# Kernel tuning notes

Measured on AMD Instinct MI355X. Metric: run time of the kernel, lower is better.

The kernel has to match this reference:

```python
"""One inference step of a 4-layer hybrid autoregressive decoder trunk, run for a prompt group and a sample group that share one set of weights.

Layer pattern: even layers = HGRN2 gated linear recurrence (mixer A) and native sparse attention (mixer B) as parallel head groups, with one combined input projection and one output projection. Odd layers = chunked gMLP spatial gating (mixer C). Every layer is followed by a squared-ReLU MLP. Pre-RMSNorm, plain residual adds, final RMSNorm, NoPE.

Inputs
  x_prompt      (BATCH, SEQ, D_MODEL)                         prompt tokens, positions 0..SEQ-1
  x_sample      (DEC_BATCH, DEC_SEQ, D_MODEL)                 new tokens, positions PAST_LEN..PAST_LEN+DEC_SEQ-1
  cache_cmp_kv  (N_AB, N_POOL, PAGE_SIZE, 2, N_KV_B, HD_B)    paged raw K/V rows, NSA compressed branch
  cache_sel_kv  (N_AB, N_POOL, PAGE_SIZE, 2, N_KV_B, HD_B)    paged raw K/V rows, NSA selected branch
  state_win_kv  (N_AB, DEC_BATCH, min(WINDOW, PAST_LEN), 2, N_KV_B, HD_B)  sliding-window K/V buffer
  state_hgrn    (N_AB, DEC_BATCH, H_A, DK_A, DV_A)            HGRN2 recurrent states
  page_table    (DEC_BATCH, N_PAGES) int32, with N_PAGES = PAST_LEN // PAGE_SIZE
  followed by the weights.

Returns (y_prompt, y_sample, new_cmp_prompt, new_cmp_sample, new_sel_prompt, new_sel_sample,
         new_win_prompt, new_win_sample, new_hgrn_prompt, new_hgrn_sample, new_chunk_v_sample)
  y_prompt           (BATCH, SEQ, D_MODEL)
  y_sample           (DEC_BATCH, DEC_SEQ, D_MODEL)
  new_cmp_prompt     (N_AB, BATCH, SEQ, 2, N_KV_B, HD_B)          rows to append to cache_cmp_kv
  new_cmp_sample     (N_AB, DEC_BATCH, DEC_SEQ, 2, N_KV_B, HD_B)
  new_sel_prompt     (N_AB, BATCH, SEQ, 2, N_KV_B, HD_B)          rows to append to cache_sel_kv
  new_sel_sample     (N_AB, DEC_BATCH, DEC_SEQ, 2, N_KV_B, HD_B)
  new_win_prompt     (N_AB, BATCH, min(WINDOW, SEQ), 2, N_KV_B, HD_B)
  new_win_sample     (N_AB, DEC_BATCH, min(WINDOW, PAST_LEN), 2, N_KV_B, HD_B)
  new_hgrn_prompt    (N_AB, BATCH, H_A, DK_A, DV_A)
  new_hgrn_sample    (N_AB, DEC_BATCH, H_A, DK_A, DV_A)
  new_chunk_v_sample (N_C, DEC_BATCH, DEC_SEQ, D_C)               gMLP v rows of the new open chunk
"""
import jax, jax.numpy as jnp
from jax import lax

D_MODEL = 1024
BATCH = 4
SEQ = 4096
DEPTH = 4
DEC_BATCH = 32
DEC_SEQ = 1
PAST_LEN = 8192
PAGE_SIZE = 128

N_AB = (DEPTH + 1) // 2
N_C = DEPTH // 2
D_A = D_MODEL // 2
DK_A = 128
H_A = D_A // DK_A
DV_A = D_A // H_A
CHUNK_A = 64
D_B = D_MODEL // 2
HD_B = 64
H_B = D_B // HD_B
N_KV_B = 2
REP_B = H_B // N_KV_B
CMP_BLOCK = 32
CMP_STRIDE = 16
CMP_HIDDEN = 2 * HD_B
SEL_BLOCK = 64
N_SEL = 16
N_LOCAL = 2
WINDOW = 512
WIN_BLOCK = 128
QB_SEL = 64
D_C = D_MODEL
CHUNK_C = 128
G_C = 8
GC_DIM = D_C // G_C
D_FF = 4 * D_MODEL
A_COLS = 4 * D_A
KV_COLS = 2 * N_KV_B * HD_B
B_COLS = D_B + 3 * KV_COLS + 3 * H_B
AB_COLS = A_COLS + B_COLS
ATT_SCALE = HD_B ** -0.5
EPS = 1e-6
BIG = 1e6


def rmsnorm(x, g):
    xf = x.astype(jnp.float32)
    y = xf * lax.rsqrt(jnp.mean(xf * xf, axis=-1, keepdims=True) + EPS)
    return (y * g.astype(jnp.float32)).astype(x.dtype)


def layernorm(x, g, b):
    xf = x.astype(jnp.float32)
    mu = jnp.mean(xf, axis=-1, keepdims=True)
    var = jnp.mean(jnp.square(xf - mu), axis=-1, keepdims=True)
    y = (xf - mu) * lax.rsqrt(var + EPS) * g.astype(jnp.float32) + b.astype(jnp.float32)
    return y.astype(x.dtype)


def masked_softmax(s, mask):
    s = jnp.where(mask, s.astype(jnp.float32), -jnp.inf)
    m = jnp.max(s, axis=-1, keepdims=True)
    m = jnp.where(jnp.isfinite(m), m, 0.0)
    e = jnp.exp(s - m)
    return e / jnp.maximum(jnp.sum(e, axis=-1, keepdims=True), 1e-30)


def ffn(h, w1, w2):
    return jnp.square(jax.nn.relu(h @ w1)) @ w2


def hgrn2_chunked(q, k, v, logf, s0):
    B, T, H = q.shape[:3]
    c = min(CHUNK_A, T)
    pad = (-T) % c
    nc = (T + pad) // c

    def prep(a):
        a = jnp.pad(a.astype(jnp.float32), ((0, 0), (0, pad), (0, 0), (0, 0)))
        return a.reshape(B, nc, c, H, a.shape[-1]).transpose(1, 0, 3, 2, 4)

    qc, kc, vc, fc = prep(q), prep(k), prep(v), prep(logf)
    causal = jnp.tril(jnp.ones((c, c), dtype=bool))

    def step(S, inp):
        qi, ki, vi, fi = inp
        b = jnp.cumsum(fi, axis=2)
        o_inter = jnp.einsum('bhtd,bhde->bhte', qi * jnp.exp(b), S)
        diff = b[:, :, :, None, :] - b[:, :, None, :, :]
        decay = jnp.exp(jnp.where(causal[:, :, None], diff, -jnp.inf))
        att = jnp.einsum('bhtd,bhsd,bhtsd->bhts', qi, ki, decay)
        o = o_inter + jnp.einsum('bhts,bhse->bhte', att, vi)
        b_last = b[:, :, -1:, :]
        S = jnp.exp(b_last[:, :, 0, :, None]) * S + jnp.einsum('bhsd,bhse->bhde', ki * jnp.exp(b_last - b), vi)
        return S, o

    S, o = lax.scan(step, s0.astype(jnp.float32), (qc, kc, vc, fc))
    o = o.transpose(1, 0, 3, 2, 4).reshape(B, nc * c, H, v.shape[-1])[:, :T]
    return o, S


def hgrn2_mixer(za, s0, lb, norm_g):
    B, T = za.shape[:2]
    q, f, i, g = jnp.split(za.astype(jnp.float32), 4, axis=-1)
    lbf = lb.astype(jnp.float32)
    fgate = lbf + (1.0 - lbf) * jax.nn.sigmoid(f)
    heads = lambda a: a.reshape(B, T, H_A, -1)
    o, S = hgrn2_chunked(heads(jax.nn.silu(q)), heads(1.0 - fgate), heads(i), heads(jnp.log(fgate)), s0)
    o = rmsnorm(o, norm_g) * heads(jax.nn.silu(g))
    return o.reshape(B, T, D_A), S


def split_ab(z):
    B, T = z.shape[:2]
    o = A_COLS
    za = z[..., :o]
    q = z[..., o:o + D_B].reshape(B, T, N_KV_B, REP_B, HD_B)
    o += D_B
    kv_cmp = z[..., o:o + KV_COLS].reshape(B, T, 2, N_KV_B, HD_B)
    o += KV_COLS
    kv_sel = z[..., o:o + KV_COLS].reshape(B, T, 2, N_KV_B, HD_B)
    o += KV_COLS
    kv_win = z[..., o:o + KV_COLS].reshape(B, T, 2, N_KV_B, HD_B)
    o += KV_COLS
    gates = jax.nn.sigmoid(z[..., o:].astype(jnp.float32)).reshape(B, T, N_KV_B, REP_B, 3)
    return za, q, kv_cmp, kv_sel, kv_win, gates


def compress_blocks(kv, pe, w1, w2):
    B, L = kv.shape[:2]
    nseg = L // CMP_STRIDE
    r = CMP_BLOCK // CMP_STRIDE
    n_cmp = nseg - r + 1
    segs = kv[:, :nseg * CMP_STRIDE].reshape(B, nseg, CMP_STRIDE, 2, N_KV_B, HD_B)
    blocks = jnp.concatenate([segs[:, j:j + n_cmp] for j in range(r)], axis=2)
    blocks = blocks + pe.transpose(1, 0, 2)[:, :, None, :]
    flat = blocks.transpose(0, 1, 3, 4, 2, 5).reshape(B, n_cmp, 2, N_KV_B, CMP_BLOCK * HD_B)
    hid = jax.nn.gelu(jnp.einsum('bnkgf,kfh->bnkgh', flat, w1))
    return jnp.einsum('bnkgh,khd->bnkgd', hid, w2)


def nsa_cmp_sel(q, kv_cmp, kv_sel, q_pos, pe, w1, w2):
    B, T = q.shape[:2]
    L = kv_cmp.shape[1]
    qf = q.astype(jnp.float32)
    kc = compress_blocks(kv_cmp, pe, w1, w2).astype(jnp.float32)
    n_cmp = kc.shape[1]
    cstart = jnp.arange(n_cmp) * CMP_STRIDE
    cmask = (cstart + CMP_BLOCK - 1)[None, :] <= q_pos[:, None]
    s = jnp.einsum('btgrd,bngd->bgrtn', qf, kc[:, :, 0]) * ATT_SCALE
    p = masked_softmax(s, cmask)
    o_cmp = jnp.einsum('bgrtn,bngd->btgrd', p, kc[:, :, 1])
    n_sel = -(-L // SEL_BLOCK)
    sstart = jnp.arange(n_sel) * SEL_BLOCK
    overlap = ((cstart[:, None] < sstart[None, :] + SEL_BLOCK) &
               (cstart[:, None] + CMP_BLOCK > sstart[None, :])).astype(jnp.float32)
    imp = jnp.einsum('bgrtn,nj->bgtj', p, overlap)
    pad = n_sel * SEL_BLOCK - L
    ks = jnp.pad(kv_sel.astype(jnp.float32), ((0, 0), (0, pad), (0, 0), (0, 0), (0, 0)))
    ks = ks.reshape(B, n_sel, SEL_BLOCK, 2, N_KV_B, HD_B).transpose(0, 4, 1, 2, 3, 5)
    k_top = min(N_SEL, n_sel)
    qb = QB_SEL if T % QB_SEL == 0 else T
    nqb = T // qb
    bi = jnp.arange(B)[:, None, None, None]
    gi = jnp.arange(N_KV_B)[None, :, None, None]
    jsel = jnp.arange(n_sel)

    def sel_block(args):
        qi, impi, posi = args
        cur = posi // SEL_BLOCK
        valid = jsel[None, :] <= cur[:, None]
        dist = cur[:, None] - jsel[None, :]
        forced = (jsel[None, :] == 0) | ((dist >= 0) & (dist < N_LOCAL))
        rank = jnp.where(valid, impi + BIG * forced.astype(jnp.float32), -BIG)
        _, idx = lax.top_k(rank, k_top)
        kvg = ks[bi, gi, idx].reshape(B, N_KV_B, qb, k_top * SEL_BLOCK, 2, HD_B)
        kpos = idx[..., None] * SEL_BLOCK + jnp.arange(SEL_BLOCK)
        kmask = (kpos <= posi[None, None, :, None, None]).reshape(B, N_KV_B, qb, k_top * SEL_BLOCK)
        sc = jnp.einsum('btgrd,bgtkd->bgrtk', qi, kvg[..., 0, :]) * ATT_SCALE
        pr = masked_softmax(sc, kmask[:, :, None])
        return jnp.einsum('bgrtk,bgtkd->btgrd', pr, kvg[..., 1, :])

    q_blocks = qf.reshape(B, nqb, qb, N_KV_B, REP_B, HD_B).transpose(1, 0, 2, 3, 4, 5)
    imp_blocks = imp.reshape(B, N_KV_B, nqb, qb, n_sel).transpose(2, 0, 1, 3, 4)
    o_sel = lax.map(sel_block, (q_blocks, imp_blocks, q_pos.reshape(nqb, qb)))
    o_sel = o_sel.transpose(1, 0, 2, 3, 4, 5).reshape(B, T, N_KV_B, REP_B, HD_B)
    return o_cmp, o_sel


def window_attn_prompt(q, kv):
    B, S = q.shape[:2]
    nb = S // WIN_BLOCK
    nback = WINDOW // WIN_BLOCK
    kb_len = (nback + 1) * WIN_BLOCK
    kvp = jnp.pad(kv.astype(jnp.float32), ((0, 0), (WINDOW, 0), (0, 0), (0, 0), (0, 0)))
    band = jnp.concatenate([kvp[:, j * WIN_BLOCK:j * WIN_BLOCK + S].reshape(B, nb, WIN_BLOCK, 2, N_KV_B, HD_B)
                            for j in range(nback + 1)], axis=2)
    qpos = jnp.arange(S).reshape(nb, WIN_BLOCK)
    kpos = jnp.arange(nb)[:, None] * WIN_BLOCK - WINDOW + jnp.arange(kb_len)[None, :]
    d = qpos[:, :, None] - kpos[:, None, :]
    mask = (kpos[:, None, :] >= 0) & (d >= 0) & (d < WINDOW)
    qblk = q.astype(jnp.float32).reshape(B, nb, WIN_BLOCK, N_KV_B, REP_B, HD_B)
    s = jnp.einsum('bctgrd,bckgd->bcgrtk', qblk, band[:, :, :, 0]) * ATT_SCALE
    p = masked_softmax(s, mask[None, :, None, None])
    o = jnp.einsum('bcgrtk,bckgd->bctgrd', p, band[:, :, :, 1])
    return o.reshape(B, S, N_KV_B, REP_B, HD_B)


def window_attn_dense(q, kv, q_pos, k_pos):
    d = q_pos[:, None] - k_pos[None, :]
    mask = (d >= 0) & (d < WINDOW)
    kvf = kv.astype(jnp.float32)
    s = jnp.einsum('btgrd,bkgd->bgrtk', q.astype(jnp.float32), kvf[:, :, 0]) * ATT_SCALE
    p = masked_softmax(s, mask)
    return jnp.einsum('bgrtk,bkgd->btgrd', p, kvf[:, :, 1])


def merge_ab(o_a, o_cmp, o_sel, o_win, gates, w_out, dtype):
    B, T = o_a.shape[:2]
    o_b = gates[..., 0:1] * o_cmp + gates[..., 1:2] * o_sel + gates[..., 2:3] * o_win
    o = jnp.concatenate([o_a.astype(dtype), o_b.reshape(B, T, D_B).astype(dtype)], axis=-1)
    return o @ w_out


def ab_prompt(h, w_in, w_out, lb, hnorm, pe, w1, w2):
    B, S = h.shape[:2]
    za, q, kv_cmp, kv_sel, kv_win, gates = split_ab(h @ w_in)
    o_a, s_fin = hgrn2_mixer(za, jnp.zeros((B, H_A, DK_A, DV_A), jnp.float32), lb, hnorm)
    o_cmp, o_sel = nsa_cmp_sel(q, kv_cmp, kv_sel, jnp.arange(S), pe, w1, w2)
    o_win = window_attn_prompt(q, kv_win)
    out = merge_ab(o_a, o_cmp, o_sel, o_win, gates, w_out, h.dtype)
    return out, kv_cmp, kv_sel, kv_win[:, S - min(WINDOW, S):], s_fin


def gather_pages(cache, page_table):
    rows = cache[page_table]
    return rows.reshape(rows.shape[0], -1, *rows.shape[3:])


def ab_sample(h, page_table, cache_cmp, cache_sel, win_buf, s_hgrn, w_in, w_out, lb, hnorm, pe, w1, w2):
    T = h.shape[1]
    za, q, kv_cmp, kv_sel, kv_win, gates = split_ab(h @ w_in)
    o_a, s_new = hgrn2_mixer(za, s_hgrn, lb, hnorm)
    full_cmp = jnp.concatenate([gather_pages(cache_cmp, page_table).astype(kv_cmp.dtype), kv_cmp], axis=1)
    full_sel = jnp.concatenate([gather_pages(cache_sel, page_table).astype(kv_sel.dtype), kv_sel], axis=1)
    q_pos = PAST_LEN + jnp.arange(T)
    o_cmp, o_sel = nsa_cmp_sel(q, full_cmp, full_sel, q_pos, pe, w1, w2)
    w_buf = win_buf.shape[1]
    kv_w = jnp.concatenate([win_buf.astype(kv_win.dtype), kv_win], axis=1)
    k_pos = PAST_LEN - w_buf + jnp.arange(w_buf + T)
    o_win = window_attn_dense(q, kv_w, q_pos, k_pos)
    out = merge_ab(o_a, o_cmp, o_sel, o_win, gates, w_out, h.dtype)
    return out, kv_cmp, kv_sel, kv_w[:, T:], s_new


def chunk_mlp(h, w_in, ln_g, ln_b, w_s, b_s, w_out):
    B, T = h.shape[:2]
    z = jax.nn.gelu(h @ w_in)
    u, v = jnp.split(z, 2, axis=-1)
    v = layernorm(v, ln_g, ln_b)
    c = min(CHUNK_C, T)
    pad = (-T) % c
    vv = jnp.pad(v, ((0, 0), (0, pad), (0, 0))).reshape(B, (T + pad) // c, c, G_C, GC_DIM)
    ws = jnp.tril(w_s[:, :c, :c])
    mix = jnp.einsum('gts,bnsgc->bntgc', ws, vv) + b_s[:, :c].T[None, None, :, :, None]
    mix = mix.reshape(B, T + pad, D_C)[:, :T]
    return (u * mix) @ w_out, v


def setup_inputs(seed: int = 0) -> dict:
    key = jax.random.key(seed)
    ks = jax.random.split(key, 32)
    nrm = lambda k, shape, scale: jax.random.normal(k, shape, jnp.float32) * scale
    n_pages = PAST_LEN // PAGE_SIZE
    n_pool = (DEC_BATCH * n_pages * 5) // 4
    w_buf = min(WINDOW, PAST_LEN)
    page_table = jax.random.permutation(ks[0], n_pool)[:DEC_BATCH * n_pages].reshape(DEC_BATCH, n_pages).astype(jnp.int32)
    return {
        "x_prompt": nrm(ks[1], (BATCH, SEQ, D_MODEL), 1.0),
        "x_sample": nrm(ks[2], (DEC_BATCH, DEC_SEQ, D_MODEL), 1.0),
        "cache_cmp_kv": nrm(ks[3], (N_AB, n_pool, PAGE_SIZE, 2, N_KV_B, HD_B), 1.0),
        "cache_sel_kv": nrm(ks[4], (N_AB, n_pool, PAGE_SIZE, 2, N_KV_B, HD_B), 1.0),
        "state_win_kv": nrm(ks[5], (N_AB, DEC_BATCH, w_buf, 2, N_KV_B, HD_B), 1.0),
        "state_hgrn": nrm(ks[6], (N_AB, DEC_BATCH, H_A, DK_A, DV_A), 0.5),
        "page_table": page_table,
        "norm_mix": 1.0 + nrm(ks[7], (DEPTH, D_MODEL), 0.1),
        "norm_ffn": 1.0 + nrm(ks[8], (DEPTH, D_MODEL), 0.1),
        "norm_final": 1.0 + nrm(ks[9], (D_MODEL,), 0.1),
        "w_in_ab": nrm(ks[10], (N_AB, D_MODEL, AB_COLS), D_MODEL ** -0.5),
        "w_out_ab": nrm(ks[11], (N_AB, D_A + D_B, D_MODEL), (D_A + D_B) ** -0.5),
        "hgrn_lower_bounds": nrm(ks[12], (N_AB, D_A), 0.5),
        "hgrn_norm": 1.0 + nrm(ks[13], (N_AB, DV_A), 0.1),
        "cmp_pe": nrm(ks[14], (N_AB, 2, CMP_BLOCK, HD_B), 0.1),
        "cmp_w1": nrm(ks[15], (N_AB, 2, CMP_BLOCK * HD_B, CMP_HIDDEN), (CMP_BLOCK * HD_B) ** -0.5),
        "cmp_w2": nrm(ks[16], (N_AB, 2, CMP_HIDDEN, HD_B), CMP_HIDDEN ** -0.5),
        "w_in_c": nrm(ks[17], (N_C, D_MODEL, 2 * D_C), D_MODEL ** -0.5),
        "ln_c_g": 1.0 + nrm(ks[18], (N_C, D_C), 0.1),
        "ln_c_b": nrm(ks[19], (N_C, D_C), 0.1),
        "w_s": nrm(ks[20], (N_C, G_C, CHUNK_C, CHUNK_C), CHUNK_C ** -0.5),
        "b_s": 1.0 + nrm(ks[21], (N_C, G_C, CHUNK_C), 0.1),
        "w_out_c": nrm(ks[22], (N_C, D_C, D_MODEL), D_C ** -0.5),
        "w_ffn1": nrm(ks[23], (DEPTH, D_MODEL, D_FF), D_MODEL ** -0.5),
        "w_ffn2": nrm(ks[24], (DEPTH, D_FF, D_MODEL), D_FF ** -0.5),
    }


def reference(x_prompt, x_sample, cache_cmp_kv, cache_sel_kv, state_win_kv, state_hgrn, page_table,
              norm_mix, norm_ffn, norm_final, w_in_ab, w_out_ab, hgrn_lower_bounds, hgrn_norm,
              cmp_pe, cmp_w1, cmp_w2, w_in_c, ln_c_g, ln_c_b, w_s, b_s, w_out_c, w_ffn1, w_ffn2):
    lbs = jax.nn.softmax(hgrn_lower_bounds.astype(jnp.float32), axis=0)
    lbs = jnp.cumsum(lbs, axis=0) - lbs[0:1]
    hp, hs = x_prompt, x_sample
    cmp_p, cmp_s, sel_p, sel_s, win_p, win_s, hg_p, hg_s, cv_s = [], [], [], [], [], [], [], [], []
    for layer in range(DEPTH):
        j = layer // 2
        hpn = rmsnorm(hp, norm_mix[layer])
        hsn = rmsnorm(hs, norm_mix[layer])
        if layer % 2 == 0:
            op, kc, ksl, kw, st = ab_prompt(hpn, w_in_ab[j], w_out_ab[j], lbs[j], hgrn_norm[j],
                                            cmp_pe[j], cmp_w1[j], cmp_w2[j])
            cmp_p.append(kc); sel_p.append(ksl); win_p.append(kw); hg_p.append(st)
            osm, kc, ksl, kw, st = ab_sample(hsn, page_table, cache_cmp_kv[j], cache_sel_kv[j], state_win_kv[j],
                                             state_hgrn[j], w_in_ab[j], w_out_ab[j], lbs[j], hgrn_norm[j],
                                             cmp_pe[j], cmp_w1[j], cmp_w2[j])
            cmp_s.append(kc); sel_s.append(ksl); win_s.append(kw); hg_s.append(st)
        else:
            op, _ = chunk_mlp(hpn, w_in_c[j], ln_c_g[j], ln_c_b[j], w_s[j], b_s[j], w_out_c[j])
            osm, v_new = chunk_mlp(hsn, w_in_c[j], ln_c_g[j], ln_c_b[j], w_s[j], b_s[j], w_out_c[j])
            cv_s.append(v_new)
        hp = hp + op.astype(hp.dtype)
        hs = hs + osm.astype(hs.dtype)
        hp = hp + ffn(rmsnorm(hp, norm_ffn[layer]), w_ffn1[layer], w_ffn2[layer])
        hs = hs + ffn(rmsnorm(hs, norm_ffn[layer]), w_ffn1[layer], w_ffn2[layer])
    y_prompt = rmsnorm(hp, norm_final)
    y_sample = rmsnorm(hs, norm_final)
    return (y_prompt, y_sample, jnp.stack(cmp_p), jnp.stack(cmp_s), jnp.stack(sel_p), jnp.stack(sel_s),
            jnp.stack(win_p), jnp.stack(win_s), jnp.stack(hg_p), jnp.stack(hg_s), jnp.stack(cv_s))
```

## Files before the change

kernel.hip:

```cpp
#include <hip/hip_runtime.h>
#include <cstdio>
#include <cstdint>

#ifndef MK_ONE_LAUNCH
#define MK_ONE_LAUNCH 1
#endif

#define DI __device__ __forceinline__
#define LAS __attribute__((address_space(3)))
#define GAS __attribute__((address_space(1)))
typedef unsigned short bf16;
typedef short bf16x8 __attribute__((ext_vector_type(8)));
typedef short s16x4 __attribute__((ext_vector_type(4)));
typedef float f32x4 __attribute__((ext_vector_type(4)));
typedef float f32x2 __attribute__((ext_vector_type(2)));
typedef unsigned u32x4 __attribute__((ext_vector_type(4)));
typedef unsigned u32x2 __attribute__((ext_vector_type(2)));
typedef unsigned long long u64;

constexpr int D = 1024, BATCH = 4, SEQ = 4096, MP = BATCH * SEQ, DB = 32, PAST = 8192, NPAGES = 64, NPOOL = 2560;
constexpr int ABC = 3352, ABP = 3584, FF = 4096;
constexpr float EPS = 1e-6f;
constexpr int C_Q = 0, C_F = 512, C_I = 1024, C_G = 1536, C_QB = 2048, C_CMP = 2560, C_SEL = 2816, C_WIN = 3072, C_GATE = 3328;

constexpr size_t O_YP = 0, O_YS = 16777216, O_CMP_P = O_YS + 32768, O_CMP_S = O_CMP_P + 8388608, O_SEL_P = O_CMP_S + 16384, O_SEL_S = O_SEL_P + 8388608,
                 O_WIN_P = O_SEL_S + 16384, O_WIN_S = O_WIN_P + 1048576, O_HG_P = O_WIN_S + 8388608, O_HG_S = O_HG_P + 524288, O_CV_S = O_HG_S + 4194304, O_END = O_CV_S + 65536;

constexpr size_t MiB = 1u << 20;
constexpr size_t WS_CTL = 0, CTL_ZERO_BYTES = 1 * MiB;
constexpr size_t WS_WINAB = 2 * MiB, WS_WOUTAB = 16 * MiB, WS_WINC = 20 * MiB, WS_WOUTC = 28 * MiB, WS_WF1 = 32 * MiB, WS_WF2 = 64 * MiB, WS_WC1 = 96 * MiB, WS_WC2 = 98 * MiB,
                 WS_TRIL = 99 * MiB, WS_SMALL = 100 * MiB, WS_HP = 104 * MiB, WS_HB = 168 * MiB, WS_SSQ = 200 * MiB, WS_VSTAT = 201 * MiB, WS_ZB = 204 * MiB, WS_HFF = 316 * MiB,
                 WS_OC = 444 * MiB, WS_LT = 476 * MiB, WS_DL = 540 * MiB, WS_KCP = 541 * MiB, WS_KCS = 542 * MiB, WS_SMP = 558 * MiB, WS_END = 560 * MiB, WS_DUMMY = 560 * MiB;
constexpr size_t WS_MSK = WS_SMALL + 1 * MiB;
constexpr size_t SMP_HS = 0, SMP_ZS = 128 * 1024, SMP_OCS = 576 * 1024, SMP_HFFS = 704 * 1024, SMP_UVS = 1216 * 1024, SMP_HSB = 1472 * 1024;

constexpr int LDS_BYTES = 163840;
constexpr int MISC_OFF = LDS_BYTES - 64;

DI unsigned pk2(float lo, float hi) { typedef __bf16 bf2 __attribute__((ext_vector_type(2))); f32x2 v = {lo, hi}; bf2 b = __builtin_convertvector(v, bf2); return __builtin_bit_cast(unsigned, b); }
DI bf16 f2bf(float x) { return (bf16)(pk2(x, 0.f) & 0xffffu); }
DI float bf2f(bf16 h) { return __uint_as_float((unsigned)h << 16); }
DI float bflo(unsigned u) { return __uint_as_float(u << 16); }
DI float bfhi(unsigned u) { return __uint_as_float(u & 0xffff0000u); }
DI float sigmoidf_(float x) { return __builtin_amdgcn_rcpf(1.f + __expf(-x)); }
DI float siluf_(float x) { return x * __builtin_amdgcn_rcpf(1.f + __expf(-x)); }
DI float gelu_tanh(float x) { const float u = 0.7978845608028654f * (x + 0.044715f * x * x * x); return x * __builtin_amdgcn_rcpf(1.f + __expf(-2.f * u)); }
DI float wave_sum(float v) {
#pragma unroll
    for (int o = 1; o < 64; o <<= 1) v += __shfl_xor(v, o);
    return v;
}
DI float wave_max(float v) {
#pragma unroll
    for (int o = 1; o < 64; o <<= 1) v = fmaxf(v, __shfl_xor(v, o));
    return v;
}
DI float fmax2(float a, float b) { float r; asm("v_max_f32 %0, %1, %2" : "=v"(r) : "v"(a), "v"(b)); return r; }
DI float fmax3(float a, float b, float c) { float r; asm("v_max3_f32 %0, %1, %2, %3" : "=v"(r) : "v"(a), "v"(b), "v"(c)); return r; }
DI float quad_max(float v) {
    auto a = __builtin_amdgcn_permlane16_swap(__float_as_uint(v), __float_as_uint(v), false, false); v = fmax2(__uint_as_float(a[0]), __uint_as_float(a[1]));
    auto b = __builtin_amdgcn_permlane32_swap(__float_as_uint(v), __float_as_uint(v), false, false); return fmax2(__uint_as_float(b[0]), __uint_as_float(b[1]));
}
DI float quad_sum(float v) {
    auto a = __builtin_amdgcn_permlane16_swap(__float_as_uint(v), __float_as_uint(v), false, false); v = __uint_as_float(a[0]) + __uint_as_float(a[1]);
    auto b = __builtin_amdgcn_permlane32_swap(__float_as_uint(v), __float_as_uint(v), false, false); return __uint_as_float(b[0]) + __uint_as_float(b[1]);
}
DI bf16x8 pack8(f32x4 a, f32x4 b) { u32x4 p; p.x = pk2(a.x, a.y); p.y = pk2(a.z, a.w); p.z = pk2(b.x, b.y); p.w = pk2(b.z, b.w); return __builtin_bit_cast(bf16x8, p); }
DI int otid() { int t = threadIdx.x; asm volatile("" : "+v"(t)); return t; }
#define MFMA16(a, b, c) __builtin_amdgcn_mfma_f32_16x16x32_bf16((a), (b), (c), 0, 0, 0)
DI s16x4 vtr(const bf16* p) { return __builtin_bit_cast(s16x4, __builtin_amdgcn_ds_read_tr16_b64_v4i16((LAS s16x4*)(LAS char*)p)); }
DI bf16x8 tr_frag(const bf16* img, int stride, int k0, int c0, int r16, int quad) {
    const bf16* p = img + (k0 + quad * 8 + (r16 >> 2)) * stride + c0 + (r16 & 3) * 4;
    const s16x4 lo = vtr(p), hi = vtr(p + 4 * stride);
    return __builtin_shufflevector(lo, hi, 0, 1, 2, 3, 4, 5, 6, 7);
}

namespace pg8 {
#define PG8_LAS __attribute__((address_space(3)))
constexpr int BM = 256, BK = 64, HALF = 128, HTB = HALF * BK * 2, STAGE_BYTES = 8 * HTB, NXCD = 8, WGM = 4;
__host__ __device__ __forceinline__ int lds_byte(int r, int c) { const int st = (r >> 4) * 2 + (c >> 5), rr = r & 15, cc = c & 31, ob = rr * 64 + cc * 2; return st * 1024 + (ob ^ (((ob >> 9) & 1) << 5)); }
__host__ __device__ __forceinline__ void stage_rc(int b, int& R, int& C) { const int st = b / 1024, sb = b % 1024, swz = sb ^ (((sb >> 9) & 1) << 5); R = (st >> 1) * 16 + swz / 64; C = (st & 1) * 32 + (swz % 64) / 2; }
__host__ __device__ __forceinline__ int perm32(int rho) { const int n = rho >> 4, i = rho & 15; return 8 * (i >> 2) + 4 * n + (i & 3); }
struct Unit { int pm, pn; };
struct Gemm { const bf16* A; const bf16* Bt; int M, N, K; };
struct StaticOrder {
    int nM, nN, nwg, G, c, wgm;
    __host__ __device__ void init(int M, int N, int G_, int c_, int wgm_ = WGM) { nM = M / BM; nN = N / BM; nwg = nM * nN; G = G_; c = c_; wgm = wgm_; }
    __host__ __device__ bool next(int i, Unit& u) const {
        const long L = (long)i * G + c; if (L >= nwg) return false;
        int wgid = (int)L; { const int q = nwg / NXCD, r = nwg % NXCD, xcd = wgid % NXCD, off = wgid / NXCD; wgid = (xcd < r ? xcd * (q + 1) : r * (q + 1) + (xcd - r) * q) + off; }
        const int nig = wgm * nN, gid = wgid / nig, fm = gid * wgm, gsz = (nM - fm) < wgm ? (nM - fm) : wgm;
        u.pm = fm + ((wgid % nig) % gsz); u.pn = (wgid % nig) / gsz; return true;
    }
    __device__ __forceinline__ void a_ready(const Unit&) const {}
    __device__ __forceinline__ void done(const Unit&) const {}
};
template <class Epi, class Sched, bool ALIGN_EPI = false, bool SP2 = false>
__device__ __forceinline__ void gemm_phase(PG8_LAS unsigned char* lds, const Gemm g, const Sched& S, const Epi& E) {
    const int tid = otid(), wid = __builtin_amdgcn_readfirstlane(tid >> 6), lane = tid & 63, wr = wid >> 2, wc = wid & 3, fr = lane & 15, fq = lane >> 4;
    const int K = g.K, nt = K / BK;
    unsigned voffA[2], voffB[2];
#pragma unroll
    for (int i = 0; i < 2; ++i) { int R, C; stage_rc(tid * 16 + i * 8192, R, C); const int Rb = Epi::PERM ? ((R & ~31) + perm32(R & 31)) : R;
        voffA[i] = (unsigned)(R * K + C) * 2u; voffB[i] = (unsigned)(Rb * K + C) * 2u; }
    const size_t kstep = (size_t)(BK * 2);
    const size_t hstep = (size_t)HALF * K * 2;
    const size_t tstep = 2 * hstep;
    const unsigned ldsw = (unsigned)wid * 1024u;
    const int aoff = lds_byte(wr * 64 + fr, fq * 8), boff = lds_byte(wc * 32 + fr, fq * 8);
#define PG8_SA(b, h) (((b) * 2 + (h)) * HTB)
#define PG8_SB(b, h) ((4 + (b) * 2 + (h)) * HTB)
#define PG8_STAGE(bufoff, gbase, voff) do { _Pragma("unroll") for (int _i = 0; _i < 2; ++_i) \
        __builtin_amdgcn_global_load_lds((const unsigned*)((const char*)(gbase) + (voff)[_i]), (PG8_LAS unsigned*)(lds + (bufoff) + ldsw + _i * 8192), 16, 0, 0); } while (0)
#define PG8_LDA(dst, b, h) do { _Pragma("unroll") for (int m = 0; m < 4; ++m) _Pragma("unroll") for (int k = 0; k < 2; ++k) dst[m][k] = *(const PG8_LAS bf16x8*)(lds + PG8_SA(b, h) + aoff + m * 2048 + k * 1024); } while (0)
#define PG8_LDB(dst, b, h) do { _Pragma("unroll") for (int n = 0; n < 2; ++n) _Pragma("unroll") for (int k = 0; k < 2; ++k) dst[n][k] = *(const PG8_LAS bf16x8*)(lds + PG8_SB(b, h) + boff + n * 2048 + k * 1024); } while (0)
#define PG8_MMA(ai, bj, At, Bt) do { __builtin_amdgcn_s_setprio(1); _Pragma("unroll") for (int m = 0; m < 4; ++m) _Pragma("unroll") for (int n = 0; n < 2; ++n) _Pragma("unroll") for (int k = 0; k < 2; ++k) \
        acc[ai][bj][m][n] = __builtin_amdgcn_mfma_f32_16x16x32_bf16(Bt[n][k], At[m][k], acc[ai][bj][m][n], 0, 0, 0); __builtin_amdgcn_s_setprio(0); } while (0)
#define PG8_WAIT_V(n) asm volatile("s_waitcnt vmcnt(" #n ")" ::: "memory")
#define PG8_WAIT_L(n) asm volatile("s_waitcnt lgkmcnt(" #n ")" ::: "memory")
#define PG8_BAR __builtin_amdgcn_s_barrier()
#define PG8_SCHED __builtin_amdgcn_sched_barrier(0)
    Unit cur, nxt; int ui = 0;
    if (!S.next(0, cur)) return;
    f32x4 acc[2][2][4][2];
#pragma unroll
    for (int a = 0; a < 2; ++a)
#pragma unroll
        for (int b = 0; b < 2; ++b)
#pragma unroll
            for (int m = 0; m < 4; ++m)
#pragma unroll
                for (int n = 0; n < 2; ++n) acc[a][b][m][n] = (f32x4){0.f, 0.f, 0.f, 0.f};
    bf16x8 At[4][2], B0[2][2], B1[2][2];
    const char* cA = (const char*)g.A + (size_t)cur.pm * tstep; const char* cB = (const char*)g.Bt + (size_t)cur.pn * tstep;
    S.a_ready(cur);
    if constexpr (SP2) {
        PG8_STAGE(PG8_SB(0, 0), cB, voffB); PG8_STAGE(PG8_SB(0, 1), cB + hstep, voffB); PG8_STAGE(PG8_SA(0, 0), cA, voffA); PG8_STAGE(PG8_SA(0, 1), cA + hstep, voffA);
        if (wr == 1) PG8_BAR;
        PG8_WAIT_V(2); PG8_BAR;
        PG8_STAGE(PG8_SB(1, 0), cB + kstep, voffB); PG8_STAGE(PG8_SA(1, 0), cA + kstep, voffA); PG8_STAGE(PG8_SB(1, 1), cB + hstep + kstep, voffB);
        PG8_WAIT_V(6); PG8_BAR;
    } else {
        PG8_STAGE(PG8_SB(0, 0), cB, voffB); PG8_STAGE(PG8_SA(0, 0), cA, voffA); PG8_STAGE(PG8_SB(0, 1), cB + hstep, voffB); PG8_STAGE(PG8_SA(0, 1), cA + hstep, voffA);
        if (wr == 1) PG8_BAR;
        PG8_WAIT_V(4); PG8_BAR;
        PG8_STAGE(PG8_SB(1, 0), cB + kstep, voffB); PG8_STAGE(PG8_SA(1, 0), cA + kstep, voffA); PG8_STAGE(PG8_SB(1, 1), cB + hstep + kstep, voffB);
        PG8_WAIT_V(6); PG8_BAR;
    }
    for (;;) {
        const bool has_next = S.next(ui + 1, nxt);
        const char* nA = has_next ? (const char*)g.A + (size_t)nxt.pm * tstep : cA; const char* nB = has_next ? (const char*)g.Bt + (size_t)nxt.pn * tstep : cB;
        for (int t = 0; t < nt; t += 2) {
            const bool last = (t == nt - 2);
            const char* a1 = cA + (size_t)(t + 1) * kstep;
            const char* a2 = last ? nA : cA + (size_t)(t + 2) * kstep; const char* b2 = last ? nB : cB + (size_t)(t + 2) * kstep;
            const char* a3 = a2 + kstep; const char* b3 = b2 + kstep;
            if (last && has_next) S.a_ready(nxt);
            if constexpr (SP2) {
            PG8_LDB(B0, 0, 0); PG8_LDB(B1, 0, 1); PG8_SCHED; PG8_LDA(At, 0, 0); PG8_STAGE(PG8_SA(1, 1), a1 + hstep, voffA);
            PG8_WAIT_V(8); PG8_WAIT_L(0); PG8_BAR; PG8_MMA(0, 0, At, B0); PG8_MMA(0, 1, At, B1); PG8_BAR; PG8_SCHED;
            PG8_LDA(At, 0, 1); PG8_STAGE(PG8_SB(0, 0), b2, voffB); PG8_STAGE(PG8_SB(0, 1), b2 + hstep, voffB); PG8_STAGE(PG8_SA(0, 0), a2, voffA);
            PG8_WAIT_V(8); PG8_WAIT_L(0); PG8_BAR; PG8_MMA(1, 0, At, B0); PG8_MMA(1, 1, At, B1); PG8_BAR; PG8_SCHED;
            PG8_LDB(B0, 1, 0); PG8_LDB(B1, 1, 1); PG8_SCHED; PG8_LDA(At, 1, 0); PG8_STAGE(PG8_SA(0, 1), a2 + hstep, voffA);
            PG8_WAIT_V(8); PG8_WAIT_L(0); PG8_BAR; PG8_MMA(0, 0, At, B0); PG8_MMA(0, 1, At, B1); PG8_BAR; PG8_SCHED;
            PG8_LDA(At, 1, 1); PG8_STAGE(PG8_SB(1, 0), b3, voffB); PG8_STAGE(PG8_SB(1, 1), b3 + hstep, voffB); PG8_STAGE(PG8_SA(1, 0), a3, voffA);
            PG8_WAIT_V(8); PG8_WAIT_L(0); PG8_BAR; PG8_MMA(1, 0, At, B0); PG8_MMA(1, 1, At, B1); PG8_BAR; PG8_SCHED;
            } else {
            PG8_LDB(B0, 0, 0); PG8_SCHED; PG8_LDA(At, 0, 0); PG8_STAGE(PG8_SA(1, 1), a1 + hstep, voffA);
            PG8_WAIT_L(8); PG8_BAR; PG8_WAIT_L(0); PG8_MMA(0, 0, At, B0); PG8_BAR; PG8_SCHED;
            PG8_LDB(B1, 0, 1); PG8_STAGE(PG8_SB(0, 0), b2, voffB);
            PG8_BAR; PG8_WAIT_L(0); PG8_MMA(0, 1, At, B1); PG8_BAR;
            PG8_LDA(At, 0, 1); PG8_STAGE(PG8_SA(0, 0), a2, voffA);
            PG8_BAR; PG8_WAIT_L(0); PG8_MMA(1, 0, At, B0); PG8_BAR; PG8_SCHED;
            PG8_STAGE(PG8_SB(0, 1), b2 + hstep, voffB);
            PG8_WAIT_V(6); PG8_BAR; PG8_MMA(1, 1, At, B1); PG8_BAR;
            PG8_LDB(B0, 1, 0); PG8_SCHED; PG8_LDA(At, 1, 0); PG8_STAGE(PG8_SA(0, 1), a2 + hstep, voffA);
            PG8_WAIT_L(8); PG8_BAR; PG8_WAIT_L(0); PG8_MMA(0, 0, At, B0); PG8_BAR; PG8_SCHED;
            PG8_LDB(B1, 1, 1); PG8_STAGE(PG8_SB(1, 0), b3, voffB);
            PG8_BAR; PG8_WAIT_L(0); PG8_MMA(0, 1, At, B1); PG8_BAR;
            PG8_LDA(At, 1, 1); PG8_STAGE(PG8_SA(1, 0), a3, voffA);
            PG8_BAR; PG8_WAIT_L(0); PG8_MMA(1, 0, At, B0); PG8_BAR; PG8_SCHED;
            PG8_STAGE(PG8_SB(1, 1), b3 + hstep, voffB);
            PG8_WAIT_V(6); PG8_BAR; PG8_MMA(1, 1, At, B1); PG8_BAR;
            }
        }
        if constexpr (ALIGN_EPI) { if (wr == 0) PG8_BAR; }
        if constexpr (!Epi::AFTER_DRAIN) { E(acc, cur, wr, wc, fr, fq); S.done(cur); }
        if (!has_next) break;
#pragma unroll
        for (int a = 0; a < 2; ++a)
#pragma unroll
            for (int b = 0; b < 2; ++b)
#pragma unroll
                for (int m = 0; m < 4; ++m)
#pragma unroll
                    for (int n = 0; n < 2; ++n) acc[a][b][m][n] = (f32x4){0.f, 0.f, 0.f, 0.f};
        cur = nxt; cA = nA; cB = nB; ++ui;
        if constexpr (ALIGN_EPI) { if (wr == 1) PG8_BAR; }
    }
    PG8_WAIT_V(0);
    if constexpr (!ALIGN_EPI) { if (wr == 0) PG8_BAR; }
    PG8_BAR;
#undef PG8_SA
#undef PG8_SB
#undef PG8_STAGE
#undef PG8_LDA
#undef PG8_LDB
#undef PG8_MMA
#undef PG8_WAIT_V
#undef PG8_WAIT_L
#undef PG8_BAR
#undef PG8_SCHED
}
}
using pg8::Unit;

DI float row_rstd16(const float* ssq, int row, int fq) {
    const f32x4 a = *(const f32x4*)(ssq + (size_t)row * 16 + fq * 4);
    const float s = quad_sum((a.x + a.y) + (a.z + a.w));
    return rsqrtf(s * (1.f / 1024.f) + EPS);
}
struct EpiInAB {
    static constexpr bool PERM = true, AFTER_DRAIN = false;
    bf16* zb; const float* ssq; float* o_cmp; float* o_sel; float* o_win;
    DI void operator()(const f32x4 (&acc)[2][2][4][2], const Unit& u, int wr, int wc, int fr, int fq) const {
#pragma unroll
        for (int ai = 0; ai < 2; ++ai)
#pragma unroll
            for (int m = 0; m < 4; ++m) {
                const int row = u.pm * 256 + ai * 128 + wr * 64 + m * 16 + fr; const float rs = row_rstd16(ssq, row, fq);
#pragma unroll
                for (int bj = 0; bj < 2; ++bj) {
                    const int cl = bj * 128 + wc * 32 + fq * 8, col = u.pn * 256 + cl;
                    const f32x4 v0 = acc[ai][bj][m][0] * rs, v1 = acc[ai][bj][m][1] * rs;
                    u32x4 w; w.x = pk2(v0[0], v0[1]); w.y = pk2(v0[2], v0[3]); w.z = pk2(v1[0], v1[1]); w.w = pk2(v1[2], v1[3]);
                    *(u32x4*)(zb + (size_t)row * ABP + col) = w;
                    if (u.pn == 10) { float* o = o_cmp + (size_t)row * 256 + cl; *(f32x4*)o = v0; *(f32x4*)(o + 4) = v1; }
                    else if (u.pn == 11) { float* o = o_sel + (size_t)row * 256 + cl; *(f32x4*)o = v0; *(f32x4*)(o + 4) = v1; }
                    else if (u.pn == 12) { const int t = row & 4095, b = row >> 12; if (t >= SEQ - 512) { float* o = o_win + ((size_t)b * 512 + (t - (SEQ - 512))) * 256 + cl; *(f32x4*)o = v0; *(f32x4*)(o + 4) = v1; } }
                }
            }
    }
};
struct EpiResid {
    static constexpr bool PERM = true, AFTER_DRAIN = false;
    const bf16* res; bf16* hb; float* ssq;
    DI void operator()(const f32x4 (&acc)[2][2][4][2], const Unit& u, int wr, int wc, int fr, int fq) const {
#pragma unroll
        for (int ai = 0; ai < 2; ++ai)
#pragma unroll
            for (int m = 0; m < 4; ++m) {
                const int row = u.pm * 256 + ai * 128 + wr * 64 + m * 16 + fr; float ss = 0.f;
#pragma unroll
                for (int bj = 0; bj < 2; ++bj) {
                    const int col = u.pn * 256 + bj * 128 + wc * 32 + fq * 8; const size_t o = (size_t)row * D + col;
                    const u32x4 r8 = *(const u32x4*)(res + o);
                    const f32x4 v0 = acc[ai][bj][m][0] + (f32x4){bflo(r8.x), bfhi(r8.x), bflo(r8.y), bfhi(r8.y)}, v1 = acc[ai][bj][m][1] + (f32x4){bflo(r8.z), bfhi(r8.z), bflo(r8.w), bfhi(r8.w)};
                    u32x4 w; w.x = pk2(v0[0], v0[1]); w.y = pk2(v0[2], v0[3]); w.z = pk2(v1[0], v1[1]); w.w = pk2(v1[2], v1[3]);
                    *(u32x4*)(hb + o) = w;
                    ss += (v0[0] * v0[0] + v0[1] * v0[1]) + (v0[2] * v0[2] + v0[3] * v0[3]) + (v1[0] * v1[0] + v1[1] * v1[1]) + (v1[2] * v1[2] + v1[3] * v1[3]);
                }
                ss = quad_sum(ss);
                if (fq == 0) ssq[(size_t)row * 16 + u.pn * 4 + wc] = ss;
            }
    }
};
struct EpiFFN1 {
    static constexpr bool PERM = true, AFTER_DRAIN = false;
    bf16* hff; const float* ssq;
    DI void operator()(const f32x4 (&acc)[2][2][4][2], const Unit& u, int wr, int wc, int fr, int fq) const {
#pragma unroll
        for (int ai = 0; ai < 2; ++ai)
#pragma unroll
            for (int m = 0; m < 4; ++m) {
                const int row = u.pm * 256 + ai * 128 + wr * 64 + m * 16 + fr; const float rs = row_rstd16(ssq, row, fq);
#pragma unroll
                for (int bj = 0; bj < 2; ++bj) {
                    const int col = u.pn * 256 + bj * 128 + wc * 32 + fq * 8;
                    f32x4 v0 = acc[ai][bj][m][0] * rs, v1 = acc[ai][bj][m][1] * rs;
#pragma unroll
                    for (int i = 0; i < 4; ++i) { const float a = fmaxf(v0[i], 0.f), b = fmaxf(v1[i], 0.f); v0[i] = a * a; v1[i] = b * b; }
                    u32x4 w; w.x = pk2(v0[0], v0[1]); w.y = pk2(v0[2], v0[3]); w.z = pk2(v1[0], v1[1]); w.w = pk2(v1[2], v1[3]);
                    *(u32x4*)(hff + (size_t)row * FF + col) = w;
                }
            }
    }
};
struct EpiInC {
    static constexpr bool PERM = true, AFTER_DRAIN = false;
    bf16* ub; bf16* vb; const float* ssq; float* vstat;
    DI void operator()(const f32x4 (&acc)[2][2][4][2], const Unit& u, int wr, int wc, int fr, int fq) const {
        const bool isv = u.pn >= 4; bf16* dst = isv ? vb : ub; const int pn = isv ? u.pn - 4 : u.pn;
#pragma unroll
        for (int ai = 0; ai < 2; ++ai)
#pragma unroll
            for (int m = 0; m < 4; ++m) {
                const int row = u.pm * 256 + ai * 128 + wr * 64 + m * 16 + fr; const float rs = row_rstd16(ssq, row, fq); float s1 = 0.f, s2 = 0.f;
#pragma unroll
                for (int bj = 0; bj < 2; ++bj) {
                    const int col = pn * 256 + bj * 128 + wc * 32 + fq * 8;
                    f32x4 v0 = acc[ai][bj][m][0] * rs, v1 = acc[ai][bj][m][1] * rs;
#pragma unroll
                    for (int i = 0; i < 4; ++i) { v0[i] = gelu_tanh(v0[i]); v1[i] = gelu_tanh(v1[i]); s1 += v0[i] + v1[i]; s2 += v0[i] * v0[i] + v1[i] * v1[i]; }
                    u32x4 w; w.x = pk2(v0[0], v0[1]); w.y = pk2(v0[2], v0[3]); w.z = pk2(v1[0], v1[1]); w.w = pk2(v1[2], v1[3]);
                    *(u32x4*)(dst + (size_t)row * D + col) = w;
                }
                if (isv) { s1 = quad_sum(s1); s2 = quad_sum(s2);
                    if (fq == 0) *(f32x2*)(vstat + ((size_t)row * 16 + pn * 4 + wc) * 2) = (f32x2){s1, s2}; }
            }
    }
};

DI unsigned* ctl_words();
DI void publish_count(int idx) {
    asm volatile("s_waitcnt vmcnt(0)" ::: "memory");
    __syncthreads();
    if (threadIdx.x == 0) { __builtin_amdgcn_fence(__ATOMIC_RELEASE, "agent"); asm volatile("s_waitcnt vmcnt(0)" ::: "memory");
        __hip_atomic_fetch_add(ctl_words() + 4096 + 64 * idx, 1u, __ATOMIC_RELAXED, __HIP_MEMORY_SCOPE_AGENT); }
}
DI void wait_count(int idx, unsigned n) {
    if (threadIdx.x == 0) { unsigned* c = ctl_words() + 4096 + 64 * idx; unsigned sp = 0;
        while (__hip_atomic_load(c, __ATOMIC_RELAXED, __HIP_MEMORY_SCOPE_AGENT) < n) { __builtin_amdgcn_s_sleep(2); if (++sp > (1u << 22)) break; }
        __builtin_amdgcn_fence(__ATOMIC_ACQUIRE, "agent"); asm volatile("s_waitcnt vmcnt(0)" ::: "memory"); }
    __syncthreads();
}
DI float dot8sq(bf16x8 x) { const u32x4 u = __builtin_bit_cast(u32x4, x); float s = 0.f;
#pragma unroll
    for (int i = 0; i < 4; ++i) { const float a = bflo(u[i]), b = bfhi(u[i]); s += a * a + b * b; }
    return s; }
template <bool NORM, int KS, class Epi>
DI void skinny_gemm(unsigned char* lds, const bf16* A, int lda, const bf16* Wt, int N, int bid, int G, const Epi& E) {
    constexpr int K = KS * 32 * 8;
    float* red = (float*)lds; float* sred = red + 8 * 2 * 64 * 4;
    const int tid = otid(), wave = tid >> 6, lane = tid & 63, r16 = lane & 15, quad = lane >> 4, ksl = KS * 32;
    for (int task = bid; task < (N >> 4); task += G) {
        const int n0 = task * 16;
        f32x4 acc0 = {0.f, 0.f, 0.f, 0.f}, acc1 = {0.f, 0.f, 0.f, 0.f}; float ss0 = 0.f, ss1 = 0.f;
        const bf16* wrow = Wt + (size_t)(n0 + r16) * K + wave * ksl + quad * 8;
        const bf16* a0 = A + (size_t)r16 * lda + wave * ksl + quad * 8; const bf16* a1 = a0 + (size_t)16 * lda;
#pragma unroll
        for (int k0 = 0; k0 < KS; k0 += 8) {
            constexpr int NB = (KS < 8) ? KS : 8;
            bf16x8 bq[NB], x0[NB], x1[NB];
#pragma unroll
            for (int u = 0; u < NB; ++u) { bq[u] = *(const bf16x8*)(wrow + (k0 + u) * 32); x0[u] = *(const bf16x8*)(a0 + (k0 + u) * 32); x1[u] = *(const bf16x8*)(a1 + (k0 + u) * 32); }
#pragma unroll
            for (int u = 0; u < NB; ++u) { if (NORM) { ss0 += dot8sq(x0[u]); ss1 += dot8sq(x1[u]); } acc0 = MFMA16(x0[u], bq[u], acc0); acc1 = MFMA16(x1[u], bq[u], acc1); }
        }
        if (NORM) { ss0 = quad_sum(ss0); ss1 = quad_sum(ss1); if (quad == 0) { sred[wave * 32 + r16] = ss0; sred[wave * 32 + 16 + r16] = ss1; } }
        *(f32x4*)(red + ((wave * 2 + 0) * 64 + lane) * 4) = acc0; *(f32x4*)(red + ((wave * 2 + 1) * 64 + lane) * 4) = acc1;
        __syncthreads();
        if (tid < 128) {
            const int rt = tid >> 6, l = tid & 63; f32x4 s = {0.f, 0.f, 0.f, 0.f};
#pragma unroll
            for (int w = 0; w < 8; ++w) s += *(const f32x4*)(red + ((w * 2 + rt) * 64 + l) * 4);
#pragma unroll
            for (int i = 0; i < 4; ++i) { const int row = rt * 16 + (l >> 4) * 4 + i, col = n0 + (l & 15); float sc = 1.f;
                if (NORM) { float q = 0.f;
#pragma unroll
                    for (int w = 0; w < 8; ++w) q += sred[w * 32 + row];
                    sc = rsqrtf(q / (float)K + EPS); }
                E(row, col, s[i] * sc); }
        }
        __syncthreads();
    }
}
struct SEpiInAB { float* zs; float* o_cmp; float* o_sel;
    DI void operator()(int row, int col, float v) const { zs[row * ABP + col] = v; if (col >= C_CMP && col < C_SEL) o_cmp[row * 256 + col - C_CMP] = v; else if (col >= C_SEL && col < C_WIN) o_sel[row * 256 + col - C_SEL] = v; } };
struct SEpiResid { float* hs; bf16* hsb; DI void operator()(int row, int col, float v) const { const float r = hs[row * D + col] + v; hs[row * D + col] = r; hsb[row * D + col] = f2bf(r); } };
struct SEpiFFN1 { bf16* h; DI void operator()(int row, int col, float v) const { const float a = fmaxf(v, 0.f); h[row * FF + col] = f2bf(a * a); } };
struct SEpiInC { float* uv; DI void operator()(int row, int col, float v) const { uv[row * 2048 + col] = gelu_tanh(v); } };

#define XB_TMO      128
#define XB_XCNT(j)  (256  + 64 * (j))
#define XB_XSUB(j)  (1280 + 64 * (j))
#define XB_XGEN(j)  (2304 + 64 * (j))
#define XB_TOP      3328
#define XB_TOPGEN   3392
#define XCD_BAR_WORDS 3456
#define XB_SPIN_CAP (1u << 18)
__device__ __forceinline__ unsigned xb_ld(unsigned* p)              { return __hip_atomic_load(p, __ATOMIC_RELAXED, __HIP_MEMORY_SCOPE_AGENT); }
__device__ __forceinline__ unsigned xb_add(unsigned* p, unsigned v) { return __hip_atomic_fetch_add(p, v, __ATOMIC_RELAXED, __HIP_MEMORY_SCOPE_AGENT); }
__device__ __forceinline__ unsigned xb_xcc_id() { return (unsigned)__builtin_amdgcn_s_getreg((3 << 11) | 20) & 0xFu; }
#define XB_SPIN(cond, bar) do { unsigned _sp = 0; while (cond) { __builtin_amdgcn_s_sleep(1); \
    if ((++_sp & 255u) == 0u) { if (xb_ld(&(bar)[XB_TMO])) break; if (_sp > XB_SPIN_CAP) { atomicAdd(&(bar)[XB_TMO], 1u); break; } } } } while (0)
struct XcdBarrier { unsigned* bar; unsigned x; volatile LAS unsigned* st; };
__device__ __forceinline__ XcdBarrier xcd_barrier_post(unsigned* bar, volatile LAS unsigned* st) {
    XcdBarrier b; b.bar = bar; b.x = xb_xcc_id(); b.st = st;
    if (threadIdx.x == 0) (void)xb_add(&bar[XB_XCNT(b.x)], 1u);
    return b;
}
__device__ __forceinline__ void xcd_barrier_complete(unsigned* bar, unsigned x, unsigned& nloc, unsigned& nx) {
    const unsigned G = gridDim.x * gridDim.y * gridDim.z;
    unsigned sum, cnt, mine, sp = 0u;
    for (;;) {
        sum = 0u; cnt = 0u; mine = 0u;
#pragma unroll
        for (unsigned j = 0; j < 16; ++j) { const unsigned c = xb_ld(&bar[XB_XCNT(j)]); sum += c; cnt += (c > 0u) ? 1u : 0u; mine = (j == x) ? c : mine; }
        if (sum == G) break;
        __builtin_amdgcn_s_sleep(1);
        if ((++sp & 255u) == 0u) { if (xb_ld(&bar[XB_TMO])) break; if (sp > XB_SPIN_CAP) { atomicAdd(&bar[XB_TMO], 1u); break; } }
    }
    nloc = mine > 0u ? mine : 1u; nx = cnt > 0u ? cnt : 1u;
}
__device__ __forceinline__ void xcd_barrier(const XcdBarrier& b) {
    asm volatile("s_waitcnt vmcnt(0)" ::: "memory");
    __syncthreads();
    if (threadIdx.x == 0) {
        unsigned* bar = b.bar;
        __builtin_amdgcn_s_waitcnt(0);
        unsigned nloc = b.st[0], nx = b.st[1];
        if (nloc == 0u) { xcd_barrier_complete(bar, b.x, nloc, nx); b.st[0] = nloc; b.st[1] = nx; }
        const unsigned old = xb_add(&bar[XB_XSUB(b.x)], 1u);
        const unsigned gen = old / nloc;
        if (old + 1u == (gen + 1u) * nloc) {
            __builtin_amdgcn_fence(__ATOMIC_RELEASE, "agent");
            asm volatile("s_waitcnt vmcnt(0)" ::: "memory");
            const unsigned og = xb_add(&bar[XB_TOP], 1u);
            const unsigned tg = og / nx;
            if (og + 1u == (tg + 1u) * nx) xb_add(&bar[XB_TOPGEN], 1u);
            else XB_SPIN(xb_ld(&bar[XB_TOPGEN]) == tg, bar);
            __builtin_amdgcn_fence(__ATOMIC_ACQUIRE, "agent");
            xb_add(&bar[XB_XGEN(b.x)], 1u);
            asm volatile("s_waitcnt vmcnt(0)" ::: "memory");
        } else {
            XB_SPIN(xb_ld(&bar[XB_XGEN(b.x)]) == gen, bar);
            __builtin_amdgcn_fence(__ATOMIC_ACQUIRE, "agent");
            asm volatile("s_waitcnt vmcnt(0)" ::: "memory");
        }
    }
    __syncthreads();
}

DI void transpose_item(const float* W, int K, int N, bf16* WT, const float* gain, float* scr, int item, int nblk, int lane) {
    const int kb = item / nblk, nb = item % nblk, k0 = 64 * kb, n0 = 64 * nb;
    const int kr = lane >> 4, nc = (lane & 15) * 4; const bool ok = (n0 + nc) < N;
    f32x4 v[16];
#pragma unroll
    for (int i = 0; i < 16; ++i) v[i] = ok ? *(const f32x4*)(W + (size_t)(k0 + 4 * i + kr) * N + n0 + nc) : (f32x4){0.f, 0.f, 0.f, 0.f};
#pragma unroll
    for (int i = 0; i < 16; ++i) { const int kk = 4 * i + kr; f32x4 x = v[i]; if (gain) x = x * gain[k0 + kk]; *(f32x4*)(scr + kk * 68 + nc) = x; }
    asm volatile("s_waitcnt lgkmcnt(0)" ::: "memory");
    const int c = lane & 7;
#pragma unroll
    for (int j = 0; j < 8; ++j) { const int nn = (lane >> 3) + 8 * j; const float* s = scr + (8 * c) * 68 + nn;
        u32x4 o; o.x = pk2(s[0 * 68], s[1 * 68]); o.y = pk2(s[2 * 68], s[3 * 68]); o.z = pk2(s[4 * 68], s[5 * 68]); o.w = pk2(s[6 * 68], s[7 * 68]);
        *(u32x4*)(WT + (size_t)(n0 + nn) * K + k0 + 8 * c) = o; }
    asm volatile("s_waitcnt lgkmcnt(0)" ::: "memory");
}

struct Args { const void* in[25]; float* out; unsigned char* ws; int ph_lo, ph_hi; };
struct Ptrs {
    const float *x_prompt, *x_sample, *cache_cmp, *cache_sel, *state_win, *state_hgrn; const int* page_table;
    const float *norm_mix, *norm_ffn, *norm_final, *w_in_ab, *w_out_ab, *hgrn_lb, *hgrn_norm, *cmp_pe, *cmp_w1, *cmp_w2, *w_in_c, *ln_c_g, *ln_c_b, *w_s, *b_s, *w_out_c, *w_ffn1, *w_ffn2;
    float* out; unsigned char* ws;
};
typedef const __attribute__((address_space(4))) Args* KArgs;
DI Ptrs get_ptrs() {
    KArgs a = (KArgs)__builtin_amdgcn_kernarg_segment_ptr(); asm volatile("" : "+s"(a));
    Ptrs P;
    P.x_prompt = (const float*)a->in[0]; P.x_sample = (const float*)a->in[1]; P.cache_cmp = (const float*)a->in[2]; P.cache_sel = (const float*)a->in[3];
    P.state_win = (const float*)a->in[4]; P.state_hgrn = (const float*)a->in[5]; P.page_table = (const int*)a->in[6];
    P.norm_mix = (const float*)a->in[7]; P.norm_ffn = (const float*)a->in[8]; P.norm_final = (const float*)a->in[9]; P.w_in_ab = (const float*)a->in[10]; P.w_out_ab = (const float*)a->in[11];
    P.hgrn_lb = (const float*)a->in[12]; P.hgrn_norm = (const float*)a->in[13]; P.cmp_pe = (const float*)a->in[14]; P.cmp_w1 = (const float*)a->in[15]; P.cmp_w2 = (const float*)a->in[16];
    P.w_in_c = (const float*)a->in[17]; P.ln_c_g = (const float*)a->in[18]; P.ln_c_b = (const float*)a->in[19]; P.w_s = (const float*)a->in[20]; P.b_s = (const float*)a->in[21];
    P.w_out_c = (const float*)a->in[22]; P.w_ffn1 = (const float*)a->in[23]; P.w_ffn2 = (const float*)a->in[24]; P.out = a->out; P.ws = a->ws;
    return P;
}

DI unsigned* ctl_words() { return (unsigned*)(get_ptrs().ws + WS_CTL); }
DI void prologue(unsigned char* lds, int bid, int G) {
    const Ptrs P = get_ptrs();
    const int tid = otid(), wave = tid >> 6, lane = tid & 63;
    float* scr = (float*)lds + wave * (64 * 68);
    const int gw = bid * 8 + wave, NGW = G * 8;
    unsigned char* ws = P.ws;
    for (int t = bid; t < 128; t += G) {
        const int q = t >> 5, part = t & 31;
        float* part_l = (float*)lds + 8 * 64 * 68;
        const float* pe = P.cmp_pe + (size_t)q * 2048 + part * 64 + wave * 8; const float* w1 = P.cmp_w1 + ((size_t)q * 2048 + part * 64 + wave * 8) * 128;
        float a0 = 0.f, a1 = 0.f;
#pragma unroll
        for (int f = 0; f < 8; ++f) { const float p = pe[f]; a0 += p * w1[(size_t)f * 128 + lane]; a1 += p * w1[(size_t)f * 128 + 64 + lane]; }
        part_l[wave * 128 + lane] = a0; part_l[wave * 128 + 64 + lane] = a1;
        __syncthreads();
        if (tid < 128) { float s = 0.f; for (int w = 0; w < 8; ++w) s += part_l[w * 128 + tid]; ((float*)(ws + WS_SMALL + 8192))[(size_t)t * 128 + tid] = s; }
        publish_count(980 + q);
    }
    constexpr int I_INAB = 16 * 56, I_OUTAB = 16 * 16, I_INC = 16 * 32, I_OUTC = 16 * 16, I_F1 = 16 * 64, I_F2 = 64 * 16, I_C1 = 32 * 2, I_C2 = 2 * 1;
    constexpr int NITEMS = 2 * (I_INAB + I_OUTAB + I_INC + I_OUTC) + 4 * (I_F1 + I_F2) + 4 * I_C1;
    for (int it = gw; it < NITEMS; it += NGW) {
        int r = it;
        if (r < 4 * I_F1) { const int l = r / I_F1; transpose_item(P.w_ffn1 + (size_t)l * D * FF, D, FF, (bf16*)(ws + WS_WF1) + (size_t)l * FF * D, P.norm_ffn + l * D, scr, r % I_F1, 64, lane); continue; } r -= 4 * I_F1;
        if (r < 4 * I_F2) { const int l = r / I_F2; transpose_item(P.w_ffn2 + (size_t)l * FF * D, FF, D, (bf16*)(ws + WS_WF2) + (size_t)l * D * FF, nullptr, scr, r % I_F2, 16, lane); continue; } r -= 4 * I_F2;
        if (r < 2 * I_INAB) { const int j = r / I_INAB; transpose_item(P.w_in_ab + (size_t)j * D * ABC, D, ABC, (bf16*)(ws + WS_WINAB) + (size_t)j * ABP * D, P.norm_mix + (2 * j) * D, scr, r % I_INAB, 56, lane); continue; } r -= 2 * I_INAB;
        if (r < 2 * I_OUTAB) { const int j = r / I_OUTAB; transpose_item(P.w_out_ab + (size_t)j * D * D, D, D, (bf16*)(ws + WS_WOUTAB) + (size_t)j * D * D, nullptr, scr, r % I_OUTAB, 16, lane); continue; } r -= 2 * I_OUTAB;
        if (r < 2 * I_INC) { const int j = r / I_INC; transpose_item(P.w_in_c + (size_t)j * D * 2048, D, 2048, (bf16*)(ws + WS_WINC) + (size_t)j * 2048 * D, P.norm_mix + (2 * j + 1) * D, scr, r % I_INC, 32, lane); continue; } r -= 2 * I_INC;
        if (r < 2 * I_OUTC) { const int j = r / I_OUTC; transpose_item(P.w_out_c + (size_t)j * D * D, D, D, (bf16*)(ws + WS_WOUTC) + (size_t)j * D * D, nullptr, scr, r % I_OUTC, 16, lane); continue; } r -= 2 * I_OUTC;
        { const int q = r / I_C1; transpose_item(P.cmp_w1 + (size_t)q * 2048 * 128, 2048, 128, (bf16*)(ws + WS_WC1) + (size_t)q * 128 * 2048, nullptr, scr, r % I_C1, 2, lane); }
    }
    for (int r = (G - 1 - bid) * 8 + wave; r < 4 * I_C2; r += NGW) { const int q = r / I_C2; transpose_item(P.cmp_w2 + (size_t)q * 128 * 64, 128, 64, (bf16*)(ws + WS_WC2) + (size_t)q * 64 * 128, nullptr, scr, r % I_C2, 1, lane); }
    {
        bf16* hb = (bf16*)(ws + WS_HB); float* ssq = (float*)(ws + WS_SSQ);
        for (int m = gw; m < MP; m += NGW) {
            const f32x4* xr = (const f32x4*)(P.x_prompt + (size_t)m * D) + lane; float s = 0.f; u64* o8 = (u64*)(hb + (size_t)m * D) + lane;
#pragma unroll
            for (int j = 0; j < 4; ++j) { const f32x4 v = xr[64 * j]; s += (v.x * v.x + v.y * v.y) + (v.z * v.z + v.w * v.w); o8[64 * j] = (u64)pk2(v.x, v.y) | ((u64)pk2(v.z, v.w) << 32); }
            s = wave_sum(s);
            if (lane < 16) ssq[(size_t)m * 16 + lane] = (lane == 0) ? s : 0.f;
        }
    }
    { float* hs = (float*)(ws + WS_SMP + SMP_HS); bf16* hsb = (bf16*)(ws + WS_SMP + SMP_HSB); for (int i = bid * 512 + tid; i < DB * D; i += G * 512) { const float v = P.x_sample[i]; hs[i] = v; hsb[i] = f2bf(v); } }
    { float* lbs = (float*)(ws + WS_SMALL);
      for (int i = bid * 512 + tid; i < 512; i += G * 512) { const float a = P.hgrn_lb[i], b = P.hgrn_lb[512 + i], mx = fmaxf(a, b), ea = __expf(a - mx), eb = __expf(b - mx); lbs[i] = 0.f; lbs[512 + i] = eb / (ea + eb); } }
    { bf16* tr = (bf16*)(ws + WS_TRIL);
      for (int i = bid * 512 + tid; i < 2 * 8 * 128 * 128; i += G * 512) { const int s = i & 127, t = (i >> 7) & 127; tr[i] = (s <= t) ? f2bf(P.w_s[i]) : (bf16)0; } }
    {
        float* cb = (float*)(ws + WS_SMALL + 4096);
        for (int q = G - 2 - bid; q >= 0 && q < 4; q += G) {
            wait_count(980 + q, 32u);
            if (tid < 128) { const float* cbp = (const float*)(ws + WS_SMALL + 8192) + (size_t)q * 32 * 128 + tid; float s = 0.f;
#pragma unroll 8
                for (int p = 0; p < 32; ++p) s += __builtin_nontemporal_load(cbp + p * 128);
                cb[q * 128 + tid] = s; }
        }
    }
}

#ifndef CU_VAR
#define CU_VAR 0
#endif
template <bool SAMPLE>
DI void compress_unit(unsigned char* lds, int j, int b, int ub, int ncmp, int L, int kv_lo, int kv_hi) {
    const Ptrs P = get_ptrs();
    const int tid = otid(), wave = tid >> 6, lane = tid & 63, r16 = lane & 15, quad = lane >> 4;
    unsigned char* rowsL = lds; bf16* hid = (bf16*)(lds + 135168);
    int* pg = (int*)(lds + 135168 + 17408);
    const bf16* w1t = (const bf16*)(P.ws + WS_WC1) + (size_t)j * 2 * 128 * 2048; const bf16* w2t = (const bf16*)(P.ws + WS_WC2) + (size_t)j * 2 * 64 * 128;
    const float* cb = (const float*)(P.ws + WS_SMALL + 4096) + j * 256;
    const int n0 = ub * 32, row0 = n0 * 16;
    if (SAMPLE) { if (tid < 5) { const int pi = (row0 >> 7) + tid; pg[tid] = (pi < NPAGES) ? P.page_table[b * NPAGES + pi] : 0; } __syncthreads(); }
    for (int kv = kv_lo; kv < kv_hi; ++kv) {
        for (int rp_ = 0; rp_ < ((CU_VAR == 1 && SAMPLE) ? 2 : 1); ++rp_) {
            asm volatile("" ::: "memory");
            f32x4 fa[17], fc[17]; u32x4 w[17];
#pragma unroll
            for (int u = 0; u < 17; ++u) { const int idx = u * 512 + tid, row = idx >> 4, ch = idx & 15, sr = row0 + row; const bool ok = (u < 16 || tid < 256) && (sr < L);
                if (SAMPLE) { const float* src = P.cache_cmp + (((size_t)j * NPOOL + (ok ? pg[row >> 7] : 0)) * 128 + (sr & 127)) * 256 + kv * 128 + ch * 8;
                    fa[u] = ok ? *(const f32x4*)src : (f32x4){0.f, 0.f, 0.f, 0.f}; fc[u] = ok ? *(const f32x4*)(src + 4) : (f32x4){0.f, 0.f, 0.f, 0.f};
                } else w[u] = ok ? *(const u32x4*)((const bf16*)(P.ws + WS_ZB) + ((size_t)b * SEQ + sr) * ABP + C_CMP + kv * 128 + ch * 8) : (u32x4){0u, 0u, 0u, 0u}; }
#pragma unroll
            for (int u = 0; u < 17; ++u) { const int idx = u * 512 + tid, row = idx >> 4, ch = idx & 15;
                if (SAMPLE) { w[u].x = pk2(fa[u].x, fa[u].y); w[u].y = pk2(fa[u].z, fa[u].w); w[u].z = pk2(fc[u].x, fc[u].y); w[u].w = pk2(fc[u].z, fc[u].w); }
                if (u < 16 || tid < 256) *(u32x4*)(rowsL + row * 256 + ((ch ^ ((row >> 4) & 15)) << 4)) = w[u]; }
        }
        __syncthreads();
        f32x4 acc[2][2];
        for (int rp_ = 0; rp_ < ((CU_VAR == 2 && SAMPLE) ? 2 : 1); ++rp_) {
        asm volatile("" ::: "memory");
#pragma unroll
        for (int g = 0; g < 2; ++g) { acc[g][0] = (f32x4){0.f, 0.f, 0.f, 0.f}; acc[g][1] = (f32x4){0.f, 0.f, 0.f, 0.f}; }
        const bf16* wp = w1t + ((size_t)kv * 128 + wave * 16 + r16) * 2048 + quad * 8;
        bf16x8 bq[4][8];
#pragma unroll
        for (int pb_ = 0; pb_ < 3; ++pb_)
#pragma unroll
            for (int u = 0; u < 8; ++u) bq[pb_][u] = *(const bf16x8*)(wp + (pb_ * 8 + u) * 32);
#pragma unroll
        for (int bt8 = 0; bt8 < 8; ++bt8) {
            if (bt8 + 3 < 8) {
#pragma unroll
                for (int u = 0; u < 8; ++u) bq[(bt8 + 3) & 3][u] = *(const bf16x8*)(wp + ((bt8 + 3) * 8 + u) * 32); }
#pragma unroll
            for (int u = 0; u < 8; ++u) { const int ks = bt8 * 8 + u, r = ks >> 1, c0 = (ks & 1) * 4 + quad, sw = (r16 + (r >> 4)) & 15;
#pragma unroll
                for (int bt = 0; bt < 2; ++bt) { const int row = 256 * bt + 16 * r16 + r;
#pragma unroll
                    for (int g = 0; g < 2; ++g) { const bf16x8 a = *(const bf16x8*)(rowsL + row * 256 + (((g * 8 + c0) ^ sw) << 4)); acc[g][bt] = MFMA16(a, bq[bt8 & 3][u], acc[g][bt]); } } }
        }
        asm volatile("" : "+v"(acc[0][0]), "+v"(acc[0][1]), "+v"(acc[1][0]), "+v"(acc[1][1]));
        }
#pragma unroll
        for (int g = 0; g < 2; ++g)
#pragma unroll
            for (int bt = 0; bt < 2; ++bt)
#pragma unroll
                for (int i = 0; i < 4; ++i) { const int h = wave * 16 + r16; hid[(g * 32 + bt * 16 + quad * 4 + i) * 136 + h] = f2bf(gelu_tanh(acc[g][bt][i] + cb[kv * 128 + h])); }
        __syncthreads();
        { const int rt = wave >> 1, g2 = rt >> 1; f32x4 a2[2] = {{0.f, 0.f, 0.f, 0.f}, {0.f, 0.f, 0.f, 0.f}};
#pragma unroll
          for (int ks = 0; ks < 4; ++ks) { const bf16x8 a = *(const bf16x8*)(hid + (rt * 16 + r16) * 136 + ks * 32 + quad * 8);
#pragma unroll
              for (int x = 0; x < 2; ++x) { const int ct = (wave & 1) * 2 + x; const bf16x8 bfr = *(const bf16x8*)(w2t + ((size_t)kv * 64 + ct * 16 + r16) * 128 + ks * 32 + quad * 8); a2[x] = MFMA16(a, bfr, a2[x]); } }
#pragma unroll
          for (int x = 0; x < 2; ++x)
#pragma unroll
              for (int i = 0; i < 4; ++i) { const int n = n0 + (rt & 1) * 16 + quad * 4 + i, d = ((wave & 1) * 2 + x) * 16 + r16;
                  if (n < ncmp) { if (SAMPLE) ((float*)(P.ws + WS_KCS))[(((size_t)b * 512 + n) * 4 + kv * 2 + g2) * 64 + d] = a2[x][i];
                                  else ((bf16*)(P.ws + WS_KCP))[(((size_t)b * 256 + n) * 4 + kv * 2 + g2) * 64 + d] = f2bf(a2[x][i]); } }
        }
        __syncthreads();
    }
}

DI void hgrn_p1_unit(unsigned char* lds, int j, int b, int c, int h) {
    const Ptrs P = get_ptrs();
    const int tid = otid(), wave = tid >> 6, lane = tid & 63, r16 = lane & 15, quad = lane >> 4;
    float* bl = (float*)lds; float* kk = bl + 8192; bf16* Vr = (bf16*)(lds + 65536); bf16* KD = Vr + 64 * 144; float* tot = (float*)(lds + 65536 + 2 * 64 * 144 * 2);
    const bf16* zb = (const bf16*)(P.ws + WS_ZB) + ((size_t)b * SEQ + c * 64) * ABP; const float* lb = (const float*)(P.ws + WS_SMALL) + j * 512 + h * 128;
    const int unit = (b * 4 + h) * 64 + c;
    u32x4 f8[2], v8[2];
#pragma unroll
    for (int u = 0; u < 2; ++u) { const int idx = tid + 512 * u, t = idx >> 4, ch = idx & 15; f8[u] = *(const u32x4*)(zb + (size_t)t * ABP + C_F + h * 128 + ch * 8); v8[u] = *(const u32x4*)(zb + (size_t)t * ABP + C_I + h * 128 + ch * 8); }
#pragma unroll
    for (int u = 0; u < 2; ++u) { const int idx = tid + 512 * u, t = idx >> 4, ch = idx & 15;
#pragma unroll
        for (int i = 0; i < 4; ++i) { const unsigned fw = f8[u][i]; const int d = ch * 8 + 2 * i;
            { const float lbv = lb[d], fg = lbv + (1.f - lbv) * sigmoidf_(bflo(fw)); bl[t * 128 + d] = __logf(fg); kk[t * 128 + d] = 1.f - fg; }
            { const float lbv = lb[d + 1], fg = lbv + (1.f - lbv) * sigmoidf_(bfhi(fw)); bl[t * 128 + d + 1] = __logf(fg); kk[t * 128 + d + 1] = 1.f - fg; } }
        *(u32x4*)(Vr + t * 144 + ch * 8) = v8[u]; }
    __syncthreads();
    { const int seg = tid >> 7, d = tid & 127; float run = 0.f;
#pragma unroll
      for (int i = 0; i < 16; ++i) { run += bl[(seg * 16 + i) * 128 + d]; bl[(seg * 16 + i) * 128 + d] = run; }
      tot[seg * 128 + d] = run; }
    __syncthreads();
    for (int idx = tid; idx < 4096; idx += 512) { const int t = idx >> 6, d = (idx & 63) * 2, seg = t >> 4; float e0 = 0.f, e1 = 0.f;
        e0 = tot[seg * 128 + d] - bl[t * 128 + d]; e1 = tot[seg * 128 + d + 1] - bl[t * 128 + d + 1];
        for (int s = seg + 1; s < 4; ++s) { e0 += tot[s * 128 + d]; e1 += tot[s * 128 + d + 1]; }
        *(unsigned*)(KD + t * 144 + d) = pk2(kk[t * 128 + d] * __expf(e0), kk[t * 128 + d + 1] * __expf(e1)); }
    if (tid < 128) ((float*)(P.ws + WS_DL))[(size_t)unit * 128 + tid] = __expf((tot[tid] + tot[128 + tid]) + (tot[256 + tid] + tot[384 + tid]));
    __syncthreads();
    f32x4 acc[8];
#pragma unroll
    for (int nt = 0; nt < 8; ++nt) acc[nt] = (f32x4){0.f, 0.f, 0.f, 0.f};
#pragma unroll
    for (int ks = 0; ks < 2; ++ks) { const bf16x8 a = tr_frag(Vr, 144, ks * 32, wave * 16, r16, quad);
#pragma unroll
        for (int nt = 0; nt < 8; ++nt) { const bf16x8 bb = tr_frag(KD, 144, ks * 32, nt * 16, r16, quad); acc[nt] = MFMA16(a, bb, acc[nt]); } }
    float* LT = (float*)(P.ws + WS_LT) + (size_t)unit * 16384;
#pragma unroll
    for (int nt = 0; nt < 8; ++nt)
#pragma unroll
        for (int i = 0; i < 4; ++i) LT[(wave * 16 + quad * 4 + i) * 128 + nt * 16 + r16] = acc[nt][i];
    __syncthreads();
}
DI void hgrn_scan_item(int j, int item) {
    const Ptrs P = get_ptrs();
    float* LT = (float*)(P.ws + WS_LT); const float* DL = (const float*)(P.ws + WS_DL);
    { const int gi = item * 512 + otid();
        const int bh = gi >> 12, q4 = gi & 4095, e = q4 >> 5, d4 = (q4 & 31) * 4;
        float* p = LT + (size_t)bh * 64 * 16384 + q4 * 4; const float* dp = DL + (size_t)bh * 64 * 128 + d4;
        f32x4 S = {0.f, 0.f, 0.f, 0.f};
        for (int c0 = 0; c0 < 64; c0 += 16) {
            f32x4 Lv[16], dv[16];
#pragma unroll
            for (int u = 0; u < 16; ++u) { Lv[u] = *(const f32x4*)(p + (size_t)(c0 + u) * 16384); dv[u] = *(const f32x4*)(dp + (c0 + u) * 128); }
#pragma unroll
            for (int u = 0; u < 16; ++u) { *(f32x4*)(p + (size_t)(c0 + u) * 16384) = S; S = dv[u] * S + Lv[u]; }
        }
        float* o = P.out + O_HG_P + ((size_t)j * 16 + bh) * 16384;
#pragma unroll
        for (int i = 0; i < 4; ++i) o[(d4 + i) * 128 + e] = S[i];
    }
    asm volatile("s_waitcnt vmcnt(0)" ::: "memory");
    __syncthreads();
    if (threadIdx.x == 0) { __builtin_amdgcn_fence(__ATOMIC_RELEASE, "agent"); asm volatile("s_waitcnt vmcnt(0)" ::: "memory");
        __hip_atomic_fetch_add((unsigned*)(P.ws + WS_CTL) + 4096 + 64 * (120 + j), 1u, __ATOMIC_RELAXED, __HIP_MEMORY_SCOPE_AGENT); }
}
DI void scan_wait(int j) {
    const Ptrs P = get_ptrs();
    if (threadIdx.x == 0) { unsigned* c = (unsigned*)(P.ws + WS_CTL) + 4096 + 64 * (120 + j); unsigned sp = 0;
        while (__hip_atomic_load(c, __ATOMIC_RELAXED, __HIP_MEMORY_SCOPE_AGENT) < 128u) { __builtin_amdgcn_s_sleep(2); if (++sp > (1u << 22)) break; }
        __builtin_amdgcn_fence(__ATOMIC_ACQUIRE, "agent"); asm volatile("s_waitcnt vmcnt(0)" ::: "memory"); }
    __syncthreads();
}
DI void hgrn_p3_unit(unsigned char* lds, int j, int b, int c, int h) {
    const Ptrs P = get_ptrs();
    const int tid = otid(), wave = tid >> 6, lane = tid & 63, r16 = lane & 15, quad = lane >> 4;
    float* bl = (float*)lds; unsigned char* Sb = lds;
    bf16* Qt = (bf16*)(lds + 32768); bf16* Qh = Qt + 64 * 136; bf16* Kt = Qh + 64 * 136; bf16* Vr = Kt + 160 * 136; bf16* att = Vr + 64 * 144; float* tot = (float*)(att + 64 * 72);
    float* obuf = (float*)Kt;
    const bf16* zb = (const bf16*)(P.ws + WS_ZB) + ((size_t)b * SEQ + c * 64) * ABP; const float* lb = (const float*)(P.ws + WS_SMALL) + j * 512 + h * 128;
    const int unit = (b * 4 + h) * 64 + c;
    u32x4 f8[2], v8[2], q8[2];
#pragma unroll
    for (int u = 0; u < 2; ++u) { const int idx = tid + 512 * u, t = idx >> 4, ch = idx & 15; const bf16* zr = zb + (size_t)t * ABP + h * 128 + ch * 8;
        f8[u] = *(const u32x4*)(zr + C_F); v8[u] = *(const u32x4*)(zr + C_I); q8[u] = *(const u32x4*)(zr + C_Q); }
#pragma unroll
    for (int u = 0; u < 2; ++u) { const int idx = tid + 512 * u, t = idx >> 4, ch = idx & 15;
#pragma unroll
        for (int i = 0; i < 4; ++i) { const unsigned fw = f8[u][i]; const int d = ch * 8 + 2 * i;
            { const float lbv = lb[d]; bl[t * 128 + d] = __logf(lbv + (1.f - lbv) * sigmoidf_(bflo(fw))); }
            { const float lbv = lb[d + 1]; bl[t * 128 + d + 1] = __logf(lbv + (1.f - lbv) * sigmoidf_(bfhi(fw))); } }
        *(u32x4*)(Vr + t * 144 + ch * 8) = v8[u]; }
    __syncthreads();
    { const int seg = tid >> 7, d = tid & 127; float run = 0.f;
#pragma unroll
      for (int i = 0; i < 16; ++i) { run += bl[(seg * 16 + i) * 128 + d]; bl[(seg * 16 + i) * 128 + d] = run; }
      tot[seg * 128 + d] = run; }
    __syncthreads();
#pragma unroll
    for (int u = 0; u < 2; ++u) { const int idx = tid + 512 * u, t = idx >> 4, ch = idx & 15, I = t >> 4;
        u32x4 wqt, wqh; float kv_[8], ex[8], pre[8];
#pragma unroll
        for (int i = 0; i < 8; ++i) { const int d = ch * 8 + i; float p = 0.f; for (int s = 0; s < I; ++s) p += tot[s * 128 + d]; pre[i] = p; }
#pragma unroll
        for (int i = 0; i < 4; ++i) {
            const int d = ch * 8 + 2 * i; const float q0 = siluf_(bflo(q8[u][i])), q1 = siluf_(bfhi(q8[u][i]));
            const float b0 = bl[t * 128 + d], b1 = bl[t * 128 + d + 1], e0 = __expf(b0), e1 = __expf(b1);
            wqt[i] = pk2(q0 * e0, q1 * e1); wqh[i] = pk2(q0 * e0 * __expf(pre[2 * i]), q1 * e1 * __expf(pre[2 * i + 1]));
            const float l0 = lb[d], l1 = lb[d + 1];
            kv_[2 * i] = 1.f - (l0 + (1.f - l0) * sigmoidf_(bflo(f8[u][i]))); kv_[2 * i + 1] = 1.f - (l1 + (1.f - l1) * sigmoidf_(bfhi(f8[u][i]))); ex[2 * i] = -b0; ex[2 * i + 1] = -b1;
        }
        *(u32x4*)(Qt + t * 136 + ch * 8) = wqt; *(u32x4*)(Qh + t * 136 + ch * 8) = wqh;
        for (int I2 = I; I2 < 4; ++I2) {
            u32x4 wk;
#pragma unroll
            for (int i = 0; i < 4; ++i) wk[i] = pk2(kv_[2 * i] * __expf(ex[2 * i]), kv_[2 * i + 1] * __expf(ex[2 * i + 1]));
            *(u32x4*)(Kt + (8 * I2 * (I2 + 1) + t) * 136 + ch * 8) = wk;
#pragma unroll
            for (int i = 0; i < 8; ++i) ex[i] += tot[I2 * 128 + ch * 8 + i];
        }
    }
    __syncthreads();
    { const float* St = (const float*)(P.ws + WS_LT) + (size_t)unit * 16384; f32x4 sa[4], sc4[4];
#pragma unroll
      for (int u = 0; u < 4; ++u) { const int idx = tid + 512 * u, e = idx >> 4, ch = idx & 15; sa[u] = *(const f32x4*)(St + e * 128 + ch * 8); sc4[u] = *(const f32x4*)(St + e * 128 + ch * 8 + 4); }
#pragma unroll
      for (int u = 0; u < 4; ++u) { const int idx = tid + 512 * u, e = idx >> 4, ch = idx & 15;
          u32x4 w; w.x = pk2(sa[u].x, sa[u].y); w.y = pk2(sa[u].z, sa[u].w); w.z = pk2(sc4[u].x, sc4[u].y); w.w = pk2(sc4[u].z, sc4[u].w); *(u32x4*)(Sb + e * 256 + ((ch ^ (e & 15)) << 4)) = w; } }
    { const int I = wave >> 1;
#pragma unroll
      for (int jj = 0; jj < 2; ++jj) { const int J = 2 * (wave & 1) + jj; f32x4 a4 = {0.f, 0.f, 0.f, 0.f};
          if (J <= I) {
#pragma unroll
              for (int ks = 0; ks < 4; ++ks) { const bf16x8 a = *(const bf16x8*)(Qt + (16 * I + r16) * 136 + ks * 32 + quad * 8);
                  const bf16x8 bb = *(const bf16x8*)(Kt + (8 * I * (I + 1) + 16 * J + r16) * 136 + ks * 32 + quad * 8); a4 = MFMA16(a, bb, a4); } }
#pragma unroll
          for (int i = 0; i < 4; ++i) { const int t = 16 * I + quad * 4 + i, s = 16 * J + r16; att[t * 72 + s] = (s <= t) ? f2bf(a4[i]) : (bf16)0; } } }
    __syncthreads();
    { const int I = wave >> 1; f32x4 acc[4];
#pragma unroll
      for (int x = 0; x < 4; ++x) acc[x] = (f32x4){0.f, 0.f, 0.f, 0.f};
#pragma unroll
      for (int ks = 0; ks < 4; ++ks) { const bf16x8 a = *(const bf16x8*)(Qh + (16 * I + r16) * 136 + ks * 32 + quad * 8);
#pragma unroll
          for (int x = 0; x < 4; ++x) { const int e = ((wave & 1) * 4 + x) * 16 + r16; const bf16x8 bb = *(const bf16x8*)(Sb + e * 256 + (((ks * 4 + quad) ^ (e & 15)) << 4)); acc[x] = MFMA16(a, bb, acc[x]); } }
      const int nks = (I >= 2) ? 2 : 1;
      for (int ks = 0; ks < nks; ++ks) { const bf16x8 a = *(const bf16x8*)(att + (16 * I + r16) * 72 + ks * 32 + quad * 8);
#pragma unroll
          for (int x = 0; x < 4; ++x) { const bf16x8 bb = tr_frag(Vr, 144, ks * 32, ((wave & 1) * 4 + x) * 16, r16, quad); acc[x] = MFMA16(a, bb, acc[x]); } }
#pragma unroll
      for (int x = 0; x < 4; ++x)
#pragma unroll
          for (int i = 0; i < 4; ++i) obuf[(16 * I + quad * 4 + i) * 132 + ((wave & 1) * 4 + x) * 16 + r16] = acc[x][i];
    }
    __syncthreads();
    { const float* hn = P.hgrn_norm + j * 128; bf16* oc = (bf16*)(P.ws + WS_OC) + ((size_t)b * SEQ + c * 64) * D + h * 128;
      const float h0 = hn[2 * lane], h1 = hn[2 * lane + 1]; unsigned gw[8];
#pragma unroll
      for (int i = 0; i < 8; ++i) gw[i] = *(const unsigned*)(zb + (size_t)(wave * 8 + i) * ABP + C_G + h * 128 + 2 * lane);
#pragma unroll
      for (int i = 0; i < 8; ++i) { const int t = wave * 8 + i; const f32x2 v = *(const f32x2*)(obuf + t * 132 + 2 * lane); const float ss = wave_sum(v.x * v.x + v.y * v.y), rs = rsqrtf(ss * (1.f / 128.f) + EPS);
          *(unsigned*)(oc + (size_t)t * D + 2 * lane) = pk2(v.x * rs * h0 * siluf_(bflo(gw[i])), v.y * rs * h1 * siluf_(bfhi(gw[i]))); } }
    __syncthreads();
}

DI float ex2(float x) { return __builtin_amdgcn_exp2f(x); }
DI void attn_fetch(u32x4& k8, u32x4& v8, const bf16* kbase, const bf16* vbase, size_t stride, int nvalid, int tid) {
    const int key = tid >> 3, ch = tid & 7; k8 = (u32x4){0u, 0u, 0u, 0u}; v8 = k8;
    if (key < nvalid) { k8 = *(const u32x4*)(kbase + (size_t)key * stride + ch * 8); v8 = *(const u32x4*)(vbase + (size_t)key * stride + ch * 8); }
}
DI void attn_put(bf16* Ks, const u32x4& k8, const u32x4& v8, int tid) {
    const int key = tid >> 3, ch = tid & 7; *(u32x4*)(Ks + key * 72 + ch * 8) = k8; *(u32x4*)(Ks + 64 * 72 + key * 72 + ch * 8) = v8;
}
DI void attn_qk(f32x4 (&s)[4][2], const bf16* Ks, const bf16x8 (&qf)[2][2], int r16, int quad, bool en0, bool en1) {
    if (en0 && en1) {
        bf16x8 kf[4][2];
#pragma unroll
        for (int kt = 0; kt < 4; ++kt)
#pragma unroll
            for (int ks = 0; ks < 2; ++ks) kf[kt][ks] = *(const bf16x8*)(Ks + (kt * 16 + r16) * 72 + ks * 32 + quad * 8);
#pragma unroll
        for (int kt = 0; kt < 4; ++kt) {
            s[kt][0] = MFMA16(kf[kt][0], qf[0][0], ((f32x4){0.f, 0.f, 0.f, 0.f})); s[kt][1] = MFMA16(kf[kt][0], qf[1][0], ((f32x4){0.f, 0.f, 0.f, 0.f}));
            s[kt][0] = MFMA16(kf[kt][1], qf[0][1], s[kt][0]); s[kt][1] = MFMA16(kf[kt][1], qf[1][1], s[kt][1]);
        }
    } else {
#pragma unroll
        for (int qt = 0; qt < 2; ++qt) {
            if (qt ? en1 : en0) {
#pragma unroll
                for (int kt = 0; kt < 4; ++kt) {
                    s[kt][qt] = (f32x4){0.f, 0.f, 0.f, 0.f};
#pragma unroll
                    for (int ks = 0; ks < 2; ++ks) { const bf16x8 a = *(const bf16x8*)(Ks + (kt * 16 + r16) * 72 + ks * 32 + quad * 8); s[kt][qt] = MFMA16(a, qf[qt][ks], s[kt][qt]); }
                }
            }
        }
    }
}
DI void attn_pv(f32x4 (&o)[4][2], const bf16* Vs, const bf16x8 (&pb)[2][2], int r16, int quad, bool en0, bool en1) {
    const bf16* vb = Vs + (quad * 4 + (r16 >> 2)) * 72 + (r16 & 3) * 4;
    if (en0 && en1) {
        s16x4 vf[4][2][2];
#pragma unroll
        for (int dt = 0; dt < 4; ++dt)
#pragma unroll
            for (int kk = 0; kk < 2; ++kk) { vf[dt][kk][0] = vtr(vb + (2 * kk) * 16 * 72 + dt * 16); vf[dt][kk][1] = vtr(vb + (2 * kk + 1) * 16 * 72 + dt * 16); }
#pragma unroll
        for (int dt = 0; dt < 4; ++dt)
#pragma unroll
            for (int kk = 0; kk < 2; ++kk) {
                const bf16x8 a = __builtin_shufflevector(vf[dt][kk][0], vf[dt][kk][1], 0, 1, 2, 3, 4, 5, 6, 7);
                o[dt][0] = MFMA16(a, pb[kk][0], o[dt][0]); o[dt][1] = MFMA16(a, pb[kk][1], o[dt][1]);
            }
    } else {
#pragma unroll
        for (int qt = 0; qt < 2; ++qt) {
            if (qt ? en1 : en0) {
#pragma unroll
                for (int dt = 0; dt < 4; ++dt)
#pragma unroll
                    for (int kk = 0; kk < 2; ++kk) {
                        const s16x4 lo = vtr(vb + (2 * kk) * 16 * 72 + dt * 16), hi = vtr(vb + (2 * kk + 1) * 16 * 72 + dt * 16);
                        const bf16x8 a = __builtin_shufflevector(lo, hi, 0, 1, 2, 3, 4, 5, 6, 7);
                        o[dt][qt] = MFMA16(a, pb[kk][qt], o[dt][qt]);
                    }
            }
        }
    }
}
template <int MODE>
DI void attn_branch(bf16* KV, const unsigned char* tl, int n, const bf16* zb, const bf16* kc, int g, int qi, int tid, int wave, int r16, int quad,
                    const bf16x8 (&qf)[2][2], const int (&tpos)[2], f32x4 (&o)[4][2], float (&m)[2], float (&l)[2], const u64 (&mk)[2], const u64 (&wq)[2], float* impA, float* impB) {
    const int q0 = qi * 64, rh = (r16 >> 2) & 3;
    u32x4 k8, v8;
#define AB_FETCH(i_) do { const int jb_ = tl[i_]; if (MODE <= 1) attn_fetch(k8, v8, kc + (size_t)jb_ * 64 * 256, kc + (size_t)jb_ * 64 * 256 + 128, 256, 255 - jb_ * 64, tid); \
        else { const int co_ = (MODE == 2) ? C_WIN : C_SEL; attn_fetch(k8, v8, zb + (size_t)jb_ * 64 * ABP + co_ + g * 64, zb + (size_t)jb_ * 64 * ABP + co_ + 128 + g * 64, ABP, 64, tid); } } while (0)
    if (n <= 0) return;
    AB_FETCH(0); attn_put(KV, k8, v8, tid);
    if (n > 1) AB_FETCH(1);
    __syncthreads();
    for (int i = 0; i < n; ++i) {
        bf16* Ks = KV + (i & 1) * (128 * 72);
        if (i + 1 < n) attn_put(KV + ((i + 1) & 1) * (128 * 72), k8, v8, tid);
        if (i + 2 < n) AB_FETCH(i + 2);
        const int jb = tl[i];
        bool en0 = true, en1 = true;
        if (MODE == 3) { en0 = (wq[0] >> jb) & 1ull; en1 = (wq[1] >> jb) & 1ull; }
        if (en0 || en1) {
            f32x4 s[4][2];
            attn_qk(s, Ks, qf, r16, quad, en0, en1);
            bool partial;
            if (MODE <= 1) partial = !(16 * (jb * 64 + 63) + 31 <= q0);
            else if (MODE == 2) partial = (jb == qi) || (jb + 8 == qi);
            else partial = (jb == qi);
            bf16x8 pb[2][2];
#pragma unroll
            for (int qt = 0; qt < 2; ++qt) {
                if (!(qt ? en1 : en0)) continue;
                if (partial) {
#pragma unroll
                    for (int kt = 0; kt < 4; ++kt)
#pragma unroll
                        for (int i2 = 0; i2 < 4; ++i2) { const int kp = jb * 64 + kt * 16 + quad * 4 + i2; bool ok;
                            if (MODE <= 1) ok = (16 * kp + 31 <= tpos[qt]); else if (MODE == 2) { const int dd = tpos[qt] - kp; ok = (dd >= 0 && dd < 512); } else ok = (kp <= tpos[qt]);
                            s[kt][qt][i2] = ok ? s[kt][qt][i2] : -INFINITY; }
                }
                if (MODE == 1) {
                    const float mu = m[qt], il = (l[qt] > 0.f) ? 1.f / l[qt] : 0.f; const int tokl = 8 * wave + 4 * qt + (r16 & 3);
#pragma unroll
                    for (int kt = 0; kt < 4; ++kt) {
#pragma unroll
                        for (int i2 = 0; i2 < 4; ++i2) s[kt][qt][i2] = ex2(s[kt][qt][i2] - mu) * il;
                        float v = (s[kt][qt][0] + s[kt][qt][1]) + (s[kt][qt][2] + s[kt][qt][3]), v3 = s[kt][qt][3];
                        v += __shfl_xor(v, 4); v += __shfl_xor(v, 8); v3 += __shfl_xor(v3, 4); v3 += __shfl_xor(v3, 8);
                        if (rh == 0) { const int c = jb * 16 + kt * 4 + quad; impA[tokl * 65 + c] = v; if (c + 1 < 64) impB[tokl * 65 + c + 1] = v3; }
                    }
                } else {
                    const bool lsel = (MODE == 3) ? ((mk[qt] >> jb) & 1ull) : true;
                    float mx = fmax3(s[0][qt][0], s[0][qt][1], s[0][qt][2]);
                    mx = fmax3(mx, s[0][qt][3], s[1][qt][0]); mx = fmax3(mx, s[1][qt][1], s[1][qt][2]); mx = fmax3(mx, s[1][qt][3], s[2][qt][0]); mx = fmax3(mx, s[2][qt][1], s[2][qt][2]);
                    mx = fmax3(mx, s[2][qt][3], s[3][qt][0]); mx = fmax3(mx, s[3][qt][1], s[3][qt][2]); mx = fmax2(mx, s[3][qt][3]);
                    if (MODE == 3) mx = lsel ? mx : -INFINITY;
                    mx = quad_max(mx);
                    const bool slow = (m[qt] != 0.f) || (mx > 8.f) || (l[qt] == 0.f && mx < -8.f && mx > -INFINITY);
                    f32x2 r2 = {0.f, 0.f};
                    if (__any(slow)) {
                        const bool fresh = (l[qt] == 0.f);
                        const float mn = (mx == -INFINITY) ? m[qt] : (fresh ? mx : fmax2(m[qt], mx)), alpha = fresh ? 1.f : ex2(m[qt] - mn);
#pragma unroll
                        for (int kt = 0; kt < 4; ++kt) {
#pragma unroll
                            for (int i2 = 0; i2 < 4; ++i2) s[kt][qt][i2] = ex2(s[kt][qt][i2] - mn);
                            r2 += (f32x2){s[kt][qt][0], s[kt][qt][1]}; r2 += (f32x2){s[kt][qt][2], s[kt][qt][3]}; }
                        float rs = r2.x + r2.y; if (MODE == 3) rs = lsel ? rs : 0.f;
                        l[qt] = l[qt] * alpha + quad_sum(rs); m[qt] = mn;
                        if (MODE != 0) {
#pragma unroll
                            for (int dt = 0; dt < 4; ++dt) o[dt][qt] = o[dt][qt] * alpha; }
                    } else {
#pragma unroll
                        for (int kt = 0; kt < 4; ++kt) {
#pragma unroll
                            for (int i2 = 0; i2 < 4; ++i2) s[kt][qt][i2] = ex2(s[kt][qt][i2]);
                            r2 += (f32x2){s[kt][qt][0], s[kt][qt][1]}; r2 += (f32x2){s[kt][qt][2], s[kt][qt][3]}; }
                        float rs = r2.x + r2.y; if (MODE == 3) rs = lsel ? rs : 0.f;
                        l[qt] += quad_sum(rs);
                    }
                }
                if (MODE != 0) {
#pragma unroll
                    for (int kk = 0; kk < 2; ++kk) { pb[kk][qt] = pack8(s[2 * kk][qt], s[2 * kk + 1][qt]);
                        if (MODE == 3) { const bool lsel = (mk[qt] >> jb) & 1ull; const bf16x8 z = {0, 0, 0, 0, 0, 0, 0, 0}; pb[kk][qt] = lsel ? pb[kk][qt] : z; } }
                }
            }
            if (MODE != 0) attn_pv(o, Ks + 64 * 72, pb, r16, quad, en0, en1);
        }
        __syncthreads();
    }
#undef AB_FETCH
}
DI void attn_unit(unsigned char* lds, int b, int g, int qi) {
    const Ptrs P = get_ptrs();
    const int tid = otid(), wave = tid >> 6, lane = tid & 63, r16 = lane & 15, quad = lane >> 4;
    bf16* Qs = (bf16*)lds; bf16* KV = (bf16*)(lds + 36864);
    float* impA = (float*)(lds + 73728); float* impB = impA + 64 * 65; u64* msk = (u64*)(lds + 107008);
    unsigned char* tl = lds + 107584;
    f32x4* obLo = (f32x4*)lds + tid; f32x4* obHi = (f32x4*)(lds + 73728) + tid;
    const bf16* zb = (const bf16*)(P.ws + WS_ZB) + (size_t)b * SEQ * ABP; const int q0 = qi * 64;
    const bf16* kc = (const bf16*)(P.ws + WS_KCP) + (size_t)b * 256 * 256 + g * 64;
    const int ntc = ((q0 + 32) >> 4) / 64 + 1;
    for (int idx = tid; idx < 2048; idx += 512) { const int tok = idx >> 5, r = (idx >> 3) & 3, ch = idx & 7; const float qs = 0.18033688011112042f;
        const u32x4 q8 = *(const u32x4*)(zb + (size_t)(q0 + tok) * ABP + C_QB + (g * 4 + r) * 64 + ch * 8); u32x4 w;
#pragma unroll
        for (int i = 0; i < 4; ++i) w[i] = pk2(bflo(q8[i]) * qs, bfhi(q8[i]) * qs);
        *(u32x4*)(Qs + (tok * 4 + r) * 72 + ch * 8) = w; }
    for (int idx = tid; idx < 2 * 64 * 65; idx += 512) impA[idx] = 0.f;
    if (tid < 4) tl[tid] = (unsigned char)tid;
    __syncthreads();
    bf16x8 qf[2][2]; int tpos[2]; float gate[2][3];
    const int rh = (r16 >> 2) & 3;
#pragma unroll
    for (int qt = 0; qt < 2; ++qt) { const int tokl = 8 * wave + 4 * qt + (r16 & 3); tpos[qt] = q0 + tokl;
#pragma unroll
        for (int ks = 0; ks < 2; ++ks) qf[qt][ks] = *(const bf16x8*)(Qs + (tokl * 4 + rh) * 72 + ks * 32 + quad * 8);
#pragma unroll
        for (int br = 0; br < 3; ++br) gate[qt][br] = sigmoidf_(bf2f(zb[(size_t)tpos[qt] * ABP + C_GATE + (g * 4 + rh) * 3 + br])); }
    f32x4 o[4][2]; float m[2], l[2]; u64 mk[2] = {0ull, 0ull}, wq[2] = {0ull, 0ull};
    m[0] = m[1] = 0.f; l[0] = l[1] = 0.f;
#pragma unroll
    for (int dt = 0; dt < 4; ++dt) { o[dt][0] = (f32x4){0.f, 0.f, 0.f, 0.f}; o[dt][1] = (f32x4){0.f, 0.f, 0.f, 0.f}; }
    attn_branch<0>(KV, tl, ntc, zb, kc, g, qi, tid, wave, r16, quad, qf, tpos, o, m, l, mk, wq, impA, impB);
    attn_branch<1>(KV, tl, ntc, zb, kc, g, qi, tid, wave, r16, quad, qf, tpos, o, m, l, mk, wq, impA, impB);
    {
        const int tok = tid >> 3, sub = tid & 7, cur = qi; u64 mkk;
        if (cur < 16) mkk = (1ull << (cur + 1)) - 1ull;
        else {
            float v[8]; unsigned taken = 0u;
#pragma unroll
            for (int i = 0; i < 8; ++i) { const int jb = sub + 8 * i; v[i] = (jb >= 1 && jb <= cur - 2) ? impA[tok * 65 + jb] + impB[tok * 65 + jb] : -INFINITY; }
            for (int it = 0; it < 13; ++it) {
                float bv = -INFINITY; int bi = 64;
#pragma unroll
                for (int i = 0; i < 8; ++i) { const bool c = !((taken >> i) & 1u) && v[i] > bv; bv = c ? v[i] : bv; bi = c ? sub + 8 * i : bi; }
#pragma unroll
                for (int o_ = 1; o_ < 8; o_ <<= 1) { const float ov = __shfl_xor(bv, o_); const int oi = __shfl_xor(bi, o_); const bool c = ov > bv || (ov == bv && oi < bi); bv = c ? ov : bv; bi = c ? oi : bi; }
                if ((bi & 7) == sub && bi < 64) taken |= 1u << (bi >> 3);
            }
            unsigned lo = 0u, hi = 0u;
#pragma unroll
            for (int i = 0; i < 8; ++i) if ((taken >> i) & 1u) { const int jb = sub + 8 * i; if (jb < 32) lo |= 1u << jb; else hi |= 1u << (jb - 32); }
#pragma unroll
            for (int o_ = 1; o_ < 8; o_ <<= 1) { lo |= __shfl_xor(lo, o_); hi |= __shfl_xor(hi, o_); }
            mkk = (((u64)hi << 32) | lo) | 1ull | (1ull << cur) | (1ull << (cur - 1));
        }
        if (sub == 0) msk[tok] = mkk;
        unsigned ul = (unsigned)mkk, uh = (unsigned)(mkk >> 32);
#pragma unroll
        for (int o_ = 8; o_ < 64; o_ <<= 1) { ul |= __shfl_xor(ul, o_); uh |= __shfl_xor(uh, o_); }
        if (lane == 0) msk[64 + wave] = ((u64)uh << 32) | ul;
    }
    __syncthreads();
#pragma unroll
    for (int qt = 0; qt < 2; ++qt) { obLo[(0 * 2 + qt) * 512] = o[0][qt] * gate[qt][0]; obLo[(1 * 2 + qt) * 512] = o[1][qt] * gate[qt][0]; }
    u64 uni = 0;
    {
#pragma unroll
      for (int t = 0; t < 8; ++t) uni |= msk[64 + t];
      uni &= (qi == 63) ? ~0ull : ((1ull << (qi + 1)) - 1ull);
#pragma unroll
      for (int qt = 0; qt < 2; ++qt) { mk[qt] = msk[8 * wave + 4 * qt + (r16 & 3)]; u64 w_ = 0; for (int t = 0; t < 4; ++t) w_ |= msk[8 * wave + 4 * qt + t];
          wq[qt] = ((u64)__builtin_amdgcn_readfirstlane((unsigned)(w_ >> 32)) << 32) | (unsigned)__builtin_amdgcn_readfirstlane((unsigned)w_); } }
    __syncthreads();
#pragma unroll
    for (int qt = 0; qt < 2; ++qt) { obHi[(0 * 2 + qt) * 512] = o[2][qt] * gate[qt][0]; obHi[(1 * 2 + qt) * 512] = o[3][qt] * gate[qt][0]; }
    const int jw0 = (qi > 8 ? qi - 8 : 0), nw = qi - jw0 + 1;
    if (tid < nw) tl[tid] = (unsigned char)(jw0 + tid);
    __syncthreads();
    m[0] = m[1] = 0.f; l[0] = l[1] = 0.f;
#pragma unroll
    for (int dt = 0; dt < 4; ++dt) { o[dt][0] = (f32x4){0.f, 0.f, 0.f, 0.f}; o[dt][1] = (f32x4){0.f, 0.f, 0.f, 0.f}; }
    attn_branch<2>(KV, tl, nw, zb, kc, g, qi, tid, wave, r16, quad, qf, tpos, o, m, l, mk, wq, impA, impB);
#pragma unroll
    for (int qt = 0; qt < 2; ++qt) { const float sc = gate[qt][2] / fmaxf(l[qt], 1e-30f);
        obLo[(0 * 2 + qt) * 512] += o[0][qt] * sc; obLo[(1 * 2 + qt) * 512] += o[1][qt] * sc; obHi[(0 * 2 + qt) * 512] += o[2][qt] * sc; obHi[(1 * 2 + qt) * 512] += o[3][qt] * sc; }
    if (tid < 64) ((u64*)(P.ws + WS_MSK))[(size_t)(b * 2 + g) * SEQ + q0 + tid] = msk[tid];
    { bf16* oc = (bf16*)(P.ws + WS_OC) + (size_t)b * SEQ * D;
#pragma unroll
      for (int qt = 0; qt < 2; ++qt)
#pragma unroll
          for (int dt = 0; dt < 4; ++dt) { const f32x4 acc = (dt < 2) ? obLo[(dt * 2 + qt) * 512] : obHi[((dt - 2) * 2 + qt) * 512];
              u32x2 w; w.x = pk2(acc[0], acc[1]); w.y = pk2(acc[2], acc[3]);
              *(u32x2*)(oc + (size_t)tpos[qt] * D + 512 + (g * 4 + rh) * 64 + dt * 16 + quad * 4) = w; } }
    __syncthreads();
}

namespace selb {
typedef unsigned short bf16;
using bf16x8=__attribute__((ext_vector_type(8)))short;
using s16x4=__attribute__((ext_vector_type(4)))short;
using f32x16=__attribute__((ext_vector_type(16)))float;
using u32x4=__attribute__((ext_vector_type(4)))unsigned;
constexpr int D=64,PQ=3584,PO=1024;
constexpr int NW=8,QBLK=32,QB=QBLK*NW,KVBLK=64;
__device__ __forceinline__ int crow(int r,int hi){return (r&3)+8*(r>>2)+4*hi;}
#define SBAR() __builtin_amdgcn_sched_barrier(0)
__device__ __forceinline__ void cmask(f32x16&p0,f32x16&p1,int jb,int qrel,int hi){
  const float NEG=-INFINITY; int kb=64*jb+4*hi;
  #pragma unroll
  for(int r=0;r<16;++r){int kv=kb+(r&3)+8*(r>>2); if(kv>qrel)p0[r]=NEG; if(kv+32>qrel)p1[r]=NEG;}
}

constexpr int NSLOT=3, SLOTB=8192;
constexpr int LDS_K=0, LDS_V=NSLOT*SLOTB, LDS_WS=2*NSLOT*SLOTB, LDS_OST=LDS_WS+NW*64*4, LDS_BYTES=LDS_OST+NW*4096;
constexpr float C2=0.125f*1.4426950408889634f;
__device__ __forceinline__ void glds16(const void*gsrc,unsigned lds_dst){unsigned keep;
  asm volatile("s_mov_b32 %0, m0\n\ts_mov_b32 m0, %2\n\ts_nop 0\n\tglobal_load_lds_dwordx4 %1, off\n\ts_mov_b32 m0, %0":"=&s"(keep):"v"(gsrc),"s"(lds_dst):"memory");}
__device__ __forceinline__ float max3f(float a,float b,float c){float r;asm("v_max3_f32 %0, %1, %2, %3":"=v"(r):"v"(a),"v"(b),"v"(c));return r;}
__device__ __forceinline__ float max2f(float a,float b){float r;asm("v_max_f32_e32 %0, %1, %2":"=v"(r):"v"(a),"v"(b));return r;}
__device__ __forceinline__ float fadd_s(float a,float b){float r;asm("v_add_f32_e32 %0, %1, %2":"=v"(r):"v"(a),"v"(b));return r;}
__device__ __forceinline__ float fsub_s(float a,float b){float r;asm("v_sub_f32_e32 %0, %1, %2":"=v"(r):"v"(a),"v"(b));return r;}
typedef float f32x2_t __attribute__((ext_vector_type(2))); typedef __bf16 bf16x2_t __attribute__((ext_vector_type(2)));
__device__ __forceinline__ unsigned cvtpk_s(float lo,float hi){f32x2_t v={lo,hi};bf16x2_t b=__builtin_convertvector(v,bf16x2_t);return __builtin_bit_cast(unsigned,b);}
#define WAIT_BAR(N) asm volatile("s_waitcnt vmcnt(" #N ") lgkmcnt(0)\n\ts_barrier":::"memory")

__device__ __forceinline__ void qkt(f32x16&p0,f32x16&p1,const char*Kslot,const bf16x8*qr,const f32x16&negm,int r32,int hi){
  const char*kb=Kslot+hi*1024+r32*16;
  #pragma unroll
  for(int d0=0;d0<4;++d0){
    const bf16x8 b0=*reinterpret_cast<const bf16x8*>(kb+d0*2048);
    const bf16x8 b1=*reinterpret_cast<const bf16x8*>(kb+d0*2048+512);
    if(d0==0){p0=__builtin_amdgcn_mfma_f32_32x32x16_bf16(b0,qr[0],negm,0,0,0);p1=__builtin_amdgcn_mfma_f32_32x32x16_bf16(b1,qr[0],negm,0,0,0);}
    else{p0=__builtin_amdgcn_mfma_f32_32x32x16_bf16(b0,qr[d0],p0,0,0,0);p1=__builtin_amdgcn_mfma_f32_32x32x16_bf16(b1,qr[d0],p1,0,0,0);}}
}
typedef __attribute__((address_space(3))) const char* lds_cptr;
typedef short v4i16_t __attribute__((ext_vector_type(4)));
__device__ __forceinline__ void kload8(bf16x8*kf,lds_cptr kp){
  kf[0]=*(const __attribute__((address_space(3))) bf16x8*)(kp);      kf[1]=*(const __attribute__((address_space(3))) bf16x8*)(kp+512);
  kf[2]=*(const __attribute__((address_space(3))) bf16x8*)(kp+2048); kf[3]=*(const __attribute__((address_space(3))) bf16x8*)(kp+2560);
  kf[4]=*(const __attribute__((address_space(3))) bf16x8*)(kp+4096); kf[5]=*(const __attribute__((address_space(3))) bf16x8*)(kp+4608);
  kf[6]=*(const __attribute__((address_space(3))) bf16x8*)(kp+6144); kf[7]=*(const __attribute__((address_space(3))) bf16x8*)(kp+6656);
}
__device__ __forceinline__ void kload2(bf16x8*kf,lds_cptr kp,int j){ kf[2*j]=*(const __attribute__((address_space(3))) bf16x8*)(kp+j*2048); kf[2*j+1]=*(const __attribute__((address_space(3))) bf16x8*)(kp+j*2048+512); }
__device__ __forceinline__ s16x4 vtr(lds_cptr p){ return __builtin_bit_cast(s16x4,__builtin_amdgcn_ds_read_tr16_b64_v4i16((__attribute__((address_space(3))) v4i16_t*)p)); }
__device__ __forceinline__ float rowmax(const f32x16&p0,const f32x16&p1){
  float a=max3f(p0[0],p0[1],p1[0]),b=max3f(p0[2],p0[3],p1[1]);a=max3f(a,p1[2],p1[3]);
  #pragma unroll
  for(int r=4;r<16;r+=4){a=max3f(a,p0[r],p0[r+1]);b=max3f(b,p0[r+2],p0[r+3]);a=max3f(a,p1[r],p1[r+1]);b=max3f(b,p1[r+2],p1[r+3]);}
  const float m=max2f(a,b);
  auto rr=__builtin_amdgcn_permlane32_swap(__float_as_uint(m),__float_as_uint(m),false,false);
  return max2f(__uint_as_float(rr[0]),__uint_as_float(rr[1]));
}
__device__ __forceinline__ void pv(f32x16*o,int vb,bf16x8 pa0,bf16x8 pa1,bf16x8 pa2,bf16x8 pa3){
  #pragma unroll
  for(int d0=0;d0<2;++d0){s16x4 lo[4],hi[4];
    #pragma unroll
    for(int ks=0;ks<4;++ks){
      asm volatile("ds_read_b64_tr_b16 %0,%1 offset:%c2":"=&v"(lo[ks]):"v"(vb),"i"(d0*4096+ks*1024):"memory");
      asm volatile("ds_read_b64_tr_b16 %0,%1 offset:%c2":"=&v"(hi[ks]):"v"(vb),"i"(d0*4096+ks*1024+512):"memory");}
    asm volatile("s_waitcnt lgkmcnt(0)":::"memory");SBAR();
    #define PK(k) (bf16x8){lo[k][0],lo[k][1],lo[k][2],lo[k][3],hi[k][0],hi[k][1],hi[k][2],hi[k][3]}
    o[d0]=__builtin_amdgcn_mfma_f32_32x32x16_bf16(pa0,PK(0),o[d0],0,0,0);
    o[d0]=__builtin_amdgcn_mfma_f32_32x32x16_bf16(pa1,PK(1),o[d0],0,0,0);
    o[d0]=__builtin_amdgcn_mfma_f32_32x32x16_bf16(pa2,PK(2),o[d0],0,0,0);
    o[d0]=__builtin_amdgcn_mfma_f32_32x32x16_bf16(pa3,PK(3),o[d0],0,0,0);
    #undef PK
  }
}

template<int THRL> __device__ __forceinline__ void sel_unit(int qb,const bf16*Qh,const bf16*__restrict__ Kh,const bf16*__restrict__ Vh,bf16*Oh,const unsigned long long*mrow,const bf16*gz,char*shm){
  const int tid=otid(),lane=tid&63,r32=lane&31,hi=lane>>5; const int wid=__builtin_amdgcn_readfirstlane(tid>>6);
  const int q0=qb*QB;
  const bf16*Qw=Qh+(long)(q0+wid*QBLK)*PQ;
  const unsigned lds0=(unsigned)(uintptr_t)shm;
  float*wsf=(float*)(shm+LDS_WS)+wid*64;
  const bf16*ksrc=Kh+(long)lane*PQ+wid*8;
  const bf16*vsrc=Vh+(long)(16*(wid&3)+(lane>>2))*PQ+(wid>>2)*32+(lane&3)*8;
  const unsigned kdst=lds0+LDS_K+wid*1024, vdst=lds0+LDS_V+wid*1024;
  #define DMA_K(t,slot) glds16(ksrc+(long)(t)*KVBLK*PQ,(unsigned)__builtin_amdgcn_readfirstlane(kdst+(slot)))
  #define DMA_V(t,slot) glds16(vsrc+(long)(t)*KVBLK*PQ,(unsigned)__builtin_amdgcn_readfirstlane(vdst+(slot)))
  const int vb0=(int)(lds0+LDS_V)+((lane>>4)&1)*32+(lane&3)*8+(4*hi+((lane&15)>>2))*64;
  const char*Kbase=shm+LDS_K; bf16x8 kf[8];
  const lds_cptr shm3=(lds_cptr)shm; const lds_cptr kp0=shm3+LDS_K+hi*1024+r32*16; const lds_cptr vp0=shm3+LDS_V+((lane>>4)&1)*32+(lane&3)*8+(4*hi+((lane&15)>>2))*64;
  const int NT=(q0+QB)/KVBLK;
  DMA_K(0,0);DMA_V(0,0);DMA_K(1,SLOTB);
  bf16x8 qr[4];
  #pragma unroll
  for(int d0=0;d0<4;++d0){ const u32x4 q8=*reinterpret_cast<const u32x4*>(&Qw[(long)r32*PQ+d0*16+hi*8]); u32x4 w;
    _Pragma("unroll") for(int i=0;i<4;++i) w[i]=cvtpk_s(__uint_as_float(q8[i]<<16)*C2,__uint_as_float(q8[i]&0xffff0000u)*C2);
    qr[d0]=__builtin_bit_cast(bf16x8,w); }
  const unsigned long long mkl=mrow[q0+wid*QBLK+r32];
  float mhat=0.f,l_reg=0.f;f32x16 o[2];o[0]=f32x16{};o[1]=f32x16{};f32x16 csel=f32x16{};
  const int qrel=wid*QBLK+r32;
  #define CMASK(P0,P1,t) do{int jb_=(t)-(NT-4); if(jb_>=0)cmask(P0,P1,jb_,qrel,hi);}while(0)
  bool resc=false;
  #define START(P0,P1) do{ const float rm=rowmax(P0,P1); resc=false; \
    { const float dl=rm; mhat=fadd_s(mhat,dl); \
      _Pragma("unroll") for(int r=0;r<16;++r){P0[r]=fsub_s(P0[r],dl);P1[r]=fsub_s(P1[r],dl);} \
      } \
    _Pragma("unroll") for(int r=0;r<16;++r)P0[r]=__builtin_amdgcn_exp2f(P0[r]); }while(0)
  #define RESC() do{ if(resc){ asm volatile("s_waitcnt lgkmcnt(0)":::"memory"); \
      _Pragma("unroll") for(int d_=0;d_<2;++d_) _Pragma("unroll") for(int r=0;r<16;++r)o[d_][r]*=wsf[crow(r,hi)]; } }while(0)
  f32x16 pA0,pA1,pB0,pB1;
  int sl_prev=0,sl_cur=0,sl_next=SLOTB;
  #define ROT() do{sl_prev=sl_cur;sl_cur=sl_next;sl_next=(sl_next==(NSLOT-1)*SLOTB)?0:sl_next+SLOTB;}while(0)
  DMA_K(2,2*SLOTB);
  WAIT_BAR(3);
  qkt(pA0,pA1,Kbase,qr,csel,r32,hi);asm volatile("s_nop 15\n\ts_nop 7":"+v"(pA0),"+v"(pA1));CMASK(pA0,pA1,0);
  START(pA0,pA1);
  _Pragma("unroll") for(int r=0;r<16;++r)pA1[r]=__builtin_amdgcn_exp2f(pA1[r]);
  WAIT_BAR(0);
  DMA_K(3,0);DMA_V(1,SLOTB);
  ROT();
  kload8(kf,kp0+sl_cur);
  WAIT_BAR(2);
  s16x4 vlo[8],vhi[8]; u32x4 pw0,pw1,pw2,pw3;
  #define PKW(P,B) cvtpk_s(P[B],P[B+1])
  #define PAF(k) __builtin_bit_cast(bf16x8,pw##k)
  #define VFR(i) (bf16x8){vlo[i][0],vlo[i][1],vlo[i][2],vlo[i][3],vhi[i][0],vhi[i][1],vhi[i][2],vhi[i][3]}
  #define PIN(x) asm volatile("":"+v"(x))
  #define MX3(a,b,c) __builtin_fmaxf(__builtin_fmaxf((a),(b)),(c))
  #define GAPA(MF,A0,A1,A2,A3,W0,W1,PW) do{ MF; sacc+=A0; sacc+=A1; sacc+=A2; sacc+=A3; PIN(sacc); W0; W1; PIN(PW); SBAR(); }while(0)
  #define EX(v) __builtin_amdgcn_exp2f(v)
  #define GAPB(MF,X,B) do{ MF; X[B]=EX(X[B]); X[B+1]=EX(X[B+1]); X[B+2]=EX(X[B+2]); X[B+3]=EX(X[B+3]); PIN(X); SBAR(); }while(0)
  #define VRD(i) do{ vlo[i]=vtr(vp_+(((i)>>2)*4096+((i)&3)*1024)); vhi[i]=vtr(vp_+(((i)>>2)*4096+((i)&3)*1024+512)); }while(0)
  #define KRD(G,j) do{ if(G){ kload2(kf,kp0+sl_next,j); SBAR(); } }while(0)
  #define STEP(C0,C1,P0,P1,t,GK,GV,GL) do{ SBAR(); \
    { const float cs_=((mkl>>(t))&1ull)?-mhat:-INFINITY; _Pragma("unroll") for(int r=0;r<16;++r)csel[r]=cs_; asm volatile("":"+v"(csel)); } SBAR(); \
    const lds_cptr vp_=vp0+sl_prev; \
    VRD(0); SBAR(); float sacc=(P0[0]+P0[1]); \
    GAPA(C0=__builtin_amdgcn_mfma_f32_32x32x16_bf16(kf[0],qr[0],csel,0,0,0), P0[2],P0[3],P0[4],P0[5],     pw0[0]=PKW(P0,0), pw0[1]=PKW(P0,2), pw0); \
    VRD(4); SBAR(); GAPA(C1=__builtin_amdgcn_mfma_f32_32x32x16_bf16(kf[1],qr[0],csel,0,0,0), P0[6],P0[7],P0[8],P0[9],     pw0[2]=PKW(P0,4), pw0[3]=PKW(P0,6), pw0); \
    VRD(1); SBAR(); GAPA(C0=__builtin_amdgcn_mfma_f32_32x32x16_bf16(kf[2],qr[1],C0,0,0,0),   P0[10],P0[11],P0[12],P0[13], pw1[0]=PKW(P0,8), pw1[1]=PKW(P0,10), pw1); \
    VRD(5); SBAR(); GAPA(C1=__builtin_amdgcn_mfma_f32_32x32x16_bf16(kf[3],qr[1],C1,0,0,0),   P0[14],P0[15],P1[0],P1[1],   pw1[2]=PKW(P0,12),pw1[3]=PKW(P0,14), pw1); \
    VRD(2); SBAR(); GAPA(C0=__builtin_amdgcn_mfma_f32_32x32x16_bf16(kf[4],qr[2],C0,0,0,0),   P1[2],P1[3],P1[4],P1[5],     pw2[0]=PKW(P1,0), pw2[1]=PKW(P1,2), pw2); \
    VRD(6); SBAR(); GAPA(C1=__builtin_amdgcn_mfma_f32_32x32x16_bf16(kf[5],qr[2],C1,0,0,0),   P1[6],P1[7],P1[8],P1[9],     pw2[2]=PKW(P1,4), pw2[3]=PKW(P1,6), pw2); \
    VRD(3); SBAR(); GAPA(C0=__builtin_amdgcn_mfma_f32_32x32x16_bf16(kf[6],qr[3],C0,0,0,0),   P1[10],P1[11],P1[12],P1[13], pw3[0]=PKW(P1,8), pw3[1]=PKW(P1,10), pw3); \
    VRD(7); SBAR(); GAPA(C1=__builtin_amdgcn_mfma_f32_32x32x16_bf16(kf[7],qr[3],C1,0,0,0),   P1[14],P1[15],0.f,0.f,       pw3[2]=PKW(P1,12),pw3[3]=PKW(P1,14), pw3); \
    l_reg+=sacc; \
    if(GK){DMA_K((t)+3,sl_cur);} if(GV){DMA_V((t)+1,sl_next);} \
    CMASK(C0,C1,t); \
    { float a=MX3(C0[0],C0[1],C1[0]),b=MX3(C0[2],C0[3],C1[1]); a=MX3(a,C1[2],C1[3]); \
      _Pragma("unroll") for(int r=4;r<16;r+=4){a=MX3(a,C0[r],C0[r+1]);b=MX3(b,C0[r+2],C0[r+3]);a=MX3(a,C1[r],C1[r+1]);b=MX3(b,C1[r+2],C1[r+3]);} \
      float rm=__builtin_fmaxf(a,b); { auto rr=__builtin_amdgcn_permlane32_swap(__float_as_uint(rm),__float_as_uint(rm),false,false); rm=__builtin_fmaxf(__uint_as_float(rr[0]),__uint_as_float(rr[1])); } \
      resc=false; \
      if(__builtin_expect(__any(rm>(float)THRL),0)){ const float dl=__builtin_fmaxf(rm,0.f); mhat+=dl; \
        _Pragma("unroll") for(int r=0;r<16;++r){C0[r]-=dl;C1[r]-=dl;} \
        const float f=__builtin_amdgcn_exp2f(-dl); l_reg*=f; if(hi==0)wsf[r32]=f; resc=true; } } \
    SBAR(); \
    GAPB(o[0]=__builtin_amdgcn_mfma_f32_32x32x16_bf16(PAF(0),VFR(0),o[0],0,0,0), C0,0); \
    GAPB(o[1]=__builtin_amdgcn_mfma_f32_32x32x16_bf16(PAF(0),VFR(4),o[1],0,0,0), C0,4); \
    KRD(GL,0); GAPB(o[0]=__builtin_amdgcn_mfma_f32_32x32x16_bf16(PAF(1),VFR(1),o[0],0,0,0), C0,8); \
    KRD(GL,1); GAPB(o[1]=__builtin_amdgcn_mfma_f32_32x32x16_bf16(PAF(1),VFR(5),o[1],0,0,0), C0,12); \
    KRD(GL,2); GAPB(o[0]=__builtin_amdgcn_mfma_f32_32x32x16_bf16(PAF(2),VFR(2),o[0],0,0,0), C1,0); \
    KRD(GL,3); GAPB(o[1]=__builtin_amdgcn_mfma_f32_32x32x16_bf16(PAF(2),VFR(6),o[1],0,0,0), C1,4); \
    GAPB(o[0]=__builtin_amdgcn_mfma_f32_32x32x16_bf16(PAF(3),VFR(3),o[0],0,0,0), C1,8); \
    GAPB(o[1]=__builtin_amdgcn_mfma_f32_32x32x16_bf16(PAF(3),VFR(7),o[1],0,0,0), C1,12); \
    }while(0)
  int t=1;
  #undef CMASK
  #define CMASK(P0,P1,t) do{}while(0)
  for(;t+5<NT;t+=2){
    STEP(pB0,pB1,pA0,pA1,t,true,true,true);     WAIT_BAR(2); RESC(); ROT();
    STEP(pA0,pA1,pB0,pB1,t+1,true,true,true);   WAIT_BAR(2); RESC(); ROT();
  }
  #undef CMASK
  #define CMASK(P0,P1,t) do{int jb_=(t)-(NT-4); if(jb_>=0)cmask(P0,P1,jb_,qrel,hi);}while(0)
  #define ENDW(tt) do{ if((tt)+3<NT){WAIT_BAR(2);} else if((tt)+2<NT){WAIT_BAR(1);} else {WAIT_BAR(0);} }while(0)
  for(;t+1<NT;t+=2){
    STEP(pB0,pB1,pA0,pA1,t,(t+3<NT),(t+1<NT),(t+1<NT));       ENDW(t);   RESC(); ROT();
    STEP(pA0,pA1,pB0,pB1,t+1,(t+4<NT),(t+2<NT),(t+2<NT));     ENDW(t+1); RESC(); ROT();
  }
  STEP(pB0,pB1,pA0,pA1,NT-1,false,false,false); RESC();
  { float sacc=pB0[0]+pB0[1]; _Pragma("unroll") for(int r=2;r<16;++r)sacc+=pB0[r]; _Pragma("unroll") for(int r=0;r<16;++r)sacc+=pB1[r]; l_reg+=sacc;
    pw0=(u32x4){PKW(pB0,0),PKW(pB0,2),PKW(pB0,4),PKW(pB0,6)};pw1=(u32x4){PKW(pB0,8),PKW(pB0,10),PKW(pB0,12),PKW(pB0,14)};pw2=(u32x4){PKW(pB1,0),PKW(pB1,2),PKW(pB1,4),PKW(pB1,6)};pw3=(u32x4){PKW(pB1,8),PKW(pB1,10),PKW(pB1,12),PKW(pB1,14)};
    SBAR(); pv(o,vb0+sl_cur,PAF(0),PAF(1),PAF(2),PAF(3)); }
  #undef PKW
  #undef PAF
  #undef VFR
  #undef PIN
  #undef MX3
  #undef GAPA
  #undef GAPB
  #undef EX
  #undef VRD
  #undef KRD
  #undef STEP
  #undef ENDW
  {auto rr=__builtin_amdgcn_permlane32_swap(__float_as_uint(l_reg),__float_as_uint(l_reg),false,false);l_reg=__uint_as_float(rr[0])+__uint_as_float(rr[1]);}
  { const float gl=__uint_as_float((unsigned)gz[(long)(q0+wid*QBLK+r32)*PQ]<<16); const float gate=__builtin_amdgcn_rcpf(1.f+__expf(-gl));
    if(hi==0)wsf[32+r32]=gate*__builtin_amdgcn_rcpf(fmaxf(l_reg,1e-30f)); }
  asm volatile("s_waitcnt lgkmcnt(0)":::"memory");
  float rli[16];
  #pragma unroll
  for(int r=0;r<16;++r)rli[r]=wsf[32+crow(r,hi)];
  bf16*Ow=Oh+(long)(q0+wid*QBLK)*PO;
  { bf16*stg=(bf16*)(shm+LDS_OST)+wid*2048;
    #pragma unroll
    for(int r=0;r<16;++r){const int orow=crow(r,hi);
      #pragma unroll
      for(int d0=0;d0<2;++d0)stg[orow*64+d0*32+r32]=(bf16)(cvtpk_s(o[d0][r]*rli[r],0.f)&0xffffu);}
    asm volatile("s_waitcnt lgkmcnt(0)":::"memory");
    #pragma unroll
    for(int i=0;i<4;++i){const int row=i*8+(lane>>3),ch=lane&7; const u32x4 v=*(const u32x4*)(stg+row*64+ch*8); bf16*dst=Ow+(long)row*PO+ch*8; const u32x4 p=*(const u32x4*)dst; u32x4 w;
      _Pragma("unroll") for(int e=0;e<4;++e) w[e]=cvtpk_s(__uint_as_float(v[e]<<16)+__uint_as_float(p[e]<<16),__uint_as_float(v[e]&0xffff0000u)+__uint_as_float(p[e]&0xffff0000u));
      *(u32x4*)dst=w;} }
  asm volatile("s_waitcnt lgkmcnt(0)\n\ts_barrier":::"memory");
  #undef DMA_K
  #undef DMA_V
  #undef CMASK
  #undef START
  #undef RESC
  #undef ROT
}
constexpr int SEL_LDS_BYTES=LDS_BYTES;
#undef SBAR
#undef WAIT_BAR
}

DI void sel_attn_unit(unsigned char* lds, int b, int hq, int qb) {
    const Ptrs P = get_ptrs();
    const int g = hq >> 2;
    const bf16* zb = (const bf16*)(P.ws + WS_ZB) + (size_t)b * SEQ * ABP;
    selb::sel_unit<8>(qb, zb + C_QB + hq * 64, zb + C_SEL + g * 64, zb + C_SEL + 128 + g * 64, (bf16*)(P.ws + WS_OC) + (size_t)b * SEQ * D + 512 + hq * 64,
                      (const u64*)(P.ws + WS_MSK) + (size_t)(b * 2 + g) * SEQ, zb + C_GATE + hq * 3 + 1, (char*)lds);
}

DI void mix_unit(unsigned char* lds, int jc, int chunk, int gq) {
    const Ptrs P = get_ptrs();
    const int tid = otid(), wave = tid >> 6, lane = tid & 63, r16 = lane & 15, quad = lane >> 4;
    bf16* Vr = (bf16*)lds; float* mu = (float*)(lds + 128 * 144 * 2); float* rsd = mu + 128;
    const size_t tok0 = (size_t)chunk * 128;
    const bf16* ub = (const bf16*)(P.ws + WS_ZB); const bf16* vb = ub + (size_t)MP * D; const float* vstat = (const float*)(P.ws + WS_VSTAT);
    u32x4 v8[4];
#pragma unroll
    for (int u = 0; u < 4; ++u) { const int idx = tid + 512 * u, s = idx >> 4, ch = idx & 15; v8[u] = *(const u32x4*)(vb + (tok0 + s) * D + gq * 128 + ch * 8); }
    const int t = wave * 16 + r16; u32x2 u4[8];
#pragma unroll
    for (int mt = 0; mt < 8; ++mt) u4[mt] = *(const u32x2*)(ub + (tok0 + t) * D + gq * 128 + mt * 16 + quad * 4);
    if (tid < 128) { const f32x4* p = (const f32x4*)(vstat + (tok0 + tid) * 32); float s1 = 0.f, s2 = 0.f;
#pragma unroll
        for (int i = 0; i < 8; ++i) { const f32x4 v = p[i]; s1 += v.x + v.z; s2 += v.y + v.w; }
        const float mean = s1 * (1.f / 1024.f), var = fmaxf(s2 * (1.f / 1024.f) - mean * mean, 0.f); mu[tid] = mean; rsd[tid] = rsqrtf(var + EPS); }
    __syncthreads();
    { const float* lg = P.ln_c_g + jc * D + gq * 128; const float* lbb = P.ln_c_b + jc * D + gq * 128;
#pragma unroll
      for (int u = 0; u < 4; ++u) { const int idx = tid + 512 * u, s = idx >> 4, ch = idx & 15; const float mm = mu[s], rr = rsd[s]; u32x4 w;
#pragma unroll
          for (int i = 0; i < 4; ++i) { const int c = ch * 8 + 2 * i; w[i] = pk2((bflo(v8[u][i]) - mm) * rr * lg[c] + lbb[c], (bfhi(v8[u][i]) - mm) * rr * lg[c + 1] + lbb[c + 1]); }
          *(u32x4*)(Vr + s * 144 + ch * 8) = w; } }
    __syncthreads();
    f32x4 acc[8];
#pragma unroll
    for (int mt = 0; mt < 8; ++mt) acc[mt] = (f32x4){0.f, 0.f, 0.f, 0.f};
    const bf16* wt = (const bf16*)(P.ws + WS_TRIL) + ((size_t)(jc * 8 + gq) * 128 + t) * 128 + quad * 8;
    const int nks = (wave >> 1) + 1;
    for (int ks = 0; ks < nks; ++ks) { const bf16x8 bb = *(const bf16x8*)(wt + ks * 32);
#pragma unroll
        for (int mt = 0; mt < 8; ++mt) { const bf16x8 a = tr_frag(Vr, 144, ks * 32, mt * 16, r16, quad); acc[mt] = MFMA16(a, bb, acc[mt]); } }
    { const float bs = P.b_s[(jc * 8 + gq) * 128 + t]; bf16* um = (bf16*)(P.ws + WS_OC);
#pragma unroll
      for (int mt = 0; mt < 8; ++mt) { const int c = gq * 128 + mt * 16 + quad * 4;
          u32x2 w; w.x = pk2(bflo(u4[mt].x) * (acc[mt][0] + bs), bfhi(u4[mt].x) * (acc[mt][1] + bs)); w.y = pk2(bflo(u4[mt].y) * (acc[mt][2] + bs), bfhi(u4[mt].y) * (acc[mt][3] + bs));
          *(u32x2*)(um + (tok0 + t) * D + c) = w; } }
    __syncthreads();
}

DI void hgrn_s_unit(unsigned char* lds, int j, int b, int h) {
    const Ptrs P = get_ptrs();
    const int tid = otid(); float* qq = (float*)lds; float* fg = qq + 128; float* kx = fg + 128; float* vv = kx + 128; float* part = vv + 128; float* sq = part + 16 * 128;
    const float* z = (const float*)(P.ws + WS_SMP + SMP_ZS) + (size_t)b * ABP; const float* lb = (const float*)(P.ws + WS_SMALL) + j * 512 + h * 128;
    if (tid < 128) { const float f = z[C_F + h * 128 + tid], lbv = lb[tid], fgv = lbv + (1.f - lbv) * sigmoidf_(f);
        qq[tid] = siluf_(z[C_Q + h * 128 + tid]); fg[tid] = fgv; kx[tid] = 1.f - fgv; vv[tid] = z[C_I + h * 128 + tid]; }
    __syncthreads();
    const int e4 = (tid & 31) * 4, dr = tid >> 5; const size_t sbase = (((size_t)j * DB + b) * 4 + h) * 16384;
    const float* S0 = P.state_hgrn + sbase; float* S1 = P.out + O_HG_S + sbase;
    f32x4 acc = {0.f, 0.f, 0.f, 0.f}; const f32x4 v4 = *(const f32x4*)(vv + e4);
#pragma unroll
    for (int it = 0; it < 8; ++it) { const int d = it * 16 + dr; const f32x4 s0 = *(const f32x4*)(S0 + d * 128 + e4); const f32x4 sn = s0 * fg[d] + v4 * kx[d]; *(f32x4*)(S1 + d * 128 + e4) = sn; acc += sn * qq[d]; }
    *(f32x4*)(part + dr * 128 + e4) = acc;
    __syncthreads();
    float o = 0.f;
    if (tid < 128) { for (int r = 0; r < 16; ++r) o += part[r * 128 + tid]; sq[tid] = o * o; }
    __syncthreads();
    if (tid < 128) { float ss = 0.f; for (int i = 0; i < 128; ++i) ss += sq[i]; const float rs = rsqrtf(ss * (1.f / 128.f) + EPS);
        ((bf16*)(P.ws + WS_SMP + SMP_OCS))[(size_t)b * D + h * 128 + tid] = f2bf(o * rs * P.hgrn_norm[j * 128 + tid] * siluf_(z[C_G + h * 128 + tid])); }
    __syncthreads();
}
DI void sattn_core(const float* const* kp, int nkeys, const float* qL, float* sc, float* red, float* oacc) {
    const int tid = otid(), wave = tid >> 6, lane = tid & 63;
    for (int key = tid; key < nkeys; key += 512) { const float* k = kp[key]; float d0 = -INFINITY, d1 = -INFINITY, d2 = -INFINITY, d3 = -INFINITY;
        if (k) { d0 = d1 = d2 = d3 = 0.f;
#pragma unroll
            for (int i = 0; i < 16; ++i) { const f32x4 kv = *(const f32x4*)(k + 4 * i); const f32x4 a = *(const f32x4*)(qL + 4 * i), b = *(const f32x4*)(qL + 64 + 4 * i), c = *(const f32x4*)(qL + 128 + 4 * i), d = *(const f32x4*)(qL + 192 + 4 * i);
                d0 += (kv.x * a.x + kv.y * a.y) + (kv.z * a.z + kv.w * a.w); d1 += (kv.x * b.x + kv.y * b.y) + (kv.z * b.z + kv.w * b.w);
                d2 += (kv.x * c.x + kv.y * c.y) + (kv.z * c.z + kv.w * c.w); d3 += (kv.x * d.x + kv.y * d.y) + (kv.z * d.z + kv.w * d.w); }
            d0 *= 0.125f; d1 *= 0.125f; d2 *= 0.125f; d3 *= 0.125f; }
        sc[key] = d0; sc[1040 + key] = d1; sc[2080 + key] = d2; sc[3120 + key] = d3; }
    __syncthreads();
    if (wave < 4) { float* row = sc + wave * 1040; float mx = -INFINITY; for (int k = lane; k < nkeys; k += 64) mx = fmaxf(mx, row[k]); mx = wave_max(mx); const float mu = (mx == -INFINITY) ? 0.f : mx;
        float sm = 0.f; for (int k = lane; k < nkeys; k += 64) { const float e = __expf(row[k] - mu); row[k] = e; sm += e; } sm = wave_sum(sm); const float il = 1.f / fmaxf(sm, 1e-30f);
        for (int k = lane; k < nkeys; k += 64) row[k] *= il; }
    __syncthreads();
    {
      const int ks = tid >> 4, d4 = (tid & 15) * 4; f32x4 a0 = {0.f, 0.f, 0.f, 0.f}, a1 = a0, a2 = a0, a3 = a0; const float* safe = kp[0];
      for (int k0 = ks; k0 < nkeys; k0 += 256) {
          f32x4 v[8]; float p0[8], p1[8], p2[8], p3[8];
#pragma unroll
          for (int u = 0; u < 8; ++u) { const int k = k0 + 32 * u; const bool ok = k < nkeys; const float* kv = ok ? kp[k] : nullptr; const bool ld = kv != nullptr; kv = ld ? kv : safe;
              v[u] = *(const f32x4*)(kv + 128 + d4); const int kk = ok ? k : 0;
              p0[u] = ld ? sc[kk] : 0.f; p1[u] = ld ? sc[1040 + kk] : 0.f; p2[u] = ld ? sc[2080 + kk] : 0.f; p3[u] = ld ? sc[3120 + kk] : 0.f; }
#pragma unroll
          for (int u = 0; u < 8; ++u) { a0 += v[u] * p0[u]; a1 += v[u] * p1[u]; a2 += v[u] * p2[u]; a3 += v[u] * p3[u]; }
      }
      *(f32x4*)(red + (ks * 4 + 0) * 64 + d4) = a0; *(f32x4*)(red + (ks * 4 + 1) * 64 + d4) = a1; *(f32x4*)(red + (ks * 4 + 2) * 64 + d4) = a2; *(f32x4*)(red + (ks * 4 + 3) * 64 + d4) = a3; }
    __syncthreads();
    if (tid < 256) { float a = 0.f;
#pragma unroll 8
        for (int ks = 0; ks < 32; ++ks) a += red[ks * 256 + tid];
        oacc[tid] = a; }
    __syncthreads();
}
DI void sattn_unit(unsigned char* lds, int j, int b, int g) {
    const Ptrs P = get_ptrs();
    const int tid = otid(), lane = tid & 63;
    const float** kp = (const float**)lds;
    float* sc = (float*)(lds + 8320);
    float* qL = sc + 4 * 1040; float* red = qL + 256; float* oacc = red + 8192; float* om = oacc + 256; float* imp = om + 256; int* flag = (int*)(imp + 132); int* list = flag + 132;
    const float* z = (const float*)(P.ws + WS_SMP + SMP_ZS) + (size_t)b * ABP;
    if (tid < 256) { qL[tid] = z[C_QB + g * 256 + tid]; om[tid] = 0.f; }
    const float* wbuf = P.state_win + (((size_t)j * DB + b) * 512) * 256 + g * 64;
    for (int k = tid; k < 512; k += 512) kp[k] = (k < 511) ? wbuf + (size_t)(k + 1) * 256 : z + C_WIN + g * 64;
    __syncthreads();
    sattn_core(kp, 512, qL, sc, red, oacc);
    if (tid < 256) { const int r = tid >> 6; om[tid] += sigmoidf_(z[C_GATE + (g * 4 + r) * 3 + 2]) * oacc[tid]; }
    __syncthreads();
    const float* kcs = (const float*)(P.ws + WS_KCS) + (size_t)b * 512 * 256 + g * 64;
    for (int k = tid; k < 511; k += 512) kp[k] = kcs + (size_t)k * 256;
    __syncthreads();
    sattn_core(kp, 511, qL, sc, red, oacc);
    if (tid < 256) { const int r = tid >> 6; om[tid] += sigmoidf_(z[C_GATE + (g * 4 + r) * 3 + 0]) * oacc[tid]; }
    if (tid < 129) { float a = 0.f; const int nlo = (4 * tid - 1 < 0) ? 0 : 4 * tid - 1, nhi = (4 * tid + 3 > 510) ? 510 : 4 * tid + 3;
        for (int r = 0; r < 4; ++r) for (int n = nlo; n <= nhi; ++n) a += sc[r * 1040 + n];
        imp[tid] = a; flag[tid] = (tid == 0 || tid == 127 || tid == 128) ? 1 : 0; }
    __syncthreads();
    if (tid < 64) {
        const int j1 = lane + 1, j2 = lane + 65; float v1 = imp[j1], v2 = (j2 <= 126) ? imp[j2] : -INFINITY; bool t1 = false, t2 = (j2 > 126);
        for (int it = 0; it < 13; ++it) {
            float bv; int bi;
            const float c1 = t1 ? -INFINITY : v1, c2 = t2 ? -INFINITY : v2;
            if (c2 > c1) { bv = c2; bi = j2; } else { bv = c1; bi = j1; }
#pragma unroll
            for (int o_ = 1; o_ < 64; o_ <<= 1) { const float ov = __shfl_xor(bv, o_); const int oi = __shfl_xor(bi, o_); if (ov > bv || (ov == bv && oi < bi)) { bv = ov; bi = oi; } }
            if (bi == j1) { t1 = true; flag[j1] = 1; } else if (bi == j2) { t2 = true; flag[j2] = 1; }
        }
    }
    __syncthreads();
    if (tid == 0) { int n = 0; for (int jb = 0; jb < 129 && n < 16; ++jb) if (flag[jb]) list[n++] = jb; for (; n < 16; ++n) list[n] = -1; }
    __syncthreads();
    for (int k = tid; k < 1024; k += 512) { const int jb = list[k >> 6], i = k & 63; const float* p = nullptr;
        if (jb >= 0) { if (jb < 128) { const int pos = jb * 64 + i, page = P.page_table[b * NPAGES + (pos >> 7)]; p = P.cache_sel + (((size_t)j * NPOOL + page) * 128 + (pos & 127)) * 256 + g * 64; }
                       else if (i == 0) p = z + C_SEL + g * 64; }
        kp[k] = p; }
    __syncthreads();
    sattn_core(kp, 1024, qL, sc, red, oacc);
    if (tid < 256) { const int r = tid >> 6, d = tid & 63; const float v = om[tid] + sigmoidf_(z[C_GATE + (g * 4 + r) * 3 + 1]) * oacc[tid];
        ((bf16*)(P.ws + WS_SMP + SMP_OCS))[(size_t)b * D + 512 + (g * 4 + r) * 64 + d] = f2bf(v); }
    __syncthreads();
}
DI void gmlp_s_unit(unsigned char* lds, int jc, int b) {
    const Ptrs P = get_ptrs();
    const int tid = otid(), wave = tid >> 6, lane = tid & 63; float* red = (float*)lds;
    const float* uv = (const float*)(P.ws + WS_SMP + SMP_UVS) + (size_t)b * 2048;
    const float v0 = uv[1024 + tid], v1 = uv[1024 + 512 + tid];
    float s = wave_sum(v0 + v1); if (lane == 0) red[wave] = s; __syncthreads();
    float mean = 0.f; for (int w = 0; w < 8; ++w) mean += red[w]; mean *= (1.f / 1024.f); __syncthreads();
    const float d0 = v0 - mean, d1 = v1 - mean; s = wave_sum(d0 * d0 + d1 * d1); if (lane == 0) red[wave] = s; __syncthreads();
    float var = 0.f; for (int w = 0; w < 8; ++w) var += red[w]; const float rs = rsqrtf(var * (1.f / 1024.f) + EPS);
#pragma unroll
    for (int k = 0; k < 2; ++k) { const int c = tid + 512 * k, gq = c >> 7; const float vl = (k ? d1 : d0) * rs * P.ln_c_g[jc * D + c] + P.ln_c_b[jc * D + c];
        P.out[O_CV_S + ((size_t)jc * DB + b) * D + c] = vl;
        ((bf16*)(P.ws + WS_SMP + SMP_OCS))[(size_t)b * D + c] = f2bf(uv[c] * (P.w_s[(size_t)(jc * 8 + gq) * 16384] * vl + P.b_s[(jc * 8 + gq) * 128])); }
    __syncthreads();
}
DI void final_norm(int bid, int G) {
    const Ptrs P = get_ptrs();
    const int tid = otid(), wave = tid >> 6, lane = tid & 63; const int gw = bid * 8 + wave, NGW = G * 8;
    const float* hs = (const float*)(P.ws + WS_SMP + SMP_HS);
    f32x4 g4[4];
#pragma unroll
    for (int k = 0; k < 4; ++k) g4[k] = ((const f32x4*)P.norm_final)[lane + 64 * k];
    for (int m = gw; m < MP + DB; m += NGW) {
        f32x4 v[4]; float s = 0.f;
        if (m < MP) { const u32x2* xr = (const u32x2*)((const bf16*)(P.ws + WS_HB) + (size_t)m * D) + lane;
#pragma unroll
            for (int k = 0; k < 4; ++k) { const u32x2 w = xr[64 * k]; v[k] = (f32x4){bflo(w.x), bfhi(w.x), bflo(w.y), bfhi(w.y)}; }
        } else { const f32x4* xr = (const f32x4*)(hs + (size_t)(m - MP) * D) + lane;
#pragma unroll
            for (int k = 0; k < 4; ++k) v[k] = xr[64 * k]; }
        f32x4* o = (f32x4*)((m < MP) ? P.out + O_YP + (size_t)m * D : P.out + O_YS + (size_t)(m - MP) * D) + lane;
#pragma unroll
        for (int k = 0; k < 4; ++k) s += (v[k].x * v[k].x + v[k].y * v[k].y) + (v[k].z * v[k].z + v[k].w * v[k].w);
        const float rs = rsqrtf(wave_sum(s) * (1.f / 1024.f) + EPS);
#pragma unroll
        for (int k = 0; k < 4; ++k) o[64 * k] = v[k] * rs * g4[k];
    }
}
constexpr int N_PHASES = 30;
__global__ void __launch_bounds__(512, 2) mega_fwd(Args args) {
    extern __shared__ __attribute__((aligned(16))) unsigned char lds[];
    const int tid = otid(), bid = blockIdx.x, G = gridDim.x;
    const int lo = args.ph_lo, hi = args.ph_hi;
    volatile LAS unsigned* MISC = (volatile LAS unsigned*)((LAS unsigned char*)lds + MISC_OFF);
    if (tid < 16) MISC[tid] = 0u;
    __syncthreads();
    XcdBarrier bar; bar.bar = (unsigned*)(args.ws + WS_CTL); bar.x = 0; bar.st = nullptr;
    const bool multi = (hi - lo) > 1;
    if (multi) bar = xcd_barrier_post((unsigned*)(args.ws + WS_CTL), MISC + 8);
#ifndef PHM
#define PHM 0x7ff
#endif
#define SITE(s) ((PHM >> (s)) & 1)
#ifndef PROBE_DUP
#define PROBE_DUP 0
#endif
#define NREP(s) (1 + ((PROBE_DUP >> (s)) & 1))
#ifndef FILL_A
#define FILL_A 1
#endif
#ifndef WGM_A
#define WGM_A 4
#endif
#ifndef WGM_C
#define WGM_C 4
#endif
#ifndef WGM_E
#define WGM_E 4
#endif
#ifndef WGM_F
#define WGM_F 4
#endif
#ifndef WGM_G
#define WGM_G 8
#endif
#ifndef PROBE_SK
#define PROBE_SK 0
#endif
#ifndef PROBE_SUB
#define PROBE_SUB 0
#endif
#define IN(k) (lo <= (k) && (k) < hi)
#ifndef PROBE_DBLBAR
#define PROBE_DBLBAR 0
#endif
#define SEAM(k) do { if (multi && (k) + 1 < hi) { xcd_barrier(bar); if (PROBE_DBLBAR) xcd_barrier(bar); } else __syncthreads(); } while (0)
#define LOCALS const Ptrs P = get_ptrs(); unsigned char* ws = P.ws; (void)ws; \
    float* hp = (float*)(ws + WS_HP); bf16* hb = (bf16*)(ws + WS_HB); float* ssq = (float*)(ws + WS_SSQ); bf16* zb = (bf16*)(ws + WS_ZB); bf16* hff = (bf16*)(ws + WS_HFF); bf16* oc = (bf16*)(ws + WS_OC); \
    float* hs = (float*)(ws + WS_SMP + SMP_HS); float* zs = (float*)(ws + WS_SMP + SMP_ZS); bf16* ocs = (bf16*)(ws + WS_SMP + SMP_OCS); bf16* hffs = (bf16*)(ws + WS_SMP + SMP_HFFS); float* uvs = (float*)(ws + WS_SMP + SMP_UVS); bf16* hsb = (bf16*)(ws + WS_SMP + SMP_HSB); (void)hsb; \
    (void)hp; (void)hb; (void)ssq; (void)zb; (void)hff; (void)oc; (void)hs; (void)zs; (void)ocs; (void)hffs; (void)uvs;
    PG8_LAS unsigned char* ring = (PG8_LAS unsigned char*)lds;

    if (SITE(0) && IN(0)) { for (int rep = 0; rep < NREP(0); ++rep) prologue(lds, bid, G); SEAM(0); }

    for (int L = 0; L < 4; ++L) {
        const int pb = 1 + 7 * L, j = L >> 1;
        if ((L & 1) == 0) {
            if (SITE(1) && IN(pb + 0)) {
                LOCALS
                for (int rep = 0; rep < NREP(1); ++rep) {
                { pg8::Gemm g{hb, (const bf16*)(ws + WS_WINAB) + (size_t)j * ABP * D, MP, ABP, D}; pg8::StaticOrder S; S.init(MP, ABP, G, bid, WGM_A);
                  EpiInAB E{zb, ssq, P.out + O_CMP_P + (size_t)j * MP * 256, P.out + O_SEL_P + (size_t)j * MP * 256, P.out + O_WIN_P + (size_t)j * BATCH * 512 * 256};
                  pg8::gemm_phase<EpiInAB, pg8::StaticOrder, true, true>(ring, g, S, E); }
                { SEpiInAB E{zs, P.out + O_CMP_S + (size_t)j * DB * 256, P.out + O_SEL_S + (size_t)j * DB * 256};
                  skinny_gemm<true, 4, SEpiInAB>(lds, hsb, D, (const bf16*)(ws + WS_WINAB) + (size_t)j * ABP * D, ABP, bid, G, E);
                   }
                if (rep == 0 && FILL_A) { const int rem = 896 % G;
                    if (rem != 0 && bid >= rem && bid - rem < 1024) { const int hi_ = bid - rem; compress_unit<true>(lds, j, hi_ >> 5, (hi_ >> 1) & 15, 511, PAST, hi_ & 1, (hi_ & 1) + 1); } }
                }
                SEAM(pb + 0);
            }
            if (SITE(2) && IN(pb + 1)) {
                for (int rep = 0; rep < NREP(2); ++rep) {
                const int rem_ = 896 % G, npre = (FILL_A && rem_ != 0) ? ((G - rem_ < 1024) ? G - rem_ : 1024) : 0, NH = 1024 - npre;
                unsigned* qctr = (unsigned*)(get_ptrs().ws + WS_CTL) + 4096 + 64 * (4 + j * 2 + rep);
                volatile LAS unsigned* qslot = MISC + 4;
                unsigned nxt = 0u;
                if (tid == 0) nxt = __hip_atomic_fetch_add(qctr, 1u, __ATOMIC_RELAXED, __HIP_MEMORY_SCOPE_AGENT);
                for (;;) {
                    if (tid == 0) qslot[0] = nxt;
                    __syncthreads();
                    int it = (int)qslot[0];
                    __syncthreads();
                    if (it >= NH + 736) break;
                    if (tid == 0) nxt = __hip_atomic_fetch_add(qctr, 1u, __ATOMIC_RELAXED, __HIP_MEMORY_SCOPE_AGENT);
                    if (it < NH) { const int hi_ = it + npre; compress_unit<true>(lds, j, hi_ >> 5, (hi_ >> 1) & 15, 511, PAST, hi_ & 1, (hi_ & 1) + 1); continue; }
                    it += 512 - NH;
                    if (it < 544) { const int u = it - 512; compress_unit<false>(lds, j, u >> 3, u & 7, 255, SEQ, 0, 2); }
                    else if (it < 672) { const int u = it - 544; hgrn_s_unit(lds, j, u >> 2, u & 3); }
                    else if (it < 736) {
                        LOCALS
                        const f32x4* src = (const f32x4*)(P.state_win + (size_t)j * DB * 512 * 256); f32x4* dst = (f32x4*)(P.out + O_WIN_S + (size_t)j * DB * 512 * 256);
                        const int i0 = (it - 672) * 16384 + otid();
#pragma unroll 4
                        for (int q = 0; q < 32; ++q) { const int i = i0 + q * 512, c4 = i & 63, s = (i >> 6) & 511, b = i >> 15;
                            dst[i] = (s < 511) ? src[i + 64] : *(const f32x4*)(zs + (size_t)b * ABP + C_WIN + c4 * 4); } }
                    else { const int u = (it - 736) * 2; hgrn_p1_unit(lds, j, u >> 8, u & 63, (u >> 6) & 3); hgrn_p1_unit(lds, j, (u + 1) >> 8, (u + 1) & 63, ((u + 1) >> 6) & 3); }
                }
                }
                SEAM(pb + 1);
            }
            if (SITE(3) && IN(pb + 2)) {
                for (int rep = 0; rep < NREP(3); ++rep) {
                const int myq = (int)(xb_xcc_id() & 7u); bool scan_ok = false;
                volatile LAS unsigned* qslot = MISC + 4;
                for (int off = 0; off < 8; ++off) {
                    const int q = (myq + off) & 7;
                    unsigned* qctr = (unsigned*)(get_ptrs().ws + WS_CTL) + 4096 + 64 * (16 + (j * 2 + rep) * 8 + q);
                    unsigned nxt = 0u;
                    if (tid == 0) nxt = __hip_atomic_fetch_add(qctr, 1u, __ATOMIC_RELAXED, __HIP_MEMORY_SCOPE_AGENT);
                    for (;;) {
                        if (tid == 0) qslot[0] = nxt;
                        __syncthreads();
                        const int it = (int)qslot[0];
                        __syncthreads();
                        if (it >= 216) break;
                        if (tid == 0) nxt = __hip_atomic_fetch_add(qctr, 1u, __ATOMIC_RELAXED, __HIP_MEMORY_SCOPE_AGENT);
                        if (it < 16) { if (rep == 0) hgrn_scan_item(j, q * 16 + it); }
                        else if (it < 24) { if (rep == 0 || PROBE_SUB != 2) { const int u = q * 8 + (it - 16); sattn_unit(lds, j, u >> 1, u & 1); } }
                        else if (it < 88) { if (rep == 0 || PROBE_SUB != 1) { const int qi = 63 - (it - 24); attn_unit(lds, q >> 1, q & 1, qi); if (rep == 0) publish_count(700 + (j * 8 + q) * 16 + (qi >> 2)); } }
                        else if (it < 152) { if (rep != 0) continue; const int i_ = it - 88, qb = 15 - (i_ >> 2);
                            wait_count(700 + (j * 8 + q) * 16 + qb, 4u);
                            sel_attn_unit(lds, q >> 1, (q & 1) * 4 + (i_ & 3), qb); }
                        else {
                            if (rep != 0) continue;
                            if (!scan_ok) { scan_wait(j); scan_ok = true; }
                            const int u = q * 128 + (it - 152) * 2; hgrn_p3_unit(lds, j, u >> 8, u & 63, (u >> 6) & 3); hgrn_p3_unit(lds, j, (u + 1) >> 8, (u + 1) & 63, ((u + 1) >> 6) & 3); }
                    }
                }
                }
                SEAM(pb + 2);
            }
        } else {
            if (SITE(5) && IN(pb + 0)) {
                LOCALS
                for (int rep = 0; rep < NREP(5); ++rep) {
                { pg8::Gemm g{hb, (const bf16*)(ws + WS_WINC) + (size_t)j * 2048 * D, MP, 2048, D}; pg8::StaticOrder S; S.init(MP, 2048, G, bid, WGM_C);
                  EpiInC E{zb, zb + (size_t)MP * D, ssq, (float*)(ws + WS_VSTAT)};
                  pg8::gemm_phase<EpiInC, pg8::StaticOrder, true, true>(ring, g, S, E); }
                { SEpiInC E{uvs}; skinny_gemm<true, 4, SEpiInC>(lds, hsb, D, (const bf16*)(ws + WS_WINC) + (size_t)j * 2048 * D, 2048, bid, G, E); }
                }
                SEAM(pb + 0);
            }
            if (SITE(6) && IN(pb + 1)) {
                for (int rep = 0; rep < NREP(6); ++rep) {
                unsigned* qctr = (unsigned*)(get_ptrs().ws + WS_CTL) + 4096 + 64 * (72 + j * 2 + rep);
                volatile LAS unsigned* qslot = MISC + 4; unsigned nxt = 0u;
                if (tid == 0) nxt = __hip_atomic_fetch_add(qctr, 1u, __ATOMIC_RELAXED, __HIP_MEMORY_SCOPE_AGENT);
                for (;;) {
                    if (tid == 0) qslot[0] = nxt;
                    __syncthreads();
                    const int it = (int)qslot[0];
                    __syncthreads();
                    if (it >= 512 + DB) break;
                    if (tid == 0) nxt = __hip_atomic_fetch_add(qctr, 1u, __ATOMIC_RELAXED, __HIP_MEMORY_SCOPE_AGENT);
                    if (it < DB) gmlp_s_unit(lds, j, it);
                    else { const int u = (it - DB) * 2; mix_unit(lds, j, u >> 3, u & 7); mix_unit(lds, j, (u + 1) >> 3, (u + 1) & 7); }
                }
                }
                SEAM(pb + 1);
            }
        }
        if (SITE(7) && IN(pb + 4)) {
            LOCALS
            const bf16* wo = (L & 1) ? (const bf16*)(ws + WS_WOUTC) + (size_t)j * D * D : (const bf16*)(ws + WS_WOUTAB) + (size_t)j * D * D;
            { pg8::Gemm g{oc, wo, MP, D, D}; pg8::StaticOrder S; S.init(MP, D, G, bid, WGM_E);
              if (NREP(7) == 2) { EpiResid E2{hb, (bf16*)(ws + WS_DUMMY + 64 * MiB), (float*)(ws + WS_DUMMY + 96 * MiB)}; pg8::gemm_phase<EpiResid, pg8::StaticOrder, true, true>(ring, g, S, E2);
                  SEpiResid E3{(float*)(ws + WS_DUMMY + 98 * MiB), (bf16*)(ws + WS_DUMMY + 99 * MiB)}; skinny_gemm<false, 4, SEpiResid>(lds, ocs, D, wo, D, bid, G, E3); }
              EpiResid E{hb, hb, ssq};
              pg8::gemm_phase<EpiResid, pg8::StaticOrder, true, true>(ring, g, S, E); }
            { SEpiResid E{hs, hsb}; skinny_gemm<false, 4, SEpiResid>(lds, ocs, D, wo, D, bid, G, E); }
            SEAM(pb + 4);
        }
        if (SITE(8) && IN(pb + 5)) {
            LOCALS
            const bf16* w1 = (const bf16*)(ws + WS_WF1) + (size_t)L * FF * D;
            for (int rep = 0; rep < NREP(8); ++rep) {
            { pg8::Gemm g{hb, w1, MP, FF, D}; pg8::StaticOrder S; S.init(MP, FF, G, bid, WGM_F); EpiFFN1 E{hff, ssq};
              pg8::gemm_phase<EpiFFN1, pg8::StaticOrder, true, true>(ring, g, S, E); }
            { SEpiFFN1 E{hffs}; skinny_gemm<true, 4, SEpiFFN1>(lds, hsb, D, w1, FF, bid, G, E); }
            }
            SEAM(pb + 5);
        }
        if (SITE(9) && IN(pb + 6)) {
            LOCALS
            const bf16* w2 = (const bf16*)(ws + WS_WF2) + (size_t)L * D * FF;
            { pg8::Gemm g{hff, w2, MP, D, FF}; pg8::StaticOrder S; S.init(MP, D, G, bid, WGM_G);
              if (NREP(9) == 2) { EpiResid E2{hb, (bf16*)(ws + WS_DUMMY + 64 * MiB), (float*)(ws + WS_DUMMY + 96 * MiB)}; pg8::gemm_phase<EpiResid, pg8::StaticOrder, true, true>(ring, g, S, E2);
                  SEpiResid E3{(float*)(ws + WS_DUMMY + 98 * MiB), (bf16*)(ws + WS_DUMMY + 99 * MiB)}; skinny_gemm<false, 16, SEpiResid>(lds, hffs, FF, w2, D, bid, G, E3); }
              EpiResid E{hb, hb, ssq};
              pg8::gemm_phase<EpiResid, pg8::StaticOrder, true, true>(ring, g, S, E); }
            { SEpiResid E{hs, hsb}; skinny_gemm<false, 16, SEpiResid>(lds, hffs, FF, w2, D, bid, G, E); }
            SEAM(pb + 6);
        }
    }
    if (SITE(10) && IN(29)) for (int rep = 0; rep < NREP(10); ++rep) final_norm(bid, G);
#undef IN
#undef SEAM
#undef LOCALS
}

extern "C" void kernel_launch(void* const* d_in, const int* in_sizes, int n_in, void* d_out, int out_size, void* d_ws, size_t ws_size, hipStream_t stream) {
    static int grid = 0;
    if (grid == 0) {
        if (n_in != 25 || (size_t)out_size != O_END || ws_size < WS_END + 100 * MiB) { fprintf(stderr, "kernel_launch: unexpected shapes (n_in %d out %d ws %zu)\n", n_in, out_size, ws_size); grid = -1; return; }
        int dev = 0, cus = 0, per_cu = 0;
        if (hipGetDevice(&dev) != hipSuccess || hipDeviceGetAttribute(&cus, hipDeviceAttributeMultiprocessorCount, dev) != hipSuccess) { grid = -1; return; }
        if (hipFuncSetAttribute((const void*)mega_fwd, hipFuncAttributeMaxDynamicSharedMemorySize, LDS_BYTES) != hipSuccess) { fprintf(stderr, "kernel_launch: hipFuncSetAttribute failed\n"); grid = -1; return; }
        if (hipOccupancyMaxActiveBlocksPerMultiprocessor(&per_cu, (const void*)mega_fwd, 512, LDS_BYTES) != hipSuccess || per_cu < 1) fprintf(stderr, "kernel_launch: occupancy query says %d\n", per_cu);
        (void)hipGetLastError();
        grid = cus;
    }
    if (grid < 0) return;
    (void)hipMemsetAsync((char*)d_ws + WS_CTL, 0, CTL_ZERO_BYTES, stream);
    Args a{};
    for (int i = 0; i < 25; ++i) a.in[i] = d_in[i];
    a.out = (float*)d_out; a.ws = (unsigned char*)d_ws;
#if MK_ONE_LAUNCH
#ifndef PROBE_PRE
#define PROBE_PRE 0
#endif
    if (PROBE_PRE > 0) {
        a.ph_lo = 0; a.ph_hi = PROBE_PRE; hipLaunchKernelGGL(mega_fwd, dim3(grid), dim3(512), LDS_BYTES, stream, a);
        (void)hipMemsetAsync((char*)d_ws + WS_CTL, 0, CTL_ZERO_BYTES, stream); }
    a.ph_lo = 0; a.ph_hi = N_PHASES;
    hipLaunchKernelGGL(mega_fwd, dim3(grid), dim3(512), LDS_BYTES, stream, a);
#else
    for (int ph = 0; ph < N_PHASES; ++ph) {
        if (ph >= 1 && ph <= 28) { const int L = (ph - 1) / 7, loc = (ph - 1) % 7; if ((L & 1) && (loc == 2 || loc == 3)) continue; }
        a.ph_lo = ph; a.ph_hi = ph + 1;
        hipLaunchKernelGGL(mega_fwd, dim3(grid), dim3(512), LDS_BYTES, stream, a);
    }
#endif
}
```

Before: 2.738 ms.

## Store weights and FFN hidden in pre-tiled layout, plus assorted scheduling tweaks

```diff
diff --git a/kernel.hip b/kernel.hip
--- a/kernel.hip
+++ b/kernel.hip
@@ -95,15 +95,16 @@
     __device__ __forceinline__ void a_ready(const Unit&) const {}
     __device__ __forceinline__ void done(const Unit&) const {}
 };
-template <class Epi, class Sched, bool ALIGN_EPI = false, bool SP2 = false>
+template <class Epi, class Sched, bool ALIGN_EPI = false, bool SP2 = false, bool TA = false, bool TB = false>
 __device__ __forceinline__ void gemm_phase(PG8_LAS unsigned char* lds, const Gemm g, const Sched& S, const Epi& E) {
     const int tid = otid(), wid = __builtin_amdgcn_readfirstlane(tid >> 6), lane = tid & 63, wr = wid >> 2, wc = wid & 3, fr = lane & 15, fq = lane >> 4;
     const int K = g.K, nt = K / BK;
     unsigned voffA[2], voffB[2];
 #pragma unroll
     for (int i = 0; i < 2; ++i) { int R, C; stage_rc(tid * 16 + i * 8192, R, C); const int Rb = Epi::PERM ? ((R & ~31) + perm32(R & 31)) : R;
-        voffA[i] = (unsigned)(R * K + C) * 2u; voffB[i] = (unsigned)(Rb * K + C) * 2u; }
-    const size_t kstep = (size_t)(BK * 2);
+        const int b_ = tid * 16 + i * 8192, st_ = b_ >> 10, sb_ = b_ & 1023, swz_ = sb_ ^ (((sb_ >> 9) & 1) << 5); const unsigned tl_ = (unsigned)(((st_ >> 1) * (K >> 5) + (st_ & 1)) * 1024 + swz_);
+        voffA[i] = TA ? tl_ : (unsigned)(R * K + C) * 2u; voffB[i] = TB ? tl_ : (unsigned)(Rb * K + C) * 2u; }
+    const size_t kstepA = TA ? (size_t)2048 : (size_t)(BK * 2), kstepB = TB ? (size_t)2048 : (size_t)(BK * 2);
     const size_t hstep = (size_t)HALF * K * 2;
     const size_t tstep = 2 * hstep;
     const unsigned ldsw = (unsigned)wid * 1024u;
@@ -138,13 +139,13 @@
         PG8_STAGE(PG8_SB(0, 0), cB, voffB); PG8_STAGE(PG8_SB(0, 1), cB + hstep, voffB); PG8_STAGE(PG8_SA(0, 0), cA, voffA); PG8_STAGE(PG8_SA(0, 1), cA + hstep, voffA);
         if (wr == 1) PG8_BAR;
         PG8_WAIT_V(2); PG8_BAR;
-        PG8_STAGE(PG8_SB(1, 0), cB + kstep, voffB); PG8_STAGE(PG8_SA(1, 0), cA + kstep, voffA); PG8_STAGE(PG8_SB(1, 1), cB + hstep + kstep, voffB);
+        PG8_STAGE(PG8_SB(1, 0), cB + kstepB, voffB); PG8_STAGE(PG8_SA(1, 0), cA + kstepA, voffA); PG8_STAGE(PG8_SB(1, 1), cB + hstep + kstepB, voffB);
         PG8_WAIT_V(6); PG8_BAR;
     } else {
         PG8_STAGE(PG8_SB(0, 0), cB, voffB); PG8_STAGE(PG8_SA(0, 0), cA, voffA); PG8_STAGE(PG8_SB(0, 1), cB + hstep, voffB); PG8_STAGE(PG8_SA(0, 1), cA + hstep, voffA);
         if (wr == 1) PG8_BAR;
         PG8_WAIT_V(4); PG8_BAR;
-        PG8_STAGE(PG8_SB(1, 0), cB + kstep, voffB); PG8_STAGE(PG8_SA(1, 0), cA + kstep, voffA); PG8_STAGE(PG8_SB(1, 1), cB + hstep + kstep, voffB);
+        PG8_STAGE(PG8_SB(1, 0), cB + kstepB, voffB); PG8_STAGE(PG8_SA(1, 0), cA + kstepA, voffA); PG8_STAGE(PG8_SB(1, 1), cB + hstep + kstepB, voffB);
         PG8_WAIT_V(6); PG8_BAR;
     }
     for (;;) {
@@ -152,9 +153,9 @@
         const char* nA = has_next ? (const char*)g.A + (size_t)nxt.pm * tstep : cA; const char* nB = has_next ? (const char*)g.Bt + (size_t)nxt.pn * tstep : cB;
         for (int t = 0; t < nt; t += 2) {
             const bool last = (t == nt - 2);
-            const char* a1 = cA + (size_t)(t + 1) * kstep;
-            const char* a2 = last ? nA : cA + (size_t)(t + 2) * kstep; const char* b2 = last ? nB : cB + (size_t)(t + 2) * kstep;
-            const char* a3 = a2 + kstep; const char* b3 = b2 + kstep;
+            const char* a1 = cA + (size_t)(t + 1) * kstepA;
+            const char* a2 = last ? nA : cA + (size_t)(t + 2) * kstepA; const char* b2 = last ? nB : cB + (size_t)(t + 2) * kstepB;
+            const char* a3 = a2 + kstepA; const char* b3 = b2 + kstepB;
             if (last && has_next) S.a_ready(nxt);
             if constexpr (SP2) {
             PG8_LDB(B0, 0, 0); PG8_LDB(B1, 0, 1); PG8_SCHED; PG8_LDA(At, 0, 0); PG8_STAGE(PG8_SA(1, 1), a1 + hstep, voffA);
@@ -214,6 +215,8 @@
 }
 }
 using pg8::Unit;
+DI int inv_perm32(int x) { return 16 * ((x >> 2) & 1) + 4 * (x >> 3) + (x & 3); }
+DI size_t tiled_off(int r, int c, int K) { return ((((size_t)(r >> 4) * (K >> 5) + (c >> 5)) << 9) + ((r & 15) << 5) + (c & 31)); }
 
 DI float row_rstd16(const float* ssq, int row, int fq) {
     const f32x4 a = *(const f32x4*)(ssq + (size_t)row * 16 + fq * 4);
@@ -281,7 +284,7 @@
 #pragma unroll
                     for (int i = 0; i < 4; ++i) { const float a = fmaxf(v0[i], 0.f), b = fmaxf(v1[i], 0.f); v0[i] = a * a; v1[i] = b * b; }
                     u32x4 w; w.x = pk2(v0[0], v0[1]); w.y = pk2(v0[2], v0[3]); w.z = pk2(v1[0], v1[1]); w.w = pk2(v1[2], v1[3]);
-                    *(u32x4*)(hff + (size_t)row * FF + col) = w;
+                    *(u32x4*)(hff + tiled_off(row, col, FF)) = w;
                 }
             }
     }
@@ -336,14 +339,18 @@
     for (int task = bid; task < (N >> 4); task += G) {
         const int n0 = task * 16;
         f32x4 acc0 = {0.f, 0.f, 0.f, 0.f}, acc1 = {0.f, 0.f, 0.f, 0.f}; float ss0 = 0.f, ss1 = 0.f;
-        const bf16* wrow = Wt + (size_t)(n0 + r16) * K + wave * ksl + quad * 8;
+        float pre_[4] = {0.f, 0.f, 0.f, 0.f};
+        if (tid < 128) { const int rt = tid >> 6, l = tid & 63, p_ = n0 + (l & 15), col = (p_ & ~31) + pg8::perm32(p_ & 31);
+#pragma unroll
+            for (int i = 0; i < 4; ++i) pre_[i] = E.pre(rt * 16 + (l >> 4) * 4 + i, col); }
+        const unsigned woff = (unsigned)(((task * (K >> 5) + wave * KS) << 10) + r16 * 64 + quad * 16);
         const bf16* a0 = A + (size_t)r16 * lda + wave * ksl + quad * 8; const bf16* a1 = a0 + (size_t)16 * lda;
 #pragma unroll
         for (int k0 = 0; k0 < KS; k0 += 8) {
             constexpr int NB = (KS < 8) ? KS : 8;
             bf16x8 bq[NB], x0[NB], x1[NB];
 #pragma unroll
-            for (int u = 0; u < NB; ++u) { bq[u] = *(const bf16x8*)(wrow + (k0 + u) * 32); x0[u] = *(const bf16x8*)(a0 + (k0 + u) * 32); x1[u] = *(const bf16x8*)(a1 + (k0 + u) * 32); }
+            for (int u = 0; u < NB; ++u) { bq[u] = *(const bf16x8*)((const char*)Wt + (size_t)(woff + (unsigned)((k0 + u) * 1024))); x0[u] = *(const bf16x8*)(a0 + (k0 + u) * 32); x1[u] = *(const bf16x8*)(a1 + (k0 + u) * 32); }
 #pragma unroll
             for (int u = 0; u < NB; ++u) { if (NORM) { ss0 += dot8sq(x0[u]); ss1 += dot8sq(x1[u]); } acc0 = MFMA16(x0[u], bq[u], acc0); acc1 = MFMA16(x1[u], bq[u], acc1); }
         }
@@ -355,21 +362,23 @@
 #pragma unroll
             for (int w = 0; w < 8; ++w) s += *(const f32x4*)(red + ((w * 2 + rt) * 64 + l) * 4);
 #pragma unroll
-            for (int i = 0; i < 4; ++i) { const int row = rt * 16 + (l >> 4) * 4 + i, col = n0 + (l & 15); float sc = 1.f;
+            for (int i = 0; i < 4; ++i) { const int row = rt * 16 + (l >> 4) * 4 + i, p_ = n0 + (l & 15), col = (p_ & ~31) + pg8::perm32(p_ & 31); float sc = 1.f;
                 if (NORM) { float q = 0.f;
 #pragma unroll
                     for (int w = 0; w < 8; ++w) q += sred[w * 32 + row];
                     sc = rsqrtf(q / (float)K + EPS); }
-                E(row, col, s[i] * sc); }
+                E(row, col, s[i] * sc, pre_[i]); }
         }
         __syncthreads();
     }
 }
 struct SEpiInAB { float* zs; float* o_cmp; float* o_sel;
-    DI void operator()(int row, int col, float v) const { zs[row * ABP + col] = v; if (col >= C_CMP && col < C_SEL) o_cmp[row * 256 + col - C_CMP] = v; else if (col >= C_SEL && col < C_WIN) o_sel[row * 256 + col - C_SEL] = v; } };
-struct SEpiResid { float* hs; bf16* hsb; DI void operator()(int row, int col, float v) const { const float r = hs[row * D + col] + v; hs[row * D + col] = r; hsb[row * D + col] = f2bf(r); } };
-struct SEpiFFN1 { bf16* h; DI void operator()(int row, int col, float v) const { const float a = fmaxf(v, 0.f); h[row * FF + col] = f2bf(a * a); } };
-struct SEpiInC { float* uv; DI void operator()(int row, int col, float v) const { uv[row * 2048 + col] = gelu_tanh(v); } };
+    DI float pre(int, int) const { return 0.f; }
+    DI void operator()(int row, int col, float v, float) const { zs[row * ABP + col] = v; if (col >= C_CMP && col < C_SEL) o_cmp[row * 256 + col - C_CMP] = v; else if (col >= C_SEL && col < C_WIN) o_sel[row * 256 + col - C_SEL] = v; } };
+struct SEpiResid { float* hs; bf16* hsb; DI float pre(int row, int col) const { return hs[row * D + col]; }
+    DI void operator()(int row, int col, float v, float p) const { const float r = p + v; hs[row * D + col] = r; hsb[row * D + col] = f2bf(r); } };
+struct SEpiFFN1 { bf16* h; DI float pre(int, int) const { return 0.f; } DI void operator()(int row, int col, float v, float) const { const float a = fmaxf(v, 0.f); h[row * FF + col] = f2bf(a * a); } };
+struct SEpiInC { float* uv; DI float pre(int, int) const { return 0.f; } DI void operator()(int row, int col, float v, float) const { uv[row * 2048 + col] = gelu_tanh(v); } };
 
 #define XB_TMO      128
 #define XB_XCNT(j)  (256  + 64 * (j))
@@ -432,6 +441,7 @@
     __syncthreads();
 }
 
+template <int MODE = 0>
 DI void transpose_item(const float* W, int K, int N, bf16* WT, const float* gain, float* scr, int item, int nblk, int lane) {
     const int kb = item / nblk, nb = item % nblk, k0 = 64 * kb, n0 = 64 * nb;
     const int kr = lane >> 4, nc = (lane & 15) * 4; const bool ok = (n0 + nc) < N;
@@ -445,7 +455,9 @@
 #pragma unroll
     for (int j = 0; j < 8; ++j) { const int nn = (lane >> 3) + 8 * j; const float* s = scr + (8 * c) * 68 + nn;
         u32x4 o; o.x = pk2(s[0 * 68], s[1 * 68]); o.y = pk2(s[2 * 68], s[3 * 68]); o.z = pk2(s[4 * 68], s[5 * 68]); o.w = pk2(s[6 * 68], s[7 * 68]);
-        *(u32x4*)(WT + (size_t)(n0 + nn) * K + k0 + 8 * c) = o; }
+        if (MODE == 1) { const int n_ = n0 + nn, k8 = k0 + 8 * c; *(u32x4*)(WT + ((((size_t)(n_ >> 4) * (K >> 5) + (k8 >> 5)) * 4 + ((k8 >> 3) & 3)) * 16 + (n_ & 15)) * 8) = o; }
+        else if (MODE == 2) { const int n_ = n0 + nn, p_ = (n_ & ~31) + inv_perm32(n_ & 31); *(u32x4*)(WT + tiled_off(p_, k0 + 8 * c, K)) = o; }
+        else *(u32x4*)(WT + (size_t)(n0 + nn) * K + k0 + 8 * c) = o; }
     asm volatile("s_waitcnt lgkmcnt(0)" ::: "memory");
 }
 
@@ -491,23 +503,29 @@
     constexpr int NITEMS = 2 * (I_INAB + I_OUTAB + I_INC + I_OUTC) + 4 * (I_F1 + I_F2) + 4 * I_C1;
     for (int it = gw; it < NITEMS; it += NGW) {
         int r = it;
-        if (r < 4 * I_F1) { const int l = r / I_F1; transpose_item(P.w_ffn1 + (size_t)l * D * FF, D, FF, (bf16*)(ws + WS_WF1) + (size_t)l * FF * D, P.norm_ffn + l * D, scr, r % I_F1, 64, lane); continue; } r -= 4 * I_F1;
-        if (r < 4 * I_F2) { const int l = r / I_F2; transpose_item(P.w_ffn2 + (size_t)l * FF * D, FF, D, (bf16*)(ws + WS_WF2) + (size_t)l * D * FF, nullptr, scr, r % I_F2, 16, lane); continue; } r -= 4 * I_F2;
-        if (r < 2 * I_INAB) { const int j = r / I_INAB; transpose_item(P.w_in_ab + (size_t)j * D * ABC, D, ABC, (bf16*)(ws + WS_WINAB) + (size_t)j * ABP * D, P.norm_mix + (2 * j) * D, scr, r % I_INAB, 56, lane); continue; } r -= 2 * I_INAB;
-        if (r < 2 * I_OUTAB) { const int j = r / I_OUTAB; transpose_item(P.w_out_ab + (size_t)j * D * D, D, D, (bf16*)(ws + WS_WOUTAB) + (size_t)j * D * D, nullptr, scr, r % I_OUTAB, 16, lane); continue; } r -= 2 * I_OUTAB;
-        if (r < 2 * I_INC) { const int j = r / I_INC; transpose_item(P.w_in_c + (size_t)j * D * 2048, D, 2048, (bf16*)(ws + WS_WINC) + (size_t)j * 2048 * D, P.norm_mix + (2 * j + 1) * D, scr, r % I_INC, 32, lane); continue; } r -= 2 * I_INC;
-        if (r < 2 * I_OUTC) { const int j = r / I_OUTC; transpose_item(P.w_out_c + (size_t)j * D * D, D, D, (bf16*)(ws + WS_WOUTC) + (size_t)j * D * D, nullptr, scr, r % I_OUTC, 16, lane); continue; } r -= 2 * I_OUTC;
-        { const int q = r / I_C1; transpose_item(P.cmp_w1 + (size_t)q * 2048 * 128, 2048, 128, (bf16*)(ws + WS_WC1) + (size_t)q * 128 * 2048, nullptr, scr, r % I_C1, 2, lane); }
+        if (r < 4 * I_F1) { const int l = r / I_F1; transpose_item<2>(P.w_ffn1 + (size_t)l * D * FF, D, FF, (bf16*)(ws + WS_WF1) + (size_t)l * FF * D, P.norm_ffn + l * D, scr, r % I_F1, 64, lane); continue; } r -= 4 * I_F1;
+        if (r < 4 * I_F2) { const int l = r / I_F2; transpose_item<2>(P.w_ffn2 + (size_t)l * FF * D, FF, D, (bf16*)(ws + WS_WF2) + (size_t)l * D * FF, nullptr, scr, r % I_F2, 16, lane); continue; } r -= 4 * I_F2;
+        if (r < 2 * I_INAB) { const int j = r / I_INAB; transpose_item<2>(P.w_in_ab + (size_t)j * D * ABC, D, ABC, (bf16*)(ws + WS_WINAB) + (size_t)j * ABP * D, P.norm_mix + (2 * j) * D, scr, r % I_INAB, 56, lane); continue; } r -= 2 * I_INAB;
+        if (r < 2 * I_OUTAB) { const int j = r / I_OUTAB; transpose_item<2>(P.w_out_ab + (size_t)j * D * D, D, D, (bf16*)(ws + WS_WOUTAB) + (size_t)j * D * D, nullptr, scr, r % I_OUTAB, 16, lane); continue; } r -= 2 * I_OUTAB;
+        if (r < 2 * I_INC) { const int j = r / I_INC; transpose_item<2>(P.w_in_c + (size_t)j * D * 2048, D, 2048, (bf16*)(ws + WS_WINC) + (size_t)j * 2048 * D, P.norm_mix + (2 * j + 1) * D, scr, r % I_INC, 32, lane); continue; } r -= 2 * I_INC;
+        if (r < 2 * I_OUTC) { const int j = r / I_OUTC; transpose_item<2>(P.w_out_c + (size_t)j * D * D, D, D, (bf16*)(ws + WS_WOUTC) + (size_t)j * D * D, nullptr, scr, r % I_OUTC, 16, lane); continue; } r -= 2 * I_OUTC;
+        { const int q = r / I_C1; transpose_item<1>(P.cmp_w1 + (size_t)q * 2048 * 128, 2048, 128, (bf16*)(ws + WS_WC1) + (size_t)q * 128 * 2048, nullptr, scr, r % I_C1, 2, lane); }
     }
     for (int r = (G - 1 - bid) * 8 + wave; r < 4 * I_C2; r += NGW) { const int q = r / I_C2; transpose_item(P.cmp_w2 + (size_t)q * 128 * 64, 128, 64, (bf16*)(ws + WS_WC2) + (size_t)q * 64 * 128, nullptr, scr, r % I_C2, 1, lane); }
     {
         bf16* hb = (bf16*)(ws + WS_HB); float* ssq = (float*)(ws + WS_SSQ);
-        for (int m = gw; m < MP; m += NGW) {
-            const f32x4* xr = (const f32x4*)(P.x_prompt + (size_t)m * D) + lane; float s = 0.f; u64* o8 = (u64*)(hb + (size_t)m * D) + lane;
-#pragma unroll
-            for (int j = 0; j < 4; ++j) { const f32x4 v = xr[64 * j]; s += (v.x * v.x + v.y * v.y) + (v.z * v.z + v.w * v.w); o8[64 * j] = (u64)pk2(v.x, v.y) | ((u64)pk2(v.z, v.w) << 32); }
-            s = wave_sum(s);
-            if (lane < 16) ssq[(size_t)m * 16 + lane] = (lane == 0) ? s : 0.f;
+        for (int m0 = gw; m0 < MP; m0 += 4 * NGW) {
+            f32x4 xv[4][4];
+#pragma unroll
+            for (int r = 0; r < 4; ++r) { const int m = m0 + r * NGW; if (m < MP) { const f32x4* xr = (const f32x4*)(P.x_prompt + (size_t)m * D) + lane;
+#pragma unroll
+                for (int j = 0; j < 4; ++j) xv[r][j] = xr[64 * j]; } }
+#pragma unroll
+            for (int r = 0; r < 4; ++r) { const int m = m0 + r * NGW; if (m < MP) { float s = 0.f; u64* o8 = (u64*)(hb + (size_t)m * D) + lane;
+#pragma unroll
+                for (int j = 0; j < 4; ++j) { const f32x4 v = xv[r][j]; s += (v.x * v.x + v.y * v.y) + (v.z * v.z + v.w * v.w); o8[64 * j] = (u64)pk2(v.x, v.y) | ((u64)pk2(v.z, v.w) << 32); }
+                s = wave_sum(s);
+                if (lane < 16) ssq[(size_t)m * 16 + lane] = (lane == 0) ? s : 0.f; } }
         }
     }
     { float* hs = (float*)(ws + WS_SMP + SMP_HS); bf16* hsb = (bf16*)(ws + WS_SMP + SMP_HSB); for (int i = bid * 512 + tid; i < DB * D; i += G * 512) { const float v = P.x_sample[i]; hs[i] = v; hsb[i] = f2bf(v); } }
@@ -555,22 +573,28 @@
                 if (u < 16 || tid < 256) *(u32x4*)(rowsL + row * 256 + ((ch ^ ((row >> 4) & 15)) << 4)) = w[u]; }
         }
         __syncthreads();
+        bf16x8 w2f[4][2];
+#pragma unroll
+        for (int ks = 0; ks < 4; ++ks)
+#pragma unroll
+            for (int x = 0; x < 2; ++x) w2f[ks][x] = *(const bf16x8*)(w2t + ((size_t)kv * 64 + ((wave & 1) * 2 + x) * 16 + r16) * 128 + ks * 32 + quad * 8);
+        const float cbv = cb[kv * 128 + wave * 16 + r16];
         f32x4 acc[2][2];
         for (int rp_ = 0; rp_ < ((CU_VAR == 2 && SAMPLE) ? 2 : 1); ++rp_) {
         asm volatile("" ::: "memory");
 #pragma unroll
         for (int g = 0; g < 2; ++g) { acc[g][0] = (f32x4){0.f, 0.f, 0.f, 0.f}; acc[g][1] = (f32x4){0.f, 0.f, 0.f, 0.f}; }
-        const bf16* wp = w1t + ((size_t)kv * 128 + wave * 16 + r16) * 2048 + quad * 8;
+        const bf16* wp = w1t + (size_t)kv * 128 * 2048 + (size_t)wave * 64 * 512 + lane * 8;
         bf16x8 bq[4][8];
 #pragma unroll
         for (int pb_ = 0; pb_ < 3; ++pb_)
 #pragma unroll
-            for (int u = 0; u < 8; ++u) bq[pb_][u] = *(const bf16x8*)(wp + (pb_ * 8 + u) * 32);
+            for (int u = 0; u < 8; ++u) bq[pb_][u] = *(const bf16x8*)(wp + (pb_ * 8 + u) * 512);
 #pragma unroll
         for (int bt8 = 0; bt8 < 8; ++bt8) {
             if (bt8 + 3 < 8) {
 #pragma unroll
-                for (int u = 0; u < 8; ++u) bq[(bt8 + 3) & 3][u] = *(const bf16x8*)(wp + ((bt8 + 3) * 8 + u) * 32); }
+                for (int u = 0; u < 8; ++u) bq[(bt8 + 3) & 3][u] = *(const bf16x8*)(wp + ((bt8 + 3) * 8 + u) * 512); }
 #pragma unroll
             for (int u = 0; u < 8; ++u) { const int ks = bt8 * 8 + u, r = ks >> 1, c0 = (ks & 1) * 4 + quad, sw = (r16 + (r >> 4)) & 15;
 #pragma unroll
@@ -585,13 +609,13 @@
 #pragma unroll
             for (int bt = 0; bt < 2; ++bt)
 #pragma unroll
-                for (int i = 0; i < 4; ++i) { const int h = wave * 16 + r16; hid[(g * 32 + bt * 16 + quad * 4 + i) * 136 + h] = f2bf(gelu_tanh(acc[g][bt][i] + cb[kv * 128 + h])); }
+                for (int i = 0; i < 4; ++i) { const int h = wave * 16 + r16; hid[(g * 32 + bt * 16 + quad * 4 + i) * 136 + h] = f2bf(gelu_tanh(acc[g][bt][i] + cbv)); }
         __syncthreads();
         { const int rt = wave >> 1, g2 = rt >> 1; f32x4 a2[2] = {{0.f, 0.f, 0.f, 0.f}, {0.f, 0.f, 0.f, 0.f}};
 #pragma unroll
           for (int ks = 0; ks < 4; ++ks) { const bf16x8 a = *(const bf16x8*)(hid + (rt * 16 + r16) * 136 + ks * 32 + quad * 8);
 #pragma unroll
-              for (int x = 0; x < 2; ++x) { const int ct = (wave & 1) * 2 + x; const bf16x8 bfr = *(const bf16x8*)(w2t + ((size_t)kv * 64 + ct * 16 + r16) * 128 + ks * 32 + quad * 8); a2[x] = MFMA16(a, bfr, a2[x]); } }
+              for (int x = 0; x < 2; ++x) a2[x] = MFMA16(a, w2f[ks][x], a2[x]); }
 #pragma unroll
           for (int x = 0; x < 2; ++x)
 #pragma unroll
@@ -687,6 +711,10 @@
 #pragma unroll
     for (int u = 0; u < 2; ++u) { const int idx = tid + 512 * u, t = idx >> 4, ch = idx & 15; const bf16* zr = zb + (size_t)t * ABP + h * 128 + ch * 8;
         f8[u] = *(const u32x4*)(zr + C_F); v8[u] = *(const u32x4*)(zr + C_I); q8[u] = *(const u32x4*)(zr + C_Q); }
+    f32x4 sa[4], sc4[4];
+    { const float* St = (const float*)(P.ws + WS_LT) + (size_t)unit * 16384;
+#pragma unroll
+      for (int u = 0; u < 4; ++u) { const int idx = tid + 512 * u, e = idx >> 4, ch = idx & 15; sa[u] = *(const f32x4*)(St + e * 128 + ch * 8); sc4[u] = *(const f32x4*)(St + e * 128 + ch * 8 + 4); } }
 #pragma unroll
     for (int u = 0; u < 2; ++u) { const int idx = tid + 512 * u, t = idx >> 4, ch = idx & 15;
 #pragma unroll
@@ -724,9 +752,7 @@
         }
     }
     __syncthreads();
-    { const float* St = (const float*)(P.ws + WS_LT) + (size_t)unit * 16384; f32x4 sa[4], sc4[4];
-#pragma unroll
-      for (int u = 0; u < 4; ++u) { const int idx = tid + 512 * u, e = idx >> 4, ch = idx & 15; sa[u] = *(const f32x4*)(St + e * 128 + ch * 8); sc4[u] = *(const f32x4*)(St + e * 128 + ch * 8 + 4); }
+    {
 #pragma unroll
       for (int u = 0; u < 4; ++u) { const int idx = tid + 512 * u, e = idx >> 4, ch = idx & 15;
           u32x4 w; w.x = pk2(sa[u].x, sa[u].y); w.y = pk2(sa[u].z, sa[u].w); w.z = pk2(sc4[u].x, sc4[u].y); w.w = pk2(sc4[u].z, sc4[u].w); *(u32x4*)(Sb + e * 256 + ((ch ^ (e & 15)) << 4)) = w; } }
@@ -740,6 +766,10 @@
 #pragma unroll
           for (int i = 0; i < 4; ++i) { const int t = 16 * I + quad * 4 + i, s = 16 * J + r16; att[t * 72 + s] = (s <= t) ? f2bf(a4[i]) : (bf16)0; } } }
     __syncthreads();
+    unsigned gw[8]; float h0, h1;
+    { const float* hn = P.hgrn_norm + j * 128; h0 = hn[2 * lane]; h1 = hn[2 * lane + 1];
+#pragma unroll
+      for (int i = 0; i < 8; ++i) gw[i] = *(const unsigned*)(zb + (size_t)(wave * 8 + i) * ABP + C_G + h * 128 + 2 * lane); }
     { const int I = wave >> 1; f32x4 acc[4];
 #pragma unroll
       for (int x = 0; x < 4; ++x) acc[x] = (f32x4){0.f, 0.f, 0.f, 0.f};
@@ -757,10 +787,7 @@
           for (int i = 0; i < 4; ++i) obuf[(16 * I + quad * 4 + i) * 132 + ((wave & 1) * 4 + x) * 16 + r16] = acc[x][i];
     }
     __syncthreads();
-    { const float* hn = P.hgrn_norm + j * 128; bf16* oc = (bf16*)(P.ws + WS_OC) + ((size_t)b * SEQ + c * 64) * D + h * 128;
-      const float h0 = hn[2 * lane], h1 = hn[2 * lane + 1]; unsigned gw[8];
-#pragma unroll
-      for (int i = 0; i < 8; ++i) gw[i] = *(const unsigned*)(zb + (size_t)(wave * 8 + i) * ABP + C_G + h * 128 + 2 * lane);
+    { bf16* oc = (bf16*)(P.ws + WS_OC) + ((size_t)b * SEQ + c * 64) * D + h * 128;
 #pragma unroll
       for (int i = 0; i < 8; ++i) { const int t = wave * 8 + i; const f32x2 v = *(const f32x2*)(obuf + t * 132 + 2 * lane); const float ss = wave_sum(v.x * v.x + v.y * v.y), rs = rsqrtf(ss * (1.f / 128.f) + EPS);
           *(unsigned*)(oc + (size_t)t * D + 2 * lane) = pk2(v.x * rs * h0 * siluf_(bflo(gw[i])), v.y * rs * h1 * siluf_(bfhi(gw[i]))); } }
@@ -1113,6 +1140,7 @@
     _Pragma("unroll") for(int i=0;i<4;++i) w[i]=cvtpk_s(__uint_as_float(q8[i]<<16)*C2,__uint_as_float(q8[i]&0xffff0000u)*C2);
     qr[d0]=__builtin_bit_cast(bf16x8,w); }
   const unsigned long long mkl=mrow[q0+wid*QBLK+r32];
+  const unsigned gzw=(unsigned)gz[(long)(q0+wid*QBLK+r32)*PQ];
   float mhat=0.f,l_reg=0.f;f32x16 o[2];o[0]=f32x16{};o[1]=f32x16{};f32x16 csel=f32x16{};
   const int qrel=wid*QBLK+r32;
   #define CMASK(P0,P1,t) do{int jb_=(t)-(NT-4); if(jb_>=0)cmask(P0,P1,jb_,qrel,hi);}while(0)
@@ -1211,7 +1239,7 @@
   #undef STEP
   #undef ENDW
   {auto rr=__builtin_amdgcn_permlane32_swap(__float_as_uint(l_reg),__float_as_uint(l_reg),false,false);l_reg=__uint_as_float(rr[0])+__uint_as_float(rr[1]);}
-  { const float gl=__uint_as_float((unsigned)gz[(long)(q0+wid*QBLK+r32)*PQ]<<16); const float gate=__builtin_amdgcn_rcpf(1.f+__expf(-gl));
+  { const float gl=__uint_as_float(gzw<<16); const float gate=__builtin_amdgcn_rcpf(1.f+__expf(-gl));
     if(hi==0)wsf[32+r32]=gate*__builtin_amdgcn_rcpf(fmaxf(l_reg,1e-30f)); }
   asm volatile("s_waitcnt lgkmcnt(0)":::"memory");
   float rli[16];
@@ -1261,27 +1289,35 @@
     const int t = wave * 16 + r16; u32x2 u4[8];
 #pragma unroll
     for (int mt = 0; mt < 8; ++mt) u4[mt] = *(const u32x2*)(ub + (tok0 + t) * D + gq * 128 + mt * 16 + quad * 4);
+    const bf16* wt = (const bf16*)(P.ws + WS_TRIL) + ((size_t)(jc * 8 + gq) * 128 + t) * 128 + quad * 8;
+    bf16x8 bbw[4];
+#pragma unroll
+    for (int ks = 0; ks < 4; ++ks) bbw[ks] = *(const bf16x8*)(wt + ks * 32);
+    const float bs = P.b_s[(jc * 8 + gq) * 128 + t];
+    f32x4 lgv[2], lbv[2];
+    { const f32x4* lg4 = (const f32x4*)(P.ln_c_g + jc * D + gq * 128 + (tid & 15) * 8); const f32x4* lb4 = (const f32x4*)(P.ln_c_b + jc * D + gq * 128 + (tid & 15) * 8);
+      lgv[0] = lg4[0]; lgv[1] = lg4[1]; lbv[0] = lb4[0]; lbv[1] = lb4[1]; }
     if (tid < 128) { const f32x4* p = (const f32x4*)(vstat + (tok0 + tid) * 32); float s1 = 0.f, s2 = 0.f;
 #pragma unroll
         for (int i = 0; i < 8; ++i) { const f32x4 v = p[i]; s1 += v.x + v.z; s2 += v.y + v.w; }
         const float mean = s1 * (1.f / 1024.f), var = fmaxf(s2 * (1.f / 1024.f) - mean * mean, 0.f); mu[tid] = mean; rsd[tid] = rsqrtf(var + EPS); }
     __syncthreads();
-    { const float* lg = P.ln_c_g + jc * D + gq * 128; const float* lbb = P.ln_c_b + jc * D + gq * 128;
+    {
 #pragma unroll
       for (int u = 0; u < 4; ++u) { const int idx = tid + 512 * u, s = idx >> 4, ch = idx & 15; const float mm = mu[s], rr = rsd[s]; u32x4 w;
 #pragma unroll
-          for (int i = 0; i < 4; ++i) { const int c = ch * 8 + 2 * i; w[i] = pk2((bflo(v8[u][i]) - mm) * rr * lg[c] + lbb[c], (bfhi(v8[u][i]) - mm) * rr * lg[c + 1] + lbb[c + 1]); }
+          for (int i = 0; i < 4; ++i) { const int c2 = 2 * i; w[i] = pk2((bflo(v8[u][i]) - mm) * rr * lgv[c2 >> 2][c2 & 3] + lbv[c2 >> 2][c2 & 3], (bfhi(v8[u][i]) - mm) * rr * lgv[(c2 + 1) >> 2][(c2 + 1) & 3] + lbv[(c2 + 1) >> 2][(c2 + 1) & 3]); }
           *(u32x4*)(Vr + s * 144 + ch * 8) = w; } }
     __syncthreads();
     f32x4 acc[8];
 #pragma unroll
     for (int mt = 0; mt < 8; ++mt) acc[mt] = (f32x4){0.f, 0.f, 0.f, 0.f};
-    const bf16* wt = (const bf16*)(P.ws + WS_TRIL) + ((size_t)(jc * 8 + gq) * 128 + t) * 128 + quad * 8;
     const int nks = (wave >> 1) + 1;
-    for (int ks = 0; ks < nks; ++ks) { const bf16x8 bb = *(const bf16x8*)(wt + ks * 32);
-#pragma unroll
-        for (int mt = 0; mt < 8; ++mt) { const bf16x8 a = tr_frag(Vr, 144, ks * 32, mt * 16, r16, quad); acc[mt] = MFMA16(a, bb, acc[mt]); } }
-    { const float bs = P.b_s[(jc * 8 + gq) * 128 + t]; bf16* um = (bf16*)(P.ws + WS_OC);
+#pragma unroll
+    for (int ks = 0; ks < 4; ++ks) { if (ks < nks) {
+#pragma unroll
+        for (int mt = 0; mt < 8; ++mt) { const bf16x8 a = tr_frag(Vr, 144, ks * 32, mt * 16, r16, quad); acc[mt] = MFMA16(a, bbw[ks], acc[mt]); } } }
+    { bf16* um = (bf16*)(P.ws + WS_OC);
 #pragma unroll
       for (int mt = 0; mt < 8; ++mt) { const int c = gq * 128 + mt * 16 + quad * 4;
           u32x2 w; w.x = pk2(bflo(u4[mt].x) * (acc[mt][0] + bs), bfhi(u4[mt].x) * (acc[mt][1] + bs)); w.y = pk2(bflo(u4[mt].y) * (acc[mt][2] + bs), bfhi(u4[mt].y) * (acc[mt][3] + bs));
@@ -1413,18 +1449,32 @@
     f32x4 g4[4];
 #pragma unroll
     for (int k = 0; k < 4; ++k) g4[k] = ((const f32x4*)P.norm_final)[lane + 64 * k];
-    for (int m = gw; m < MP + DB; m += NGW) {
-        f32x4 v[4]; float s = 0.f;
-        if (m < MP) { const u32x2* xr = (const u32x2*)((const bf16*)(P.ws + WS_HB) + (size_t)m * D) + lane;
-#pragma unroll
-            for (int k = 0; k < 4; ++k) { const u32x2 w = xr[64 * k]; v[k] = (f32x4){bflo(w.x), bfhi(w.x), bflo(w.y), bfhi(w.y)}; }
-        } else { const f32x4* xr = (const f32x4*)(hs + (size_t)(m - MP) * D) + lane;
-#pragma unroll
-            for (int k = 0; k < 4; ++k) v[k] = xr[64 * k]; }
-        f32x4* o = (f32x4*)((m < MP) ? P.out + O_YP + (size_t)m * D : P.out + O_YS + (size_t)(m - MP) * D) + lane;
+    const bf16* hbp = (const bf16*)(P.ws + WS_HB);
+    for (int m0 = gw; m0 < MP; m0 += 4 * NGW) {
+        u32x2 w[4][4];
+#pragma unroll
+        for (int r = 0; r < 4; ++r) { const int m = m0 + r * NGW; if (m < MP) { const u32x2* xr = (const u32x2*)(hbp + (size_t)m * D) + lane;
+#pragma unroll
+            for (int k = 0; k < 4; ++k) w[r][k] = xr[64 * k]; } }
+#pragma unroll
+        for (int r = 0; r < 4; ++r) { const int m = m0 + r * NGW; if (m < MP) { f32x4 v[4]; float s = 0.f;
+#pragma unroll
+            for (int k = 0; k < 4; ++k) v[k] = (f32x4){bflo(w[r][k].x), bfhi(w[r][k].x), bflo(w[r][k].y), bfhi(w[r][k].y)};
+#pragma unroll
+            for (int k = 0; k < 4; ++k) s += (v[k].x * v[k].x + v[k].y * v[k].y) + (v[k].z * v[k].z + v[k].w * v[k].w);
+            const float rs = rsqrtf(wave_sum(s) * (1.f / 1024.f) + EPS);
+            f32x4* o = (f32x4*)(P.out + O_YP + (size_t)m * D) + lane;
+#pragma unroll
+            for (int k = 0; k < 4; ++k) o[64 * k] = v[k] * rs * g4[k]; } }
+    }
+    for (int m = gw; m < DB; m += NGW) {
+        f32x4 v[4]; float s = 0.f; const f32x4* xr = (const f32x4*)(hs + (size_t)m * D) + lane;
+#pragma unroll
+        for (int k = 0; k < 4; ++k) v[k] = xr[64 * k];
 #pragma unroll
         for (int k = 0; k < 4; ++k) s += (v[k].x * v[k].x + v[k].y * v[k].y) + (v[k].z * v[k].z + v[k].w * v[k].w);
         const float rs = rsqrtf(wave_sum(s) * (1.f / 1024.f) + EPS);
+        f32x4* o = (f32x4*)(P.out + O_YS + (size_t)m * D) + lane;
 #pragma unroll
         for (int k = 0; k < 4; ++k) o[64 * k] = v[k] * rs * g4[k];
     }
@@ -1464,7 +1514,7 @@
 #define WGM_F 4
 #endif
 #ifndef WGM_G
-#define WGM_G 8
+#define WGM_G 16
 #endif
 #ifndef PROBE_SK
 #define PROBE_SK 0
@@ -1493,18 +1543,20 @@
                 for (int rep = 0; rep < NREP(1); ++rep) {
                 { pg8::Gemm g{hb, (const bf16*)(ws + WS_WINAB) + (size_t)j * ABP * D, MP, ABP, D}; pg8::StaticOrder S; S.init(MP, ABP, G, bid, WGM_A);
                   EpiInAB E{zb, ssq, P.out + O_CMP_P + (size_t)j * MP * 256, P.out + O_SEL_P + (size_t)j * MP * 256, P.out + O_WIN_P + (size_t)j * BATCH * 512 * 256};
-                  pg8::gemm_phase<EpiInAB, pg8::StaticOrder, true, true>(ring, g, S, E); }
+                  pg8::gemm_phase<EpiInAB, pg8::StaticOrder, true, true, false, true>(ring, g, S, E); }
                 { SEpiInAB E{zs, P.out + O_CMP_S + (size_t)j * DB * 256, P.out + O_SEL_S + (size_t)j * DB * 256};
                   skinny_gemm<true, 4, SEpiInAB>(lds, hsb, D, (const bf16*)(ws + WS_WINAB) + (size_t)j * ABP * D, ABP, bid, G, E);
                    }
                 if (rep == 0 && FILL_A) { const int rem = 896 % G;
-                    if (rem != 0 && bid >= rem && bid - rem < 1024) { const int hi_ = bid - rem; compress_unit<true>(lds, j, hi_ >> 5, (hi_ >> 1) & 15, 511, PAST, hi_ & 1, (hi_ & 1) + 1); } }
+                    if (rem != 0 && bid >= rem && bid - rem < 512) { const int u_ = bid - rem;
+#pragma unroll 1
+                        for (int kv_ = 0; kv_ < 2; ++kv_) compress_unit<true>(lds, j, u_ >> 4, u_ & 15, 511, PAST, kv_, kv_ + 1); } }
                 }
                 SEAM(pb + 0);
             }
             if (SITE(2) && IN(pb + 1)) {
                 for (int rep = 0; rep < NREP(2); ++rep) {
-                const int rem_ = 896 % G, npre = (FILL_A && rem_ != 0) ? ((G - rem_ < 1024) ? G - rem_ : 1024) : 0, NH = 1024 - npre;
+                const int rem_ = 896 % G, npre = (FILL_A && rem_ != 0) ? ((G - rem_ < 512) ? 2 * (G - rem_) : 1024) : 0, NH = 1024 - npre;
                 unsigned* qctr = (unsigned*)(get_ptrs().ws + WS_CTL) + 4096 + 64 * (4 + j * 2 + rep);
                 volatile LAS unsigned* qslot = MISC + 4;
                 unsigned nxt = 0u;
@@ -1516,15 +1568,16 @@
                     __syncthreads();
                     if (it >= NH + 736) break;
                     if (tid == 0) nxt = __hip_atomic_fetch_add(qctr, 1u, __ATOMIC_RELAXED, __HIP_MEMORY_SCOPE_AGENT);
+                    if (it < 32) { const int u = it; compress_unit<false>(lds, j, u >> 3, u & 7, 255, SEQ, 0, 2); continue; }
+                    it -= 32;
                     if (it < NH) { const int hi_ = it + npre; compress_unit<true>(lds, j, hi_ >> 5, (hi_ >> 1) & 15, 511, PAST, hi_ & 1, (hi_ & 1) + 1); continue; }
-                    it += 512 - NH;
-                    if (it < 544) { const int u = it - 512; compress_unit<false>(lds, j, u >> 3, u & 7, 255, SEQ, 0, 2); }
-                    else if (it < 672) { const int u = it - 544; hgrn_s_unit(lds, j, u >> 2, u & 3); }
+                    it += 544 - NH;
+                    if (it < 672) { const int u = it - 544; hgrn_s_unit(lds, j, u >> 2, u & 3); }
                     else if (it < 736) {
                         LOCALS
                         const f32x4* src = (const f32x4*)(P.state_win + (size_t)j * DB * 512 * 256); f32x4* dst = (f32x4*)(P.out + O_WIN_S + (size_t)j * DB * 512 * 256);
                         const int i0 = (it - 672) * 16384 + otid();
-#pragma unroll 4
+#pragma unroll 16
                         for (int q = 0; q < 32; ++q) { const int i = i0 + q * 512, c4 = i & 63, s = (i >> 6) & 511, b = i >> 15;
                             dst[i] = (s < 511) ? src[i + 64] : *(const f32x4*)(zs + (size_t)b * ABP + C_WIN + c4 * 4); } }
                     else { const int u = (it - 736) * 2; hgrn_p1_unit(lds, j, u >> 8, u & 63, (u >> 6) & 3); hgrn_p1_unit(lds, j, (u + 1) >> 8, (u + 1) & 63, ((u + 1) >> 6) & 3); }
@@ -1569,7 +1622,7 @@
                 for (int rep = 0; rep < NREP(5); ++rep) {
                 { pg8::Gemm g{hb, (const bf16*)(ws + WS_WINC) + (size_t)j * 2048 * D, MP, 2048, D}; pg8::StaticOrder S; S.init(MP, 2048, G, bid, WGM_C);
                   EpiInC E{zb, zb + (size_t)MP * D, ssq, (float*)(ws + WS_VSTAT)};
-                  pg8::gemm_phase<EpiInC, pg8::StaticOrder, true, true>(ring, g, S, E); }
+                  pg8::gemm_phase<EpiInC, pg8::StaticOrder, true, true, false, true>(ring, g, S, E); }
                 { SEpiInC E{uvs}; skinny_gemm<true, 4, SEpiInC>(lds, hsb, D, (const bf16*)(ws + WS_WINC) + (size_t)j * 2048 * D, 2048, bid, G, E); }
                 }
                 SEAM(pb + 0);
@@ -1597,10 +1650,10 @@
             LOCALS
             const bf16* wo = (L & 1) ? (const bf16*)(ws + WS_WOUTC) + (size_t)j * D * D : (const bf16*)(ws + WS_WOUTAB) + (size_t)j * D * D;
             { pg8::Gemm g{oc, wo, MP, D, D}; pg8::StaticOrder S; S.init(MP, D, G, bid, WGM_E);
-              if (NREP(7) == 2) { EpiResid E2{hb, (bf16*)(ws + WS_DUMMY + 64 * MiB), (float*)(ws + WS_DUMMY + 96 * MiB)}; pg8::gemm_phase<EpiResid, pg8::StaticOrder, true, true>(ring, g, S, E2);
+              if (NREP(7) == 2) { EpiResid E2{hb, (bf16*)(ws + WS_DUMMY + 64 * MiB), (float*)(ws + WS_DUMMY + 96 * MiB)}; pg8::gemm_phase<EpiResid, pg8::StaticOrder, true, true, false, true>(ring, g, S, E2);
                   SEpiResid E3{(float*)(ws + WS_DUMMY + 98 * MiB), (bf16*)(ws + WS_DUMMY + 99 * MiB)}; skinny_gemm<false, 4, SEpiResid>(lds, ocs, D, wo, D, bid, G, E3); }
               EpiResid E{hb, hb, ssq};
-              pg8::gemm_phase<EpiResid, pg8::StaticOrder, true, true>(ring, g, S, E); }
+              pg8::gemm_phase<EpiResid, pg8::StaticOrder, true, true, false, true>(ring, g, S, E); }
             { SEpiResid E{hs, hsb}; skinny_gemm<false, 4, SEpiResid>(lds, ocs, D, wo, D, bid, G, E); }
             SEAM(pb + 4);
         }
@@ -1609,7 +1662,7 @@
             const bf16* w1 = (const bf16*)(ws + WS_WF1) + (size_t)L * FF * D;
             for (int rep = 0; rep < NREP(8); ++rep) {
             { pg8::Gemm g{hb, w1, MP, FF, D}; pg8::StaticOrder S; S.init(MP, FF, G, bid, WGM_F); EpiFFN1 E{hff, ssq};
-              pg8::gemm_phase<EpiFFN1, pg8::StaticOrder, true, true>(ring, g, S, E); }
+              pg8::gemm_phase<EpiFFN1, pg8::StaticOrder, true, true, false, true>(ring, g, S, E); }
             { SEpiFFN1 E{hffs}; skinny_gemm<true, 4, SEpiFFN1>(lds, hsb, D, w1, FF, bid, G, E); }
             }
             SEAM(pb + 5);
@@ -1618,10 +1671,10 @@
             LOCALS
             const bf16* w2 = (const bf16*)(ws + WS_WF2) + (size_t)L * D * FF;
             { pg8::Gemm g{hff, w2, MP, D, FF}; pg8::StaticOrder S; S.init(MP, D, G, bid, WGM_G);
-              if (NREP(9) == 2) { EpiResid E2{hb, (bf16*)(ws + WS_DUMMY + 64 * MiB), (float*)(ws + WS_DUMMY + 96 * MiB)}; pg8::gemm_phase<EpiResid, pg8::StaticOrder, true, true>(ring, g, S, E2);
+              if (NREP(9) == 2) { EpiResid E2{hb, (bf16*)(ws + WS_DUMMY + 64 * MiB), (float*)(ws + WS_DUMMY + 96 * MiB)}; pg8::gemm_phase<EpiResid, pg8::StaticOrder, true, true, true, true>(ring, g, S, E2);
                   SEpiResid E3{(float*)(ws + WS_DUMMY + 98 * MiB), (bf16*)(ws + WS_DUMMY + 99 * MiB)}; skinny_gemm<false, 16, SEpiResid>(lds, hffs, FF, w2, D, bid, G, E3); }
               EpiResid E{hb, hb, ssq};
-              pg8::gemm_phase<EpiResid, pg8::StaticOrder, true, true>(ring, g, S, E); }
+              pg8::gemm_phase<EpiResid, pg8::StaticOrder, true, true, true, true>(ring, g, S, E); }
             { SEpiResid E{hs, hsb}; skinny_gemm<false, 16, SEpiResid>(lds, hffs, FF, w2, D, bid, G, E); }
             SEAM(pb + 6);
         }
```

Measured after the change: 2.620 ms. -4.3%, faster.
